# Performance work log

Hardware: AMD Instinct MI355X
Metric: run time of the kernel (lower is better)

The kernel has to match this reference:

```python
"""Hybrid diffusion / flow-matching backbone block over latent tokens.

DEPTH layers, each: adaLN-modulated RMSNorm -> ONE combined input projection whose
columns are partitioned among four parallel head groups (HGRN2 | retention |
gated DeltaNet | S5), all bidirectional -> concatenation over head groups -> ONE
output projection -> gated residual; then adaLN-modulated RMSNorm -> squared-ReLU
MLP -> gated residual. Context tokens are an un-noised prefix through the same
weights (modulated by c_ctx, reading only context); each latent scan starts from
the same direction's final context state. Final RMSNorm on the latent stream.

Inputs: x (BATCH, SEQ, D_MODEL), c (BATCH, D_MODEL), ctx (BATCH, CTX_LEN, D_MODEL),
c_ctx (D_MODEL,), per-layer parameters stacked on a leading DEPTH axis.
Output: (BATCH, SEQ, D_MODEL).
"""
import jax, jax.numpy as jnp
from jax import lax
import numpy as np

D_MODEL = 1024
BATCH = 8
SEQ = 4096
DEPTH = 2

CTX_LEN = 256
GRID_W = 64
D_GROUP = D_MODEL // 4
HG_HEADS = 4
HG_DK = D_GROUP // HG_HEADS
HG_DV = D_GROUP // HG_HEADS
HG_CHUNK = 16
RET_HEADS = 4
RET_DK = D_GROUP // RET_HEADS
RET_DV = D_GROUP // RET_HEADS
RET_CHUNK = 64
ROPE_BASE = 10000.0
GDN_HEADS = 4
GDN_DK = D_GROUP // GDN_HEADS
GDN_DV = D_GROUP // GDN_HEADS
GDN_CHUNK = 64
CONV_K = 3
S5_GROUP = 16
S5_GROUPS = D_GROUP // S5_GROUP
S5_STATE = 64
D_FF = 4 * D_MODEL
N_MOD = 6
EPS = 1e-6
LB_FLOOR = 1e-30
IN_SIZES = (D_GROUP, D_GROUP, D_GROUP, 2 * D_GROUP,
            D_GROUP, D_GROUP, D_GROUP, D_GROUP,
            3 * D_GROUP, D_GROUP, 2 * GDN_HEADS, 2 * GDN_HEADS,
            D_GROUP)
D_IN = sum(IN_SIZES)


F32 = jnp.float32


def rmsnorm(x, g):
    xf = x.astype(F32)
    return xf * lax.rsqrt(jnp.mean(xf * xf, axis=-1, keepdims=True) + EPS) * g.astype(F32)


def split_heads(a, h):
    return a.reshape(a.shape[:-1] + (h, a.shape[-1] // h))


def flip_t(a):
    return jnp.flip(a, axis=1)


def to_chunks(a, c):
    b, t = a.shape[:2]
    a = a.reshape((b, t // c, c) + a.shape[2:])
    return jnp.moveaxis(a, (1, 3), (0, 2))


def from_chunks(a):
    a = jnp.moveaxis(a, (0, 2), (1, 3))
    return a.reshape((a.shape[0], a.shape[1] * a.shape[2]) + a.shape[3:])


def gated_head_norm(o, gate, g):
    y = o * lax.rsqrt(jnp.mean(o * o, axis=-1, keepdims=True) + EPS)
    if g is not None:
        y = y * g.astype(F32)
    return y.reshape(gate.shape) * jax.nn.silu(gate)


def l2norm(a):
    return a * lax.rsqrt(jnp.sum(a * a, axis=-1, keepdims=True) + EPS)


def bidirectional_prefix_scan(core, ctx_seq, lat_seq, par, s0):
    '''core(seq_args, par_args, init) -> (out, final_state).
    ctx_seq / lat_seq / par: (forward, backward) tuples of argument tuples.
    Context scans start from s0; each latent scan starts from its direction's final context state.'''
    outs_c, outs_l = [], []
    for d in range(2):
        tf = (lambda a: a) if d == 0 else flip_t
        oc, s_ctx = core(tuple(tf(a) for a in ctx_seq[d]), par[d], s0)
        ol, _ = core(tuple(tf(a) for a in lat_seq[d]), par[d], s_ctx)
        outs_c.append(tf(oc))
        outs_l.append(tf(ol))
    return outs_c[0] + outs_c[1], outs_l[0] + outs_l[1]


def gla_chunked(seq, par, s0):
    q, v, log_f = seq
    k = -jnp.expm1(log_f)
    bsz, t, h, _ = q.shape
    c = HG_CHUNK
    q, k, v, b = (to_chunks(a, c) for a in (q, k, v, log_f))
    b = jnp.cumsum(b, axis=3)
    tri = jnp.tril(jnp.ones((c, c), bool))[:, :, None]
    diff = b[..., :, None, :] - b[..., None, :, :]
    decay = jnp.where(tri, jnp.exp(jnp.minimum(diff, 0.0)), 0.0)
    attn = jnp.einsum('nbhik,nbhjk,nbhijk->nbhij', q, k, decay)
    o_intra = jnp.einsum('nbhij,nbhjv->nbhiv', attn, v)
    q_dec = q * jnp.exp(b)
    k_dec = k * jnp.exp(b[..., -1:, :] - b)
    c_dec = jnp.exp(b[..., -1, :])
    kv = jnp.einsum('nbhjk,nbhjv->nbhkv', k_dec, v)

    def step(s, xs):
        kv_n, cd_n = xs
        return s * cd_n[..., None] + kv_n, s

    s_fin, s_prev = lax.scan(step, s0, (kv, c_dec))
    o = o_intra + jnp.einsum('nbhik,nbhkv->nbhiv', q_dec, s_prev)
    return from_chunks(o), s_fin


def forget_log(f_raw, lb):
    return jnp.logaddexp(jnp.log(jnp.maximum(lb, LB_FLOOR)) + jax.nn.log_sigmoid(-f_raw),
                         jax.nn.log_sigmoid(f_raw))


def hgrn2_mixer(pc, pl, lb, norm_g):
    def prep(p):
        q, i, g, f = p
        q = split_heads(jax.nn.silu(q), HG_HEADS) * HG_DK ** -0.5
        v = split_heads(i, HG_HEADS)
        f_dir = jnp.split(f, 2, axis=-1)
        seqs = tuple((q, v, split_heads(forget_log(f_dir[d], lb[d]), HG_HEADS)) for d in range(2))
        return seqs, g
    sc, gc = prep(pc)
    sl, gl = prep(pl)
    s0 = jnp.zeros((pc[0].shape[0], HG_HEADS, HG_DK, HG_DV), F32)
    oc, ol = bidirectional_prefix_scan(gla_chunked, sc, sl, ((), ()), s0)
    return gated_head_norm(oc, gc, norm_g), gated_head_norm(ol, gl, norm_g)


def rope(x, pos):
    half = x.shape[-1] // 2
    inv = ROPE_BASE ** (-jnp.arange(half, dtype=F32) / half)
    ang = pos.astype(F32)[:, None] * inv[None, :]
    cos = jnp.cos(ang)[None, :, None, :]
    sin = jnp.sin(ang)[None, :, None, :]
    x1, x2 = x[..., :half], x[..., half:]
    return jnp.concatenate([x1 * cos - x2 * sin, x1 * sin + x2 * cos], axis=-1)


def retention_chunked(seq, par, s0):
    q, k, v = seq
    (log_g,) = par
    c = RET_CHUNK
    q, k, v = (to_chunks(a, c) for a in (q, k, v))
    idx = jnp.arange(c, dtype=F32)
    lg = log_g[:, None]
    rel = idx[:, None] - idx[None, :]
    dmat = jnp.where(rel >= 0, jnp.exp(jnp.maximum(rel, 0.0)[None] * lg[..., None]), 0.0)
    attn = jnp.einsum('nbhik,nbhjk->nbhij', q, k) * dmat
    o_intra = jnp.einsum('nbhij,nbhjv->nbhiv', attn, v)
    q_dec = jnp.exp((idx + 1.0)[None, :] * lg)
    k_dec = jnp.exp((c - 1.0 - idx)[None, :] * lg)
    c_dec = jnp.exp(c * log_g)
    kv = jnp.einsum('nbhjk,hj,nbhjv->nbhkv', k, k_dec, v)

    def step(s, kv_n):
        return s * c_dec[:, None, None] + kv_n, s

    s_fin, s_prev = lax.scan(step, s0, kv)
    o = o_intra + jnp.einsum('nbhik,hi,nbhkv->nbhiv', q, q_dec, s_prev)
    return from_chunks(o), s_fin


def retention_mixer(pc, pl, log_gamma, pos_c, pos_l):
    def prep(p, pos):
        q, k, v, g = p
        q = rope(split_heads(q, RET_HEADS), pos)
        k = rope(split_heads(k, RET_HEADS), pos) * RET_DK ** -0.5
        s = (q, k, split_heads(v, RET_HEADS))
        return (s, s), g
    sc, gc = prep(pc, pos_c)
    sl, gl = prep(pl, pos_l)
    s0 = jnp.zeros((pc[0].shape[0], RET_HEADS, RET_DK, RET_DV), F32)
    par = ((log_gamma[0],), (log_gamma[1],))
    oc, ol = bidirectional_prefix_scan(retention_chunked, sc, sl, par, s0)
    return gated_head_norm(oc, gc, None), gated_head_norm(ol, gl, None)


def gated_delta_chunked(seq, par, s0):
    c = GDN_CHUNK
    q, k, v, log_a, beta = (to_chunks(a, c) for a in seq)
    dv = v.shape[-1]
    g = jnp.cumsum(log_a, axis=-1)
    tri = jnp.tril(jnp.ones((c, c), bool))
    strict = jnp.tril(jnp.ones((c, c), bool), -1)
    diff = g[..., :, None] - g[..., None, :]
    lmat = jnp.where(tri, jnp.exp(jnp.minimum(diff, 0.0)), 0.0)
    kb = k * beta[..., None]
    a_mat = jnp.where(strict, jnp.einsum('nbhik,nbhjk->nbhij', kb, k) * lmat, 0.0)
    rhs = jnp.concatenate([v * beta[..., None], kb * jnp.exp(g)[..., None]], axis=-1)
    uw = lax.linalg.triangular_solve(a_mat + jnp.eye(c, dtype=F32), rhs, left_side=True, lower=True)
    u, w = uw[..., :dv], uw[..., dv:]
    qk = jnp.where(tri, jnp.einsum('nbhik,nbhjk->nbhij', q, k) * lmat, 0.0)
    q_dec = q * jnp.exp(g)[..., None]
    k_dec = k * jnp.exp(g[..., -1:] - g)[..., None]
    c_dec = jnp.exp(g[..., -1])

    def step(s, xs):
        u_n, w_n, qk_n, qd_n, kd_n, cd_n = xs
        v_new = u_n - jnp.einsum('bhck,bhkv->bhcv', w_n, s)
        o_n = jnp.einsum('bhck,bhkv->bhcv', qd_n, s) + jnp.einsum('bhij,bhjv->bhiv', qk_n, v_new)
        s = s * cd_n[..., None, None] + jnp.einsum('bhck,bhcv->bhkv', kd_n, v_new)
        return s, o_n

    s_fin, o = lax.scan(step, s0, (u, w, qk, q_dec, k_dec, c_dec))
    return from_chunks(o), s_fin


def depthwise_conv2d(x, w):
    ch = x.shape[-1]
    return lax.conv_general_dilated(x, w[:, :, None, :], window_strides=(1, 1), padding='SAME',
                                    dimension_numbers=('NHWC', 'HWIO', 'NHWC'),
                                    feature_group_count=ch)


def gdn_mixer(pc, pl, rows, conv_w, a_log, dt_bias, norm_g):
    conv_w = conv_w.astype(F32)

    def prep(p, n_rows):
        qkv, g, a, b = p
        bsz, t, ch = qkv.shape
        grid = qkv.reshape(bsz, n_rows, t // n_rows, ch)
        qkv = jax.nn.silu(depthwise_conv2d(grid, conv_w)).reshape(bsz, t, ch)
        q, k, v = jnp.split(qkv, 3, axis=-1)
        q = l2norm(split_heads(q, GDN_HEADS)) * GDN_DK ** -0.5
        k = l2norm(split_heads(k, GDN_HEADS))
        v = split_heads(v, GDN_HEADS)
        a_dir = jnp.split(a, 2, axis=-1)
        b_dir = jnp.split(b, 2, axis=-1)
        seqs = tuple((q, k, v,
                      -jnp.exp(a_log[d]) * jax.nn.softplus(a_dir[d] + dt_bias[d]),
                      jax.nn.sigmoid(b_dir[d])) for d in range(2))
        return seqs, g
    sc, gc = prep(pc, 1)
    sl, gl = prep(pl, rows)
    s0 = jnp.zeros((pc[0].shape[0], GDN_HEADS, GDN_DK, GDN_DV), F32)
    oc, ol = bidirectional_prefix_scan(gated_delta_chunked, sc, sl, ((), ()), s0)
    return gated_head_norm(oc, gc, norm_g), gated_head_norm(ol, gl, norm_g)


def s5_core(seq, par, s0):
    (u,) = seq
    lam_re, lam_im, log_dt, b_re, b_im, c_re, c_im = par
    bsz, t, _ = u.shape
    ug = u.reshape(bsz, t, S5_GROUPS, S5_GROUP)
    dt = jnp.exp(log_dt)[:, None]
    mag = jnp.exp(lam_re * dt)
    ar, ai = mag * jnp.cos(lam_im * dt), mag * jnp.sin(lam_im * dt)
    den = lam_re * lam_re + lam_im * lam_im
    nr, ni = ar - 1.0, ai
    fr = (nr * lam_re + ni * lam_im) / den
    fi = (ni * lam_re - nr * lam_im) / den
    bbr = fr[..., None] * b_re - fi[..., None] * b_im
    bbi = fr[..., None] * b_im + fi[..., None] * b_re
    xr = jnp.einsum('gpc,btgc->tbgp', bbr, ug)
    xi = jnp.einsum('gpc,btgc->tbgp', bbi, ug)
    h0r, h0i = s0
    xr = xr.at[0].add(ar * h0r - ai * h0i)
    xi = xi.at[0].add(ar * h0i + ai * h0r)
    a_r = jnp.broadcast_to(ar, (t, 1) + ar.shape)
    a_i = jnp.broadcast_to(ai, (t, 1) + ai.shape)

    def combine(e1, e2):
        a1r, a1i, b1r, b1i = e1
        a2r, a2i, b2r, b2i = e2
        return (a2r * a1r - a2i * a1i, a2r * a1i + a2i * a1r,
                a2r * b1r - a2i * b1i + b2r, a2r * b1i + a2i * b1r + b2i)

    _, _, hr, hi = lax.associative_scan(combine, (a_r, a_i, xr, xi), axis=0)
    y = jnp.einsum('gcp,tbgp->btgc', c_re, hr) - jnp.einsum('gcp,tbgp->btgc', c_im, hi)
    return y.reshape(bsz, t, D_GROUP), (hr[-1], hi[-1])


def s5_mixer(uc, ul, lam_re, lam_im, log_dt, b_re, b_im, c_re, c_im, d_skip, glu_w, glu_b):
    f = lambda a: a.astype(F32)
    par = tuple((f(lam_re[d]), f(lam_im[d]), f(log_dt[d]), f(b_re), f(b_im), f(c_re), f(c_im))
                for d in range(2))
    zero = jnp.zeros((uc.shape[0], S5_GROUPS, S5_STATE), F32)
    oc, ol = bidirectional_prefix_scan(s5_core, ((uc,), (uc,)), ((ul,), (ul,)), par, (zero, zero))

    def finish(y, u):
        y = jax.nn.gelu(y + u * f(d_skip))
        return y * jax.nn.sigmoid(y @ f(glu_w) + f(glu_b))
    return finish(oc, uc), finish(ol, ul)


def split_cols(z):
    parts = jnp.split(z.astype(F32), np.cumsum(IN_SIZES)[:-1].tolist(), axis=-1)
    hq, hi, hg, hf, rq, rk, rv, rg, gqkv, gg, ga, gb, su = parts
    return (hq, hi, hg, hf), (rq, rk, rv, rg), (gqkv, gg, ga, gb), su


def hybrid_mixer(hc, hl, rows, pos_c, pos_l, need_ctx, w_in, lb, hg_norm_g, ret_log_gamma,
                 conv_w, a_log, dt_bias, gdn_norm_g, lam_re, lam_im, log_dt, b_re, b_im,
                 c_re, c_im, d_skip, glu_w, glu_b, w_out):
    pc = split_cols(hc @ w_in)
    pl = split_cols(hl @ w_in)
    a_c, a_l = hgrn2_mixer(pc[0], pl[0], lb, hg_norm_g)
    r_c, r_l = retention_mixer(pc[1], pl[1], ret_log_gamma, pos_c, pos_l)
    g_c, g_l = gdn_mixer(pc[2], pl[2], rows, conv_w, a_log.astype(F32), dt_bias.astype(F32), gdn_norm_g)
    s_c, s_l = s5_mixer(pc[3], pl[3], lam_re, lam_im, log_dt, b_re, b_im, c_re, c_im, d_skip, glu_w, glu_b)
    y_l = jnp.concatenate([a_l, r_l, g_l, s_l], axis=-1) @ w_out.astype(F32)
    y_c = jnp.concatenate([a_c, r_c, g_c, s_c], axis=-1) @ w_out.astype(F32) if need_ctx else None
    return y_c, y_l


def modulation(cvec, w, b):
    m = jax.nn.silu(cvec.reshape(-1, cvec.shape[-1]).astype(F32)) @ w.astype(F32) + b.astype(F32)
    return jnp.split(m[:, None, :], N_MOD, axis=-1)


def modulate(h, shift, scale):
    return h * (1.0 + scale) + shift


def sqrelu_mlp(h, w1, w2):
    return jnp.square(jax.nn.relu(h @ w1.astype(F32))) @ w2.astype(F32)


def setup_inputs(seed: int = 0) -> dict:
    key = jax.random.key(seed)
    ks = jax.random.split(key, 32)
    L, D, G, P = DEPTH, D_MODEL, S5_GROUPS, S5_STATE

    def nrm(k, shape, s=1.0):
        return s * jax.random.normal(k, shape, F32)

    ret_logit = jnp.log(2.0 ** (5.0 + jnp.arange(RET_HEADS, dtype=F32)) - 1.0)
    lo, hi = float(np.log(1e-3)), float(np.log(1e-1))
    gdn_dt = jnp.exp(jax.random.uniform(ks[16], (L, 2, GDN_HEADS), F32, lo, hi))
    return {
        'x': nrm(ks[0], (BATCH, SEQ, D)),
        'c': nrm(ks[1], (BATCH, D)),
        'ctx': nrm(ks[2], (BATCH, CTX_LEN, D)),
        'c_ctx': nrm(ks[3], (D,)),
        'mod_w': nrm(ks[4], (L, D, N_MOD * D), 0.5 * D ** -0.5),
        'mod_b': nrm(ks[5], (L, N_MOD * D), 0.02),
        'norm1_g': 1.0 + nrm(ks[6], (L, D), 0.02),
        'norm2_g': 1.0 + nrm(ks[7], (L, D), 0.02),
        'w_in': nrm(ks[8], (L, D, D_IN), D ** -0.5),
        'hgrn_lb_logits': nrm(ks[9], (L, 2, D_GROUP), 0.1),
        'hgrn_norm_g': 1.0 + nrm(ks[10], (L, HG_DV), 0.02),
        'ret_decay_logit': ret_logit + nrm(ks[11], (L, 2, RET_HEADS), 0.05),
        'gdn_conv_w': nrm(ks[12], (L, CONV_K, CONV_K, 3 * D_GROUP), 1.0 / CONV_K),
        'gdn_a_log': jnp.log(jax.random.uniform(ks[13], (L, 2, GDN_HEADS), F32, 1.0, 16.0)),
        'gdn_dt_bias': gdn_dt + jnp.log(-jnp.expm1(-gdn_dt)),
        'gdn_norm_g': 1.0 + nrm(ks[14], (L, GDN_DV), 0.02),
        's5_lam_re': -0.5 + nrm(ks[15], (L, 2, G, P), 0.01),
        's5_lam_im': jnp.pi * jnp.arange(P, dtype=F32) + nrm(ks[17], (L, 2, G, P), 0.01),
        's5_log_dt': jax.random.uniform(ks[18], (L, 2, G), F32, lo, hi),
        's5_b_re': nrm(ks[19], (L, G, P, S5_GROUP), (2 * S5_GROUP) ** -0.5),
        's5_b_im': nrm(ks[20], (L, G, P, S5_GROUP), (2 * S5_GROUP) ** -0.5),
        's5_c_re': nrm(ks[21], (L, G, S5_GROUP, P), P ** -0.5),
        's5_c_im': nrm(ks[22], (L, G, S5_GROUP, P), P ** -0.5),
        's5_d': nrm(ks[23], (L, D_GROUP)),
        's5_glu_w': nrm(ks[24], (L, D_GROUP, D_GROUP), D_GROUP ** -0.5),
        's5_glu_b': nrm(ks[25], (L, D_GROUP), 0.02),
        'w_out': nrm(ks[26], (L, D, D), D ** -0.5),
        'mlp_w1': nrm(ks[27], (L, D, D_FF), D ** -0.5),
        'mlp_w2': nrm(ks[28], (L, D_FF, D), D_FF ** -0.5),
        'final_norm_g': 1.0 + nrm(ks[29], (D,), 0.02),
    }


def reference(x, c, ctx, c_ctx, mod_w, mod_b, norm1_g, norm2_g, w_in, hgrn_lb_logits, hgrn_norm_g,
              ret_decay_logit, gdn_conv_w, gdn_a_log, gdn_dt_bias, gdn_norm_g, s5_lam_re, s5_lam_im,
              s5_log_dt, s5_b_re, s5_b_im, s5_c_re, s5_c_im, s5_d, s5_glu_w, s5_glu_b, w_out,
              mlp_w1, mlp_w2, final_norm_g):
    t_lat, t_ctx = x.shape[1], ctx.shape[1]
    rows = t_lat // GRID_W
    pos_c = jnp.arange(t_ctx)
    pos_l = t_ctx + jnp.arange(t_lat)
    sm = jax.nn.softmax(hgrn_lb_logits.astype(F32), axis=0)
    lbs = jnp.cumsum(sm, axis=0) - sm[:1]
    for l in range(DEPTH):
        need_ctx = l < DEPTH - 1
        ml = modulation(c, mod_w[l], mod_b[l])
        mc = modulation(c_ctx, mod_w[l], mod_b[l])
        hl = modulate(rmsnorm(x, norm1_g[l]), ml[0], ml[1])
        hc = modulate(rmsnorm(ctx, norm1_g[l]), mc[0], mc[1])
        y_c, y_l = hybrid_mixer(
            hc, hl, rows, pos_c, pos_l, need_ctx, w_in[l].astype(F32), lbs[l], hgrn_norm_g[l],
            jax.nn.log_sigmoid(ret_decay_logit[l].astype(F32)), gdn_conv_w[l], gdn_a_log[l],
            gdn_dt_bias[l], gdn_norm_g[l], s5_lam_re[l], s5_lam_im[l], s5_log_dt[l], s5_b_re[l],
            s5_b_im[l], s5_c_re[l], s5_c_im[l], s5_d[l], s5_glu_w[l], s5_glu_b[l], w_out[l])
        x = x + (ml[2] * y_l).astype(x.dtype)
        h2 = modulate(rmsnorm(x, norm2_g[l]), ml[3], ml[4])
        x = x + (ml[5] * sqrelu_mlp(h2, mlp_w1[l], mlp_w2[l])).astype(x.dtype)
        if need_ctx:
            ctx = ctx + (mc[2] * y_c).astype(ctx.dtype)
            h2c = modulate(rmsnorm(ctx, norm2_g[l]), mc[3], mc[4])
            ctx = ctx + (mc[5] * sqrelu_mlp(h2c, mlp_w1[l], mlp_w2[l])).astype(ctx.dtype)
    return rmsnorm(x, final_norm_g).astype(x.dtype)
```

## Files before the change

kernel.hip:

```cpp
#include <hip/hip_runtime.h>
#include <hip/hip_cooperative_groups.h>
#include <cstdio>
#include <cstdint>
namespace cg = cooperative_groups;

#ifndef MK_MULTI
#define MK_MULTI 0
#endif

#define LAS __attribute__((address_space(3)))
typedef unsigned short bf16_t;
typedef short bf16x8 __attribute__((ext_vector_type(8)));
typedef float f32x4 __attribute__((ext_vector_type(4)));
typedef float f32x2 __attribute__((ext_vector_type(2)));
typedef unsigned u32x4 __attribute__((ext_vector_type(4)));
typedef unsigned u32x2 __attribute__((ext_vector_type(2)));

constexpr int NB = 8, TLAT = 4096, TCTX = 256, DM = 1024, DEPTH = 2, DG = 256, DIN = 3600, NZ = 3584, DFF = 4096;
constexpr int MCTX = NB * TCTX, MLAT = NB * TLAT, MALL = MCTX + MLAT;
constexpr int TSEQ = TCTX + TLAT;
constexpr float EPS = 1e-6f;
constexpr int ZC_HQ = 0, ZC_HI = 256, ZC_HG = 512, ZC_HF = 768, ZC_RQ = 1280, ZC_RK = 1536, ZC_RV = 1792, ZC_RG = 2048, ZC_GQKV = 2304, ZC_GG = 3072, ZC_SU = 3328;

constexpr size_t SZ_WIN = (size_t)NZ * DM * 2, SZ_WOUT = (size_t)DM * DM * 2, SZ_W1 = (size_t)DFF * DM * 2, SZ_W2 = (size_t)DM * DFF * 2, SZ_GLU = (size_t)DG * DG * 2, SZ_WAB = 16 * DM * 4;
constexpr size_t SZ_WL = SZ_WIN + SZ_WOUT + SZ_W1 + SZ_W2 + SZ_GLU + SZ_WAB;
constexpr size_t WS_W = 0;
constexpr size_t WS_MOD = WS_W + 2 * SZ_WL;
constexpr size_t WS_ROPE = WS_MOD + (size_t)2 * 9 * 6144 * 4;
constexpr size_t WS_LB = WS_ROPE + (size_t)TSEQ * 32 * 2 * 4;
constexpr size_t WS_S5P = WS_LB + 4096;
constexpr size_t WS_XC = WS_S5P + (size_t)2 * 2 * 16 * 64 * 34 * 4;
constexpr size_t WS_AB = WS_XC + (size_t)MCTX * DM * 4;
constexpr size_t WS_HB = WS_AB + (size_t)MALL * 16 * 4;
constexpr size_t WS_Z = WS_HB + (size_t)MALL * DM * 2;
constexpr size_t WS_OF = WS_Z + (size_t)MALL * NZ * 2;
constexpr size_t WS_OB = WS_OF + (size_t)MALL * DM * 2;
constexpr size_t WS_END = WS_OB + (size_t)MALL * DM * 2;
constexpr size_t WS_CTL = WS_END;
constexpr size_t CTL_BYTES = 16384;
constexpr size_t WS_TOTAL = WS_CTL + CTL_BYTES;
constexpr size_t WS_U = WS_Z;
static_assert(WS_U + (size_t)MALL * DFF * 2 <= WS_END, "U overlay");
static_assert(WS_MOD % 256 == 0 && WS_ROPE % 256 == 0 && WS_S5P % 256 == 0 && WS_XC % 256 == 0 && WS_AB % 256 == 0 && WS_HB % 256 == 0 && WS_Z % 256 == 0 && WS_OF % 256 == 0, "align");

constexpr int LDS_BYTES = 147456;
constexpr int NSP = 11, NPHASE = 2 + 2 * NSP;

struct Params {
    const float* in[30];
    float* out;
    unsigned char* ws;
    int ph_lo, ph_hi;
};
typedef const __attribute__((address_space(4))) Params* KP;
struct TC { int tid, bid, G; };

__device__ __forceinline__ unsigned f2bf(float f) { unsigned u = __builtin_bit_cast(unsigned, f); return (u + 0x7fffu + ((u >> 16) & 1u)) >> 16; }
__device__ __forceinline__ unsigned pk2(float lo, float hi) { return f2bf(lo) | (f2bf(hi) << 16); }
__device__ __forceinline__ float bflo(unsigned w) { return __builtin_bit_cast(float, w << 16); }
__device__ __forceinline__ float bfhi(unsigned w) { return __builtin_bit_cast(float, w & 0xffff0000u); }
__device__ __forceinline__ float wave_sum(float v) {
#pragma unroll
    for (int o = 1; o < 64; o <<= 1) v += __shfl_xor(v, o);
    return v;
}
__device__ __forceinline__ float quad_sum(float x) {
    x += __builtin_bit_cast(float, __builtin_amdgcn_mov_dpp(__builtin_bit_cast(int, x), 0xB1, 0xf, 0xf, true));
    x += __builtin_bit_cast(float, __builtin_amdgcn_mov_dpp(__builtin_bit_cast(int, x), 0x4E, 0xf, 0xf, true));
    return x;
}
__device__ __forceinline__ float sigmoidf_(float x) { return __builtin_amdgcn_rcpf(1.0f + __builtin_amdgcn_exp2f(-1.4426950408889634f * x)); }
__device__ __forceinline__ float siluf_(float x) { return x / (1.0f + __expf(-x)); }
__device__ __forceinline__ float gelu_tanh(float x) { const float u = 0.7978845608028654f * (x + 0.044715f * x * x * x); return 0.5f * x * (1.0f + tanhf(u)); }
__device__ __forceinline__ float reduce16(float (&p)[16], int lane) {
    bool b = (lane & 32) != 0;
#pragma unroll
    for (int i = 0; i < 8; ++i) { const float keep = b ? p[i + 8] : p[i], send = b ? p[i] : p[i + 8]; p[i] = keep + __shfl_xor(send, 32); }
    b = (lane & 16) != 0;
#pragma unroll
    for (int i = 0; i < 4; ++i) { const float keep = b ? p[i + 4] : p[i], send = b ? p[i] : p[i + 4]; p[i] = keep + __shfl_xor(send, 16); }
    b = (lane & 8) != 0;
#pragma unroll
    for (int i = 0; i < 2; ++i) { const float keep = b ? p[i + 2] : p[i], send = b ? p[i] : p[i + 2]; p[i] = keep + __shfl_xor(send, 8); }
    b = (lane & 4) != 0;
    { const float keep = b ? p[1] : p[0], send = b ? p[0] : p[1]; p[0] = keep + __shfl_xor(send, 4); }
    p[0] += __shfl_xor(p[0], 2); p[0] += __shfl_xor(p[0], 1);
    return p[0];
}
__device__ __forceinline__ int seq_row(int b, int d, int j) {
    if (j < TCTX) return b * TCTX + (d ? (TCTX - 1 - j) : j);
    const int t = j - TCTX; return MCTX + b * TLAT + (d ? (TLAT - 1 - t) : t);
}

namespace pg8 {
constexpr int BM = 256, BK = 64, HALF = 128, HTB = HALF * BK * 2, STAGE_BYTES = 8 * HTB, NXCD = 8, WGM = 8;
__host__ __device__ __forceinline__ int lds_byte(int r, int c) { const int st = (r >> 4) * 2 + (c >> 5), rr = r & 15, cc = c & 31, ob = rr * 64 + cc * 2; return st * 1024 + (ob ^ (((ob >> 9) & 1) << 5)); }
__host__ __device__ __forceinline__ void stage_rc(int b, int& R, int& C) { const int st = b / 1024, sb = b % 1024, swz = sb ^ (((sb >> 9) & 1) << 5); R = (st >> 1) * 16 + swz / 64; C = (st & 1) * 32 + (swz % 64) / 2; }
__host__ __device__ __forceinline__ int perm32(int rho) { const int n = rho >> 4, i = rho & 15; return 8 * (i >> 2) + 4 * n + (i & 3); }
struct Unit { int pm, pn; };
struct Gemm { const bf16_t* A; const bf16_t* Bt; int M, N, K, lda; };
struct StaticOrder {
    int nM, nN, nwg, G, c;
    __device__ void init(int M, int N, int G_, int c_) { nM = M / BM; nN = N / BM; nwg = nM * nN; G = G_; c = c_; }
    __device__ bool next(int i, Unit& u) const {
        const long L = (long)i * G + c; if (L >= nwg) return false;
        int wgid = (int)L; { const int q = nwg / NXCD, r = nwg % NXCD, xcd = wgid % NXCD, off = wgid / NXCD; wgid = (xcd < r ? xcd * (q + 1) : r * (q + 1) + (xcd - r) * q) + off; }
        const int nig = WGM * nN, gid = wgid / nig, fm = gid * WGM, gsz = (nM - fm) < WGM ? (nM - fm) : WGM;
        u.pm = fm + ((wgid % nig) % gsz); u.pn = (wgid % nig) / gsz; return true;
    }
};
template <class Epi>
__device__ __forceinline__ void gemm_phase(const TC tc, LAS unsigned char* lds, const Gemm g, const StaticOrder& S, const Epi& E) {
    const int tid = tc.tid, wid = __builtin_amdgcn_readfirstlane(tid >> 6), lane = tid & 63, wr = wid >> 2, wc = wid & 3, fr = lane & 15, fq = lane >> 4;
    const int K = g.K, nt = K / BK, lda = g.lda;
    unsigned voffA[2], voffB[2];
#pragma unroll
    for (int i = 0; i < 2; ++i) { int R, C; stage_rc(tid * 16 + i * 8192, R, C); const int Rb = Epi::PERM ? ((R & ~31) + perm32(R & 31)) : R;
        voffA[i] = (unsigned)(R * lda + C) * 2u; voffB[i] = (unsigned)(Rb * K + C) * 2u; }
    const size_t kstep = (size_t)(BK * 2);
    const size_t hstepA = (size_t)HALF * lda * 2, hstepB = (size_t)HALF * K * 2;
    const size_t tstepA = 2 * hstepA, tstepB = 2 * hstepB;
    const unsigned ldsw = (unsigned)wid * 1024u;
    const int aoff = lds_byte(wr * 64 + fr, fq * 8), boff = lds_byte(wc * 32 + fr, fq * 8);
#define PG8_SA(b, h) (((b) * 2 + (h)) * HTB)
#define PG8_SB(b, h) ((4 + (b) * 2 + (h)) * HTB)
#define PG8_STAGE(bufoff, gbase, voff) do { _Pragma("unroll") for (int _i = 0; _i < 2; ++_i) \
        __builtin_amdgcn_global_load_lds((const unsigned*)((const char*)(gbase) + (voff)[_i]), (LAS unsigned*)(lds + (bufoff) + ldsw + _i * 8192), 16, 0, 0); } while (0)
#define PG8_LDA(dst, b, h) do { _Pragma("unroll") for (int m = 0; m < 4; ++m) _Pragma("unroll") for (int k = 0; k < 2; ++k) dst[m][k] = *(const LAS bf16x8*)(lds + PG8_SA(b, h) + aoff + m * 2048 + k * 1024); } while (0)
#define PG8_LDB(dst, b, h) do { _Pragma("unroll") for (int n = 0; n < 2; ++n) _Pragma("unroll") for (int k = 0; k < 2; ++k) dst[n][k] = *(const LAS bf16x8*)(lds + PG8_SB(b, h) + boff + n * 2048 + k * 1024); } while (0)
#define PG8_MMA(ai, bj, At, Bt) do { __builtin_amdgcn_s_setprio(1); _Pragma("unroll") for (int m = 0; m < 4; ++m) _Pragma("unroll") for (int n = 0; n < 2; ++n) _Pragma("unroll") for (int k = 0; k < 2; ++k) \
        acc[ai][bj][m][n] = __builtin_amdgcn_mfma_f32_16x16x32_bf16(Bt[n][k], At[m][k], acc[ai][bj][m][n], 0, 0, 0); __builtin_amdgcn_s_setprio(0); } while (0)
#define PG8_WAIT_V(n) asm volatile("s_waitcnt vmcnt(" #n ")" ::: "memory")
#define PG8_WAIT_L(n) asm volatile("s_waitcnt lgkmcnt(" #n ")" ::: "memory")
#define PG8_BAR __builtin_amdgcn_s_barrier()
#define PG8_SCHED __builtin_amdgcn_sched_barrier(0)
    Unit cur, nxt; int ui = 0;
    if (!S.next(0, cur)) return;
    f32x4 acc[2][2][4][2];
#pragma unroll
    for (int a = 0; a < 2; ++a)
#pragma unroll
        for (int b = 0; b < 2; ++b)
#pragma unroll
            for (int m = 0; m < 4; ++m)
#pragma unroll
                for (int n = 0; n < 2; ++n) acc[a][b][m][n] = (f32x4){0.f, 0.f, 0.f, 0.f};
    bf16x8 At[4][2], B0[2][2], B1[2][2];
    const char* cA = (const char*)g.A + (size_t)cur.pm * tstepA; const char* cB = (const char*)g.Bt + (size_t)cur.pn * tstepB;
    PG8_STAGE(PG8_SB(0, 0), cB, voffB); PG8_STAGE(PG8_SB(0, 1), cB + hstepB, voffB); PG8_STAGE(PG8_SA(0, 0), cA, voffA); PG8_STAGE(PG8_SA(0, 1), cA + hstepA, voffA);
    if (wr == 1) PG8_BAR;
    PG8_WAIT_V(2); PG8_BAR;
    PG8_STAGE(PG8_SB(1, 0), cB + kstep, voffB); PG8_STAGE(PG8_SA(1, 0), cA + kstep, voffA); PG8_STAGE(PG8_SB(1, 1), cB + hstepB + kstep, voffB);
    PG8_WAIT_V(6); PG8_BAR;
    for (;;) {
        const bool has_next = S.next(ui + 1, nxt);
        const char* nA = has_next ? (const char*)g.A + (size_t)nxt.pm * tstepA : cA; const char* nB = has_next ? (const char*)g.Bt + (size_t)nxt.pn * tstepB : cB;
        for (int t = 0; t < nt; t += 2) {
            const bool last = (t == nt - 2);
            const char* a1 = cA + (size_t)(t + 1) * kstep;
            const char* a2 = last ? nA : cA + (size_t)(t + 2) * kstep; const char* b2 = last ? nB : cB + (size_t)(t + 2) * kstep;
            const char* a3 = a2 + kstep; const char* b3 = b2 + kstep;
            PG8_LDB(B0, 0, 0); PG8_LDB(B1, 0, 1); PG8_SCHED; PG8_LDA(At, 0, 0); PG8_STAGE(PG8_SA(1, 1), a1 + hstepA, voffA);
            PG8_WAIT_V(8); PG8_WAIT_L(0); PG8_BAR; PG8_MMA(0, 0, At, B0); PG8_MMA(0, 1, At, B1); PG8_BAR; PG8_SCHED;
            PG8_LDA(At, 0, 1); PG8_STAGE(PG8_SB(0, 0), b2, voffB); PG8_STAGE(PG8_SB(0, 1), b2 + hstepB, voffB); PG8_STAGE(PG8_SA(0, 0), a2, voffA);
            PG8_WAIT_V(8); PG8_WAIT_L(0); PG8_BAR; PG8_MMA(1, 0, At, B0); PG8_MMA(1, 1, At, B1); PG8_BAR; PG8_SCHED;
            PG8_LDB(B0, 1, 0); PG8_LDB(B1, 1, 1); PG8_SCHED; PG8_LDA(At, 1, 0); PG8_STAGE(PG8_SA(0, 1), a2 + hstepA, voffA);
            PG8_WAIT_V(8); PG8_WAIT_L(0); PG8_BAR; PG8_MMA(0, 0, At, B0); PG8_MMA(0, 1, At, B1); PG8_BAR; PG8_SCHED;
            PG8_LDA(At, 1, 1); PG8_STAGE(PG8_SB(1, 0), b3, voffB); PG8_STAGE(PG8_SB(1, 1), b3 + hstepB, voffB); PG8_STAGE(PG8_SA(1, 0), a3, voffA);
            PG8_WAIT_V(8); PG8_WAIT_L(0); PG8_BAR; PG8_MMA(1, 0, At, B0); PG8_MMA(1, 1, At, B1); PG8_BAR; PG8_SCHED;
        }
        if (wr == 0) PG8_BAR;
        E(acc, cur, wr, wc, fr, fq);
        if (!has_next) break;
#pragma unroll
        for (int a = 0; a < 2; ++a)
#pragma unroll
            for (int b = 0; b < 2; ++b)
#pragma unroll
                for (int m = 0; m < 4; ++m)
#pragma unroll
                    for (int n = 0; n < 2; ++n) acc[a][b][m][n] = (f32x4){0.f, 0.f, 0.f, 0.f};
        cur = nxt; cA = nA; cB = nB; ++ui;
        if (wr == 1) PG8_BAR;
    }
    PG8_WAIT_V(0);
    PG8_BAR;
#undef PG8_SA
#undef PG8_SB
#undef PG8_STAGE
#undef PG8_LDA
#undef PG8_LDB
#undef PG8_MMA
#undef PG8_WAIT_V
#undef PG8_WAIT_L
#undef PG8_BAR
#undef PG8_SCHED
}

template <int ACT> struct EpiBf {
    static constexpr bool PERM = true;
    bf16_t* O; int ldc;
    __device__ __forceinline__ void operator()(const f32x4 (&acc)[2][2][4][2], const Unit& u, int wr, int wc, int fr, int fq) const {
        const int row0 = u.pm * BM + wr * 64 + fr, col0 = u.pn * BM + wc * 32 + 8 * fq;
#pragma unroll
        for (int ai = 0; ai < 2; ++ai)
#pragma unroll
            for (int m = 0; m < 4; ++m) { bf16_t* rowp = O + (size_t)(row0 + ai * HALF + m * 16) * ldc + col0;
#pragma unroll
                for (int bj = 0; bj < 2; ++bj) { f32x4 v0 = acc[ai][bj][m][0], v1 = acc[ai][bj][m][1];
                    if (ACT == 1) {
#pragma unroll
                        for (int e = 0; e < 4; ++e) { const float a = fmaxf(v0[e], 0.f), b = fmaxf(v1[e], 0.f); v0[e] = a * a; v1[e] = b * b; } }
                    u32x4 w; w.x = pk2(v0[0], v0[1]); w.y = pk2(v0[2], v0[3]); w.z = pk2(v1[0], v1[1]); w.w = pk2(v1[2], v1[3]);
                    *(u32x4*)(rowp + bj * HALF) = w; } }
    }
};
struct EpiRes {
    static constexpr bool PERM = false;
    const float* in_lat; const float* in_ctx; float* out_lat; float* out_ctx; const float* gate; int pm_off;
    __device__ __forceinline__ void operator()(const f32x4 (&acc)[2][2][4][2], const Unit& u, int wr, int wc, int fr, int fq) const {
        const int gpm = u.pm + pm_off;
        const float* rin; float* rout; int v;
        if (gpm < 8) { rin = in_ctx + (size_t)gpm * 256 * DM; rout = out_ctx + (size_t)gpm * 256 * DM; v = 8; }
        else { rin = in_lat + (size_t)(gpm - 8) * 256 * DM; rout = out_lat + (size_t)(gpm - 8) * 256 * DM; v = (gpm - 8) >> 4; }
        const int col0 = u.pn * BM + wc * 32 + 4 * fq;
        const float* gp = gate + (size_t)v * 6144 + col0;
        f32x4 gv[2][2];
#pragma unroll
        for (int bj = 0; bj < 2; ++bj)
#pragma unroll
            for (int n = 0; n < 2; ++n) gv[bj][n] = *(const f32x4*)(gp + bj * HALF + n * 16);
#pragma unroll
        for (int ai = 0; ai < 2; ++ai)
#pragma unroll
            for (int m = 0; m < 4; ++m) { const size_t off = (size_t)(ai * HALF + wr * 64 + m * 16 + fr) * DM + col0;
#pragma unroll
                for (int bj = 0; bj < 2; ++bj)
#pragma unroll
                    for (int n = 0; n < 2; ++n) { const f32x4 x = *(const f32x4*)(rin + off + bj * HALF + n * 16); *(f32x4*)(rout + off + bj * HALF + n * 16) = x + gv[bj][n] * acc[ai][bj][m][n]; }
                asm volatile("" ::: "memory"); }
    }
};
}

__device__ __forceinline__ void transpose_item(const float* W, int ldw, int c0, int K, bf16_t* WT, int nblk, LAS float* scr, int item, int lane) {
    const int kb = item / nblk, nb = item % nblk, k0 = 64 * kb, n0 = 32 * nb;
#pragma unroll 8
    for (int i = 0; i < 32; ++i) { const int kk = 2 * i + (lane >> 5); scr[kk * 33 + (lane & 31)] = W[(size_t)(k0 + kk) * ldw + c0 + n0 + (lane & 31)]; }
    asm volatile("s_waitcnt lgkmcnt(0)" ::: "memory");
    const int c = lane & 7;
#pragma unroll
    for (int j = 0; j < 4; ++j) { const int n = (lane >> 3) + 8 * j; const LAS float* s = scr + (8 * c) * 33 + n;
        u32x4 o; o.x = pk2(s[0 * 33], s[1 * 33]); o.y = pk2(s[2 * 33], s[3 * 33]); o.z = pk2(s[4 * 33], s[5 * 33]); o.w = pk2(s[6 * 33], s[7 * 33]);
        *(u32x4*)(WT + (size_t)(n0 + n) * K + k0 + 8 * c) = o; }
    asm volatile("s_waitcnt lgkmcnt(0)" ::: "memory");
}

__device__ __forceinline__ void phase_prologue(const TC tc, KP P, LAS unsigned char* lds) {
    const int tid = tc.tid, lane = tid & 63, wave = tid >> 6;
    const int G = tc.G, gw = tc.bid * 8 + wave, NGW = G * 8;
    unsigned char* ws = P->ws;
    {
        LAS float* scr = (LAS float*)(lds + wave * 8704);
        constexpr int I_IN_A = 16 * 104, I_IN_B = 16 * 8, I_OUT = 16 * 32, I_1 = 16 * 128, I_2 = 64 * 32, I_G = 4 * 8;
        constexpr int I_L = I_IN_A + I_IN_B + I_OUT + I_1 + I_2 + I_G;
        for (int it = gw; it < 2 * I_L; it += NGW) {
            const int l = it / I_L; int r = it % I_L;
            unsigned char* wl = ws + WS_W + (size_t)l * SZ_WL;
            bf16_t* win = (bf16_t*)wl; bf16_t* wout = (bf16_t*)(wl + SZ_WIN); bf16_t* w1 = (bf16_t*)(wl + SZ_WIN + SZ_WOUT); bf16_t* w2 = (bf16_t*)(wl + SZ_WIN + SZ_WOUT + SZ_W1);
            bf16_t* wg = (bf16_t*)(wl + SZ_WIN + SZ_WOUT + SZ_W1 + SZ_W2);
            if (r < I_IN_A) { transpose_item(P->in[8] + (size_t)l * DM * DIN, DIN, 0, DM, win, 104, scr, r, lane); continue; } r -= I_IN_A;
            if (r < I_IN_B) { transpose_item(P->in[8] + (size_t)l * DM * DIN, DIN, 3344, DM, win + (size_t)3328 * DM, 8, scr, r, lane); continue; } r -= I_IN_B;
            if (r < I_OUT) { transpose_item(P->in[26] + (size_t)l * DM * DM, DM, 0, DM, wout, 32, scr, r, lane); continue; } r -= I_OUT;
            if (r < I_1) { transpose_item(P->in[27] + (size_t)l * DM * DFF, DFF, 0, DM, w1, 128, scr, r, lane); continue; } r -= I_1;
            if (r < I_2) { transpose_item(P->in[28] + (size_t)l * DFF * DM, DM, 0, DFF, w2, 32, scr, r, lane); continue; } r -= I_2;
            transpose_item(P->in[24] + (size_t)l * DG * DG, DG, 0, DG, wg, 8, scr, r, lane);
        }
    }
    const int gt = tc.bid * 512 + tid, NGT = G * 512;
    for (int i = gt; i < 2 * 16 * DM; i += NGT) { const int l = i / (16 * DM), c = (i / DM) % 16, k = i % DM;
        ((float*)(ws + WS_W + (size_t)l * SZ_WL + SZ_WL - SZ_WAB))[c * DM + k] = P->in[8][(size_t)l * DM * DIN + (size_t)k * DIN + 3328 + c]; }
    for (int i = gt; i < TSEQ * 32; i += NGT) { const int pos = i >> 5, f = i & 31;
        const float inv = powf(10000.0f, -(float)f / 32.0f); const float ang = (float)pos * inv; float s, c; sincosf(ang, &s, &c);
        ((f32x2*)(ws + WS_ROPE))[i] = (f32x2){c, s}; }
    for (int i = gt; i < 2 * DG; i += NGT) { const float a = P->in[9][i], b = P->in[9][2 * DG + i]; const float mx = fmaxf(a, b), ea = expf(a - mx), eb = expf(b - mx);
        float* lb = (float*)(ws + WS_LB); lb[i] = 0.f; lb[2 * DG + i] = eb / (ea + eb); }
    for (int i = gt; i < 2 * 2 * 16 * 64; i += NGT) { const int p = i & 63, g = (i >> 6) & 15, d = (i >> 10) & 1, l = i >> 11;
        const float lr = P->in[16][i], li = P->in[17][i]; const float dt = expf(P->in[18][(l * 2 + d) * 16 + g]);
        const float mag = expf(lr * dt); float sn, cs; sincosf(li * dt, &sn, &cs); const float ar = mag * cs, ai = mag * sn;
        const float den = lr * lr + li * li, nr = ar - 1.0f, ni = ai; const float fr = (nr * lr + ni * li) / den, fi = (ni * lr - nr * li) / den;
        float* o = (float*)(ws + WS_S5P) + (size_t)i * 34; o[0] = ar; o[1] = ai;
        const float* bre = P->in[19] + ((size_t)(l * 16 + g) * 64 + p) * 16; const float* bim = P->in[20] + ((size_t)(l * 16 + g) * 64 + p) * 16;
        for (int c = 0; c < 16; ++c) { o[2 + c] = fr * bre[c] - fi * bim[c]; o[18 + c] = fr * bim[c] + fi * bre[c]; } }
    __syncthreads();
    {
        LAS float* sc = (LAS float*)lds;
        LAS float* red = (LAS float*)(lds + 36864);
        for (int i = tid; i < 9 * DM; i += 512) { const int v = i >> 10, k = i & 1023; const float x = v < 8 ? P->in[1][v * DM + k] : P->in[3][k]; sc[i] = siluf_(x); }
        __syncthreads();
        for (int item = tc.bid; item < 2 * 96; item += G) {
            const int l = item / 96, cg0 = (item % 96) * 64;
            const int c4 = (tid & 15) * 4, kl = tid >> 4;
            const float* W = P->in[4] + (size_t)l * DM * 6144 + cg0 + c4;
            f32x4 a[9];
#pragma unroll
            for (int v = 0; v < 9; ++v) a[v] = (f32x4){0.f, 0.f, 0.f, 0.f};
            for (int k = kl; k < DM; k += 32) { const f32x4 w = *(const f32x4*)(W + (size_t)k * 6144);
#pragma unroll
                for (int v = 0; v < 9; ++v) a[v] += w * sc[v * DM + k]; }
#pragma unroll
            for (int v = 0; v < 9; ++v) *(LAS f32x4*)(red + kl * 576 + v * 64 + c4) = a[v];
            __syncthreads();
            for (int o = tid; o < 576; o += 512) { float s = 0.f; for (int q = 0; q < 32; ++q) s += red[q * 576 + o];
                const int v = o >> 6, c = cg0 + (o & 63);
                ((float*)(ws + WS_MOD))[((size_t)l * 9 + v) * 6144 + c] = s + P->in[5][l * 6144 + c]; }
            __syncthreads();
        }
    }
}

__device__ __forceinline__ void phase_norm(const TC tc, KP P, LAS unsigned char* lds, int l, int which, const float* src_lat, const float* src_ctx, int r0, bool do_ab) {
    const int tid = tc.tid, lane = tid & 63, wave = tid >> 6;
    const int gw = tc.bid * 8 + wave, NGW = tc.G * 8;
    unsigned char* ws = P->ws;
    LAS float* wab = (LAS float*)lds;
    if (do_ab) { const float* src = (const float*)(ws + WS_W + (size_t)l * SZ_WL + SZ_WL - SZ_WAB);
        for (int i = tid; i < 16 * DM / 4; i += 512) ((LAS f32x4*)wab)[i] = ((const f32x4*)src)[i];
        __syncthreads(); }
    const float* gvec = P->in[which ? 7 : 6] + l * DM;
    const float* mod = (const float*)(ws + WS_MOD) + (size_t)l * 9 * 6144;
    bf16_t* H = (bf16_t*)(ws + WS_HB);
    float* AB = (float*)(ws + WS_AB);
    for (int r = r0 + gw; r < MALL; r += NGW) {
        const float* xrow; int v;
        if (r < MCTX) { xrow = src_ctx + (size_t)r * DM; v = 8; } else { xrow = src_lat + (size_t)(r - MCTX) * DM; v = (r - MCTX) >> 12; }
        const float* sh = mod + (size_t)v * 6144 + (which ? 3 : 0) * DM; const float* scl = mod + (size_t)v * 6144 + (which ? 4 : 1) * DM;
        f32x4 x[4]; float ss = 0.f;
#pragma unroll
        for (int j = 0; j < 4; ++j) { x[j] = ((const f32x4*)xrow)[j * 64 + lane]; ss += (x[j].x * x[j].x + x[j].y * x[j].y) + (x[j].z * x[j].z + x[j].w * x[j].w); }
        const float rstd = rsqrtf(wave_sum(ss) * (1.0f / DM) + EPS);
#pragma unroll
        for (int j = 0; j < 4; ++j) { const f32x4 g = ((const f32x4*)gvec)[j * 64 + lane], s1 = ((const f32x4*)scl)[j * 64 + lane], s0 = ((const f32x4*)sh)[j * 64 + lane];
            x[j] = x[j] * rstd * g * (1.0f + s1) + s0;
            u32x2 w; w.x = pk2(x[j].x, x[j].y); w.y = pk2(x[j].z, x[j].w);
            ((u32x2*)(H + (size_t)r * DM))[j * 64 + lane] = w; }
        if (do_ab) {
#pragma unroll 1
            for (int cq = 0; cq < 4; ++cq) {
                float p[4];
#pragma unroll
                for (int c = 0; c < 4; ++c) { float a = 0.f;
#pragma unroll
                    for (int j = 0; j < 4; ++j) { const f32x4 w = *(const LAS f32x4*)(wab + (cq * 4 + c) * DM + (j * 64 + lane) * 4); a += (x[j].x * w.x + x[j].y * w.y) + (x[j].z * w.z + x[j].w * w.w); }
                    p[c] = a; }
                bool bb = (lane & 32) != 0;
                { const float k0 = bb ? p[2] : p[0], s0 = bb ? p[0] : p[2], k1 = bb ? p[3] : p[1], s1 = bb ? p[1] : p[3]; p[0] = k0 + __shfl_xor(s0, 32); p[1] = k1 + __shfl_xor(s1, 32); }
                bb = (lane & 16) != 0;
                { const float k0 = bb ? p[1] : p[0], s0 = bb ? p[0] : p[1]; p[0] = k0 + __shfl_xor(s0, 16); }
                float tot = p[0];
                tot += __shfl_xor(tot, 8); tot += __shfl_xor(tot, 4); tot += __shfl_xor(tot, 2); tot += __shfl_xor(tot, 1);
                if ((lane & 15) == 0) { const int c = cq * 4 + 2 * ((lane >> 5) & 1) + ((lane >> 4) & 1);
                    float o;
                    if (c < 8) { const int d = c >> 2, h = c & 3; const float xx = tot + P->in[14][(l * 2 + d) * 4 + h]; const float sp = xx > 20.f ? xx : log1pf(expf(xx));
                        o = -expf(P->in[13][(l * 2 + d) * 4 + h]) * sp; }
                    else o = 1.0f / (1.0f + expf(-tot));
                    AB[(size_t)r * 16 + c] = o; }
            }
        }
    }
}

__device__ __forceinline__ void phase_mixpre(const TC tc, KP P, int l) {
    const int tid = tc.tid, lane = tid & 63, wave = tid >> 6;
    const int gw = tc.bid * 8 + wave, NGW = tc.G * 8;
    unsigned char* ws = P->ws;
    bf16_t* Z = (bf16_t*)(ws + WS_Z);
    bf16_t* QC = (bf16_t*)(ws + WS_HB);
    const float* lb = (const float*)(ws + WS_LB) + l * 2 * DG;
    const f32x2* rope = (const f32x2*)(ws + WS_ROPE);
    const float* cw = P->in[12] + (size_t)l * 9 * 768;
    for (int r = gw; r < MALL; r += NGW) {
        bf16_t* zr = Z + (size_t)r * NZ;
        int pos, b, s; bool isctx = r < MCTX;
        if (isctx) { b = r >> 8; s = r & 255; pos = s; } else { b = (r - MCTX) >> 12; s = (r - MCTX) & 4095; pos = TCTX + s; }
        { u32x2 w = ((u32x2*)(zr + ZC_HQ))[lane];
          w.x = pk2(siluf_(bflo(w.x)) * 0.125f, siluf_(bfhi(w.x)) * 0.125f); w.y = pk2(siluf_(bflo(w.y)) * 0.125f, siluf_(bfhi(w.y)) * 0.125f);
          ((u32x2*)(zr + ZC_HQ))[lane] = w; }
        { u32x4 w = ((u32x4*)(zr + ZC_HF))[lane]; const int c0 = lane * 8; unsigned* pw = (unsigned*)&w;
#pragma unroll
          for (int e = 0; e < 4; ++e) { const int c = c0 + 2 * e;
              const float f0 = bflo(pw[e]), f1 = bfhi(pw[e]);
              const float l0 = fmaxf(lb[c], 1e-30f), l1 = fmaxf(lb[c + 1], 1e-30f);
              const float s0 = 1.0f / (1.0f + expf(-f0)), s1 = 1.0f / (1.0f + expf(-f1));
              pw[e] = pk2(logf(l0 * (1.0f - s0) + s0), logf(l1 * (1.0f - s1) + s1)); }
          ((u32x4*)(zr + ZC_HF))[lane] = w; }
        {
#pragma unroll
          for (int qk = 0; qk < 2; ++qk) { bf16_t* base = zr + (qk ? ZC_RK : ZC_RQ) + (lane >> 4) * 64 + (lane & 15) * 2;
              const unsigned w1 = *(const unsigned*)base, w2 = *(const unsigned*)(base + 32);
              const f32x2 cs0 = rope[pos * 32 + (lane & 15) * 2], cs1 = rope[pos * 32 + (lane & 15) * 2 + 1];
              const float sc = qk ? 0.125f : 1.0f;
              const float a0 = bflo(w1), a1 = bfhi(w1), b0 = bflo(w2), b1 = bfhi(w2);
              *(unsigned*)base = pk2((a0 * cs0.x - b0 * cs0.y) * sc, (a1 * cs1.x - b1 * cs1.y) * sc);
              *(unsigned*)(base + 32) = pk2((a0 * cs0.y + b0 * cs0.x) * sc, (a1 * cs1.y + b1 * cs1.x) * sc); } }
        {
            float acc[3][4];
#pragma unroll
            for (int g = 0; g < 3; ++g)
#pragma unroll
                for (int e = 0; e < 4; ++e) acc[g][e] = 0.f;
            const int gx = isctx ? s : (s & 63), gy = isctx ? 0 : (s >> 6), W = isctx ? TCTX : 64, Hh = isctx ? 1 : 64;
#pragma unroll
            for (int dy = 0; dy < 3; ++dy) { const int yy = gy + dy - 1; if (yy < 0 || yy >= Hh) continue;
#pragma unroll
                for (int dx = 0; dx < 3; ++dx) { const int xx = gx + dx - 1; if (xx < 0 || xx >= W) continue;
                    const int rr = r + (dy - 1) * 64 + (dx - 1);
                    const bf16_t* zn = Z + (size_t)rr * NZ + ZC_GQKV + lane * 4; const float* wp = cw + (dy * 3 + dx) * 768 + lane * 4;
#pragma unroll
                    for (int g = 0; g < 3; ++g) { const u32x2 w = *(const u32x2*)(zn + g * 256); const f32x4 k = *(const f32x4*)(wp + g * 256);
                        acc[g][0] += bflo(w.x) * k.x; acc[g][1] += bfhi(w.x) * k.y; acc[g][2] += bflo(w.y) * k.z; acc[g][3] += bfhi(w.y) * k.w; } } }
#pragma unroll
            for (int g = 0; g < 3; ++g) {
#pragma unroll
                for (int e = 0; e < 4; ++e) acc[g][e] = siluf_(acc[g][e]);
                if (g < 2) { float ss = (acc[g][0] * acc[g][0] + acc[g][1] * acc[g][1]) + (acc[g][2] * acc[g][2] + acc[g][3] * acc[g][3]);
                    ss += __shfl_xor(ss, 1); ss += __shfl_xor(ss, 2); ss += __shfl_xor(ss, 4); ss += __shfl_xor(ss, 8);
                    const float rn = rsqrtf(ss + EPS) * (g == 0 ? 0.125f : 1.0f);
#pragma unroll
                    for (int e = 0; e < 4; ++e) acc[g][e] *= rn; }
                u32x2 w; w.x = pk2(acc[g][0], acc[g][1]); w.y = pk2(acc[g][2], acc[g][3]);
                *(u32x2*)(QC + (size_t)r * 768 + g * 256 + lane * 4) = w; }
        }
    }
}

constexpr int TB = 32, NBATCH = TSEQ / TB;
constexpr int CH_ARR = TB * 64 * 4;
constexpr int CH_BUF = 4 * CH_ARR + 256;
constexpr int CH_OS = 2 * CH_BUF;
static_assert(CH_OS + 2 * CH_ARR <= LDS_BYTES, "chain LDS");

template <int KIND>
__device__ __forceinline__ void chain_matrix(const TC tc, KP P, LAS unsigned char* lds, int l, int chain) {
    const int tid = tc.tid, lane = tid & 63, wave = tid >> 6;
    const int b = chain >> 3, h = (chain >> 1) & 3, d = chain & 1;
    unsigned char* ws = P->ws;
    const bf16_t* Z = (const bf16_t*)(ws + WS_Z);
    const bf16_t* QC = (const bf16_t*)(ws + WS_HB);
    const float* AB = (const float*)(ws + WS_AB);
    bf16_t* O = (bf16_t*)(ws + (d ? WS_OB : WS_OF));
    const int ocol = KIND * 256 + h * 64;
    const bool loader = wave >= 4;
    const int lt = tid - 256, ltok = lt >> 3, lseg = lt & 7;
    float gam = 0.f;
    if (KIND == 1) gam = 1.0f / (1.0f + expf(-P->in[11][(l * 2 + d) * 4 + h]));
    auto load = [&](int n, int bi) {
        const int row = seq_row(b, d, n * TB + ltok);
        LAS float* base = (LAS float*)(lds + bi * CH_BUF) + ltok * 64 + lseg * 8;
        u32x4 q, k, v;
        if (KIND == 0) { const bf16_t* zr = Z + (size_t)row * NZ + h * 64 + lseg * 8; q = *(const u32x4*)(zr + ZC_HQ); k = *(const u32x4*)(zr + ZC_HF + d * 256); v = *(const u32x4*)(zr + ZC_HI); }
        else if (KIND == 1) { const bf16_t* zr = Z + (size_t)row * NZ + h * 64 + lseg * 8; q = *(const u32x4*)(zr + ZC_RQ); k = *(const u32x4*)(zr + ZC_RK); v = *(const u32x4*)(zr + ZC_RV); }
        else { const bf16_t* qr = QC + (size_t)row * 768 + h * 64 + lseg * 8; q = *(const u32x4*)qr; k = *(const u32x4*)(qr + 256); v = *(const u32x4*)(qr + 512);
            if (lseg == 0) { LAS float* sc = (LAS float*)(lds + bi * CH_BUF + 4 * CH_ARR); sc[ltok * 2] = expf(AB[(size_t)row * 16 + d * 4 + h]); sc[ltok * 2 + 1] = AB[(size_t)row * 16 + 8 + d * 4 + h]; } }
        const unsigned* pq = (const unsigned*)&q; const unsigned* pk = (const unsigned*)&k; const unsigned* pv = (const unsigned*)&v;
#pragma unroll
        for (int e = 0; e < 4; ++e) {
            base[2 * e] = bflo(pq[e]); base[2 * e + 1] = bfhi(pq[e]);
            base[3 * TB * 64 + 2 * e] = bflo(pv[e]); base[3 * TB * 64 + 2 * e + 1] = bfhi(pv[e]);
            if (KIND == 0) { const float l0 = bflo(pk[e]), l1 = bfhi(pk[e]); const float f0 = expf(l0), f1 = expf(l1);
                base[TB * 64 + 2 * e] = f0; base[TB * 64 + 2 * e + 1] = f1; base[2 * TB * 64 + 2 * e] = -expm1f(l0); base[2 * TB * 64 + 2 * e + 1] = -expm1f(l1); }
            else { base[TB * 64 + 2 * e] = bflo(pk[e]); base[TB * 64 + 2 * e + 1] = bfhi(pk[e]); }
        }
    };
    auto store = [&](int n, int bi) {
        const int row = seq_row(b, d, n * TB + ltok);
        const LAS float* os = (const LAS float*)(lds + CH_OS + bi * CH_ARR) + ltok * 64 + lseg * 8;
        u32x4 w; w.x = pk2(os[0], os[1]); w.y = pk2(os[2], os[3]); w.z = pk2(os[4], os[5]); w.w = pk2(os[6], os[7]);
        *(u32x4*)(O + (size_t)row * DM + ocol + lseg * 8) = w;
    };
    float S[16];
#pragma unroll
    for (int i = 0; i < 16; ++i) S[i] = 0.f;
    const int vl = lane >> 2, kg = lane & 3, vcol = (wave & 3) * 16 + vl;
    if (loader) load(0, 0);
    __syncthreads();
    for (int n = 0; n < NBATCH; ++n) {
        if (loader) { if (n + 1 < NBATCH) load(n + 1, (n + 1) & 1); if (n >= 1) store(n - 1, (n - 1) & 1); }
        else {
            const LAS float* A0 = (const LAS float*)(lds + (n & 1) * CH_BUF);
            const LAS float* sc = (const LAS float*)(lds + (n & 1) * CH_BUF + 4 * CH_ARR);
            LAS float* os = (LAS float*)(lds + CH_OS + (n & 1) * CH_ARR);
#pragma unroll 2
            for (int tt = 0; tt < TB; ++tt) {
                const LAS float* a = A0 + tt * 64 + kg * 16;
                float q[16], k[16];
#pragma unroll
                for (int i = 0; i < 4; ++i) { const f32x4 t4 = *(const LAS f32x4*)(a + 4 * i); q[4 * i] = t4.x; q[4 * i + 1] = t4.y; q[4 * i + 2] = t4.z; q[4 * i + 3] = t4.w; }
#pragma unroll
                for (int i = 0; i < 4; ++i) { const f32x4 t4 = *(const LAS f32x4*)(a + TB * 64 + 4 * i); k[4 * i] = t4.x; k[4 * i + 1] = t4.y; k[4 * i + 2] = t4.z; k[4 * i + 3] = t4.w; }
                const float vv = A0[3 * TB * 64 + tt * 64 + vcol];
                float o = 0.f;
                if (KIND == 0) {
                    float kk[16];
#pragma unroll
                    for (int i = 0; i < 4; ++i) { const f32x4 t4 = *(const LAS f32x4*)(a + 2 * TB * 64 + 4 * i); kk[4 * i] = t4.x; kk[4 * i + 1] = t4.y; kk[4 * i + 2] = t4.z; kk[4 * i + 3] = t4.w; }
#pragma unroll
                    for (int i = 0; i < 16; ++i) { S[i] = k[i] * S[i] + kk[i] * vv; o += q[i] * S[i]; }
                } else if (KIND == 1) {
#pragma unroll
                    for (int i = 0; i < 16; ++i) { S[i] = gam * S[i] + k[i] * vv; o += q[i] * S[i]; }
                } else {
                    const float alpha = sc[tt * 2], beta = sc[tt * 2 + 1];
                    float r = 0.f;
#pragma unroll
                    for (int i = 0; i < 16; ++i) r += k[i] * S[i];
                    r = quad_sum(r);
                    const float c = beta * (vv - alpha * r);
#pragma unroll
                    for (int i = 0; i < 16; ++i) { S[i] = alpha * S[i] + k[i] * c; o += q[i] * S[i]; }
                }
                o = quad_sum(o);
                if (kg == 0) os[tt * 64 + vcol] = o;
            }
        }
        __syncthreads();
    }
    if (loader) store(NBATCH - 1, (NBATCH - 1) & 1);
    __syncthreads();
}

constexpr int S5_US = 0, S5_YS = 2 * 4 * TB * 16 * 4;
__device__ __forceinline__ void chain_s5(const TC tc, KP P, LAS unsigned char* lds, int l, int item) {
    const int tid = tc.tid, lane = tid & 63, wave = tid >> 6;
    const int b = item >> 3, d = (item >> 2) & 1, gq = item & 3;
    unsigned char* ws = P->ws;
    const bf16_t* Z = (const bf16_t*)(ws + WS_Z);
    bf16_t* O = (bf16_t*)(ws + (d ? WS_OB : WS_OF));
    const bool loader = wave >= 4;
    const int lt = tid - 256, lch = lt >> 6, ltok = (lt >> 1) & 31, lhalf = lt & 1;
    auto load = [&](int n, int bi) {
        const int row = seq_row(b, d, n * TB + ltok);
        const u32x4 u = *(const u32x4*)(Z + (size_t)row * NZ + ZC_SU + gq * 64 + lch * 16 + lhalf * 8);
        LAS float* us = (LAS float*)(lds + S5_US) + ((bi * 4 + lch) * TB + ltok) * 16 + lhalf * 8; const unsigned* pu = (const unsigned*)&u;
#pragma unroll
        for (int e = 0; e < 4; ++e) { us[2 * e] = bflo(pu[e]); us[2 * e + 1] = bfhi(pu[e]); }
    };
    auto store = [&](int n, int bi) {
        const int row = seq_row(b, d, n * TB + ltok);
        const LAS float* ys = (const LAS float*)(lds + S5_YS) + ((bi * 4 + lch) * TB + ltok) * 16 + lhalf * 8;
        u32x4 w; w.x = pk2(ys[0], ys[1]); w.y = pk2(ys[2], ys[3]); w.z = pk2(ys[4], ys[5]); w.w = pk2(ys[6], ys[7]);
        *(u32x4*)(O + (size_t)row * DM + 768 + gq * 64 + lch * 16 + lhalf * 8) = w;
    };
    float bre[16], bim[16], cre[16], cim[16], ar = 0.f, ai = 0.f, hr = 0.f, hi = 0.f;
    if (!loader) {
        const int g = gq * 4 + wave;
        const float* sp = (const float*)(ws + WS_S5P) + ((size_t)((l * 2 + d) * 16 + g) * 64 + lane) * 34;
        ar = sp[0]; ai = sp[1];
#pragma unroll
        for (int c = 0; c < 16; ++c) { bre[c] = sp[2 + c]; bim[c] = sp[18 + c];
            cre[c] = P->in[21][((size_t)(l * 16 + g) * 16 + c) * 64 + lane]; cim[c] = P->in[22][((size_t)(l * 16 + g) * 16 + c) * 64 + lane]; }
    }
    if (loader) load(0, 0);
    __syncthreads();
    for (int n = 0; n < NBATCH; ++n) {
        if (loader) { if (n + 1 < NBATCH) load(n + 1, (n + 1) & 1); if (n >= 1) store(n - 1, (n - 1) & 1); }
        else {
            const LAS float* us = (const LAS float*)(lds + S5_US) + (((n & 1) * 4 + wave) * TB) * 16;
            LAS float* ys = (LAS float*)(lds + S5_YS) + (((n & 1) * 4 + wave) * TB) * 16;
            for (int tt = 0; tt < TB; ++tt) {
                float u[16];
#pragma unroll
                for (int i = 0; i < 4; ++i) { const f32x4 t4 = *(const LAS f32x4*)(us + tt * 16 + 4 * i); u[4 * i] = t4.x; u[4 * i + 1] = t4.y; u[4 * i + 2] = t4.z; u[4 * i + 3] = t4.w; }
                float xr = 0.f, xi = 0.f;
#pragma unroll
                for (int c = 0; c < 16; ++c) { xr += bre[c] * u[c]; xi += bim[c] * u[c]; }
                const float nhr = ar * hr - ai * hi + xr, nhi = ar * hi + ai * hr + xi; hr = nhr; hi = nhi;
                float p[16];
#pragma unroll
                for (int c = 0; c < 16; ++c) p[c] = cre[c] * hr - cim[c] * hi;
                const float tot = reduce16(p, lane);
                if ((lane & 3) == 0) { const int c = 8 * ((lane >> 5) & 1) + 4 * ((lane >> 4) & 1) + 2 * ((lane >> 3) & 1) + ((lane >> 2) & 1); ys[tt * 16 + c] = tot; }
            }
        }
        __syncthreads();
    }
    if (loader) store(NBATCH - 1, (NBATCH - 1) & 1);
    __syncthreads();
}

namespace mx {
constexpr int PITCH = 144, IMG = 64 * PITCH;
__device__ __forceinline__ bf16x8 frag(const LAS unsigned char* img, int t, int ks, int fr, int fq) { return *(const LAS bf16x8*)(img + (t * 16 + fr) * PITCH + (ks * 32 + fq * 8) * 2); }
__device__ __forceinline__ void store4(LAS unsigned char* img, int row, int col0, float a, float b, float c, float d) { u32x2 w; w.x = pk2(a, b); w.y = pk2(c, d); *(LAS u32x2*)(img + row * PITCH + col0 * 2) = w; }
__device__ __forceinline__ float bfe(const u32x2& w, int e) { return e == 0 ? bflo(w.x) : e == 1 ? bfhi(w.x) : e == 2 ? bflo(w.y) : bfhi(w.y); }
__device__ __forceinline__ unsigned rawe(const u32x2& w, int e) { return e == 0 ? (w.x & 0xffffu) : e == 1 ? (w.x >> 16) : e == 2 ? (w.y & 0xffffu) : (w.y >> 16); }
__device__ __forceinline__ void tile10(int idx, int& mt, int& nt) { nt = idx >= 6 ? 3 : idx >= 3 ? 2 : idx >= 1 ? 1 : 0; mt = idx - (nt * (nt + 1)) / 2; }
}
#define MFMA16(a, b, c) __builtin_amdgcn_mfma_f32_16x16x32_bf16(a, b, c, 0, 0, 0)

__device__ __forceinline__ void lin_attn_os(const LAS unsigned char* Qg, const LAS unsigned char* VT, const LAS unsigned char* Pm, const LAS unsigned char* KdT, const LAS unsigned char* STc, LAS unsigned char* STn,
                                           f32x4& S0, f32x4& S1, const f32x4 dec, bf16_t* Og, int b, int d, int p, int ocol, int wave, int fr, int fq) {
    const int mt = wave & 3;
#pragma unroll
    for (int hh = 0; hh < 2; ++hh) {
        const int nt = (wave >> 2) + 2 * hh;
        f32x4 acc = (f32x4){0.f, 0.f, 0.f, 0.f};
        acc = MFMA16(mx::frag(VT, mt, 0, fr, fq), mx::frag(Pm, nt, 0, fr, fq), acc);
        if (nt >= 2) acc = MFMA16(mx::frag(VT, mt, 1, fr, fq), mx::frag(Pm, nt, 1, fr, fq), acc);
        acc = MFMA16(mx::frag(STc, mt, 0, fr, fq), mx::frag(Qg, nt, 0, fr, fq), acc);
        acc = MFMA16(mx::frag(STc, mt, 1, fr, fq), mx::frag(Qg, nt, 1, fr, fq), acc);
        { const int row = seq_row(b, d, p * 64 + nt * 16 + fr); u32x2 w; w.x = pk2(acc[0], acc[1]); w.y = pk2(acc[2], acc[3]);
          *(u32x2*)(Og + (size_t)row * DM + ocol + mt * 16 + fq * 4) = w; }
        f32x4 sn = (hh == 0 ? S0 : S1) * dec;
        sn = MFMA16(mx::frag(KdT, mt, 0, fr, fq), mx::frag(VT, nt, 0, fr, fq), sn);
        sn = MFMA16(mx::frag(KdT, mt, 1, fr, fq), mx::frag(VT, nt, 1, fr, fq), sn);
        if (hh == 0) S0 = sn; else S1 = sn;
        mx::store4(STn, nt * 16 + fr, mt * 16 + fq * 4, sn[0], sn[1], sn[2], sn[3]);
    }
}

__device__ __forceinline__ void chain_ret(const TC tc, KP P, LAS unsigned char* lds, int l, int chain) {
    const int tid = tc.tid, lane = tid & 63, wave = __builtin_amdgcn_readfirstlane(tid >> 6), fr = lane & 15, fq = lane >> 4;
    const int b = chain >> 3, h = (chain >> 1) & 3, d = chain & 1;
    unsigned char* ws = P->ws;
    const bf16_t* Z = (const bf16_t*)(ws + WS_Z);
    bf16_t* Og = (bf16_t*)(ws + (d ? WS_OB : WS_OF));
    const int ocol = 256 + h * 64;
    const float gam = 1.0f / (1.0f + expf(-P->in[11][(l * 2 + d) * 4 + h])), lg2 = log2f(gam);
    LAS unsigned char* Qn = lds; LAS unsigned char* Kn = lds + mx::IMG; LAS unsigned char* Qg = lds + 2 * mx::IMG; LAS unsigned char* VT = lds + 3 * mx::IMG; LAS unsigned char* KdT = lds + 4 * mx::IMG;
    LAS unsigned char* Pm = lds + 5 * mx::IMG; LAS unsigned char* ST = lds + 6 * mx::IMG;
    for (int i = tid; i < 3 * mx::IMG / 16; i += 512) *(LAS u32x4*)(Pm + i * 16) = (u32x4){0u, 0u, 0u, 0u};
    f32x4 S0 = (f32x4){0.f, 0.f, 0.f, 0.f}, S1 = S0;
    const f32x4 dec = (f32x4){1.f, 1.f, 1.f, 1.f} * exp2f(64.0f * lg2);
    const int tok = tid >> 3, seg = tid & 7, tp = tid & 31, fs = tid >> 5;
    u32x4 rq, rk; u32x2 rv0, rv1, rk0, rk1;
    auto fetch = [&](int p) {
        const bf16_t* zr = Z + (size_t)seq_row(b, d, p * 64 + tok) * NZ + h * 64 + seg * 8;
        rq = *(const u32x4*)(zr + ZC_RQ); rk = *(const u32x4*)(zr + ZC_RK);
        const bf16_t* z0 = Z + (size_t)seq_row(b, d, p * 64 + 2 * tp) * NZ + h * 64 + fs * 4; const bf16_t* z1 = Z + (size_t)seq_row(b, d, p * 64 + 2 * tp + 1) * NZ + h * 64 + fs * 4;
        rv0 = *(const u32x2*)(z0 + ZC_RV); rv1 = *(const u32x2*)(z1 + ZC_RV); rk0 = *(const u32x2*)(z0 + ZC_RK); rk1 = *(const u32x2*)(z1 + ZC_RK);
    };
    fetch(0);
    __syncthreads();
    for (int p = 0; p < 68; ++p) {
        { *(LAS u32x4*)(Qn + tok * mx::PITCH + seg * 16) = rq; *(LAS u32x4*)(Kn + tok * mx::PITCH + seg * 16) = rk;
          const float sc = exp2f((float)(tok + 1) * lg2); u32x4 g;
          g.x = pk2(bflo(rq.x) * sc, bfhi(rq.x) * sc); g.y = pk2(bflo(rq.y) * sc, bfhi(rq.y) * sc); g.z = pk2(bflo(rq.z) * sc, bfhi(rq.z) * sc); g.w = pk2(bflo(rq.w) * sc, bfhi(rq.w) * sc);
          *(LAS u32x4*)(Qg + tok * mx::PITCH + seg * 16) = g;
          const float s0 = exp2f((float)(63 - 2 * tp) * lg2), s1 = exp2f((float)(62 - 2 * tp) * lg2);
#pragma unroll
          for (int e = 0; e < 4; ++e) { const int f = fs * 4 + e;
              *(LAS unsigned*)(VT + f * mx::PITCH + tp * 4) = mx::rawe(rv0, e) | (mx::rawe(rv1, e) << 16);
              *(LAS unsigned*)(KdT + f * mx::PITCH + tp * 4) = pk2(mx::bfe(rk0, e) * s0, mx::bfe(rk1, e) * s1); } }
        __syncthreads();
        if (p + 1 < 68) fetch(p + 1);
#pragma unroll
        for (int hh = 0; hh < 2; ++hh) { const int idx = wave + 8 * hh; if (idx < 10) { int mt, nt; mx::tile10(idx, mt, nt);
            f32x4 acc = (f32x4){0.f, 0.f, 0.f, 0.f};
            acc = MFMA16(mx::frag(Kn, mt, 0, fr, fq), mx::frag(Qn, nt, 0, fr, fq), acc); acc = MFMA16(mx::frag(Kn, mt, 1, fr, fq), mx::frag(Qn, nt, 1, fr, fq), acc);
            const int e0 = 16 * (nt - mt) + fr - 4 * fq;
            float v[4];
#pragma unroll
            for (int r = 0; r < 4; ++r) { const int e = e0 - r; v[r] = e >= 0 ? acc[r] * exp2f((float)e * lg2) : 0.f; }
            mx::store4(Pm, nt * 16 + fr, mt * 16 + fq * 4, v[0], v[1], v[2], v[3]); } }
        __syncthreads();
        lin_attn_os(Qg, VT, Pm, KdT, ST + (p & 1) * mx::IMG, ST + ((p + 1) & 1) * mx::IMG, S0, S1, dec, Og, b, d, p, ocol, wave, fr, fq);
        __syncthreads();
    }
}

__device__ __forceinline__ void chain_hgrn(const TC tc, KP P, LAS unsigned char* lds, int l, int chain) {
    const int tid = tc.tid, lane = tid & 63, wave = __builtin_amdgcn_readfirstlane(tid >> 6), fr = lane & 15, fq = lane >> 4;
    const int b = chain >> 3, h = (chain >> 1) & 3, d = chain & 1;
    unsigned char* ws = P->ws;
    const bf16_t* Z = (const bf16_t*)(ws + WS_Z);
    bf16_t* Og = (bf16_t*)(ws + (d ? WS_OB : WS_OF));
    const int ocol = h * 64;
    LAS unsigned char* Qa = lds; LAS unsigned char* Qg = lds + mx::IMG; LAS unsigned char* KdT = lds + 2 * mx::IMG; LAS unsigned char* VT = lds + 3 * mx::IMG; LAS unsigned char* Pm = lds + 4 * mx::IMG;
    LAS unsigned char* ST = lds + 5 * mx::IMG; LAS unsigned char* Kr = lds + 7 * mx::IMG;
    LAS float* Bf = (LAS float*)(lds + 11 * mx::IMG);
    LAS float* tot = (LAS float*)(lds + 11 * mx::IMG + 16384);
    for (int i = tid; i < 3 * mx::IMG / 16; i += 512) *(LAS u32x4*)(Pm + i * 16) = (u32x4){0u, 0u, 0u, 0u};
    f32x4 S0 = (f32x4){0.f, 0.f, 0.f, 0.f}, S1 = S0;
    const int tok = tid >> 3, seg = tid & 7, tp = tid & 31, fs = tid >> 5, ck = tid & 63, sg = tid >> 6;
    const int zf = ZC_HF + d * 256 + h * 64;
    u32x4 rq, rl; u32x2 rv0, rv1, rl0, rl1; unsigned short rc[8];
    auto fetch = [&](int p) {
        const bf16_t* zr = Z + (size_t)seq_row(b, d, p * 64 + tok) * NZ + seg * 8;
        rq = *(const u32x4*)(zr + ZC_HQ + h * 64); rl = *(const u32x4*)(zr + zf);
        const bf16_t* z0 = Z + (size_t)seq_row(b, d, p * 64 + 2 * tp) * NZ + fs * 4; const bf16_t* z1 = Z + (size_t)seq_row(b, d, p * 64 + 2 * tp + 1) * NZ + fs * 4;
        rv0 = *(const u32x2*)(z0 + ZC_HI + h * 64); rv1 = *(const u32x2*)(z1 + ZC_HI + h * 64); rl0 = *(const u32x2*)(z0 + zf); rl1 = *(const u32x2*)(z1 + zf);
#pragma unroll
        for (int e = 0; e < 8; ++e) rc[e] = Z[(size_t)seq_row(b, d, p * 64 + sg * 8 + e) * NZ + zf + ck];
    };
    fetch(0);
    __syncthreads();
    for (int p = 0; p < 68; ++p) {
        float c[8];
        { float a = 0.f;
#pragma unroll
          for (int e = 0; e < 8; ++e) { a += __builtin_bit_cast(float, (unsigned)rc[e] << 16); c[e] = a; }
          tot[sg * 64 + ck] = a; }
        __syncthreads();
        { float off = 0.f;
#pragma unroll
          for (int s2 = 0; s2 < 7; ++s2) off += (s2 < sg) ? tot[s2 * 64 + ck] : 0.f;
#pragma unroll
          for (int e = 0; e < 8; ++e) Bf[(sg * 8 + e) * 64 + ck] = c[e] + off; }
        __syncthreads();
        { const int a = tok >> 4;
          float q[8], lf[8], bb[8];
          { const unsigned* pq = (const unsigned*)&rq; const unsigned* pl = (const unsigned*)&rl;
#pragma unroll
            for (int e = 0; e < 4; ++e) { q[2 * e] = bflo(pq[e]); q[2 * e + 1] = bfhi(pq[e]); lf[2 * e] = bflo(pl[e]); lf[2 * e + 1] = bfhi(pl[e]); } }
          { const f32x4 b0 = *(const LAS f32x4*)(Bf + tok * 64 + seg * 8), b1 = *(const LAS f32x4*)(Bf + tok * 64 + seg * 8 + 4);
            bb[0] = b0[0]; bb[1] = b0[1]; bb[2] = b0[2]; bb[3] = b0[3]; bb[4] = b1[0]; bb[5] = b1[1]; bb[6] = b1[2]; bb[7] = b1[3]; }
          float o[8];
#pragma unroll
          for (int e = 0; e < 8; ++e) o[e] = q[e] * __expf(bb[e]);
          { u32x4 w; w.x = pk2(o[0], o[1]); w.y = pk2(o[2], o[3]); w.z = pk2(o[4], o[5]); w.w = pk2(o[6], o[7]); *(LAS u32x4*)(Qg + tok * mx::PITCH + seg * 16) = w; }
#pragma unroll
          for (int a2 = 0; a2 < 4; ++a2) {
              if (a2 < a) continue;
              float rr[8];
              if (a2 == 0) {
#pragma unroll
                  for (int e = 0; e < 8; ++e) rr[e] = 0.f; }
              else { const f32x4 r0 = *(const LAS f32x4*)(Bf + (16 * a2 - 1) * 64 + seg * 8), r1 = *(const LAS f32x4*)(Bf + (16 * a2 - 1) * 64 + seg * 8 + 4);
                  rr[0] = r0[0]; rr[1] = r0[1]; rr[2] = r0[2]; rr[3] = r0[3]; rr[4] = r1[0]; rr[5] = r1[1]; rr[6] = r1[2]; rr[7] = r1[3]; }
              if (a2 == a) {
#pragma unroll
                  for (int e = 0; e < 8; ++e) o[e] = q[e] * __expf(bb[e] - rr[e]);
                  u32x4 w; w.x = pk2(o[0], o[1]); w.y = pk2(o[2], o[3]); w.z = pk2(o[4], o[5]); w.w = pk2(o[6], o[7]); *(LAS u32x4*)(Qa + tok * mx::PITCH + seg * 16) = w; }
#pragma unroll
              for (int e = 0; e < 8; ++e) o[e] = (1.0f - __expf(lf[e])) * __expf(rr[e] - bb[e]);
              u32x4 w; w.x = pk2(o[0], o[1]); w.y = pk2(o[2], o[3]); w.z = pk2(o[4], o[5]); w.w = pk2(o[6], o[7]); *(LAS u32x4*)(Kr + a2 * mx::IMG + tok * mx::PITCH + seg * 16) = w;
          }
#pragma unroll
          for (int e = 0; e < 4; ++e) { const int f = fs * 4 + e; const float b63 = Bf[63 * 64 + f];
              *(LAS unsigned*)(VT + f * mx::PITCH + tp * 4) = mx::rawe(rv0, e) | (mx::rawe(rv1, e) << 16);
              const float k0 = (1.0f - __expf(mx::bfe(rl0, e))) * __expf(b63 - Bf[(2 * tp) * 64 + f]), k1 = (1.0f - __expf(mx::bfe(rl1, e))) * __expf(b63 - Bf[(2 * tp + 1) * 64 + f]);
              *(LAS unsigned*)(KdT + f * mx::PITCH + tp * 4) = pk2(k0, k1); } }
        __syncthreads();
        if (p + 1 < 68) fetch(p + 1);
#pragma unroll
        for (int hh = 0; hh < 2; ++hh) { const int idx = wave + 8 * hh; if (idx < 10) { int mt, nt; mx::tile10(idx, mt, nt);
            f32x4 acc = (f32x4){0.f, 0.f, 0.f, 0.f};
            acc = MFMA16(mx::frag(Kr + nt * mx::IMG, mt, 0, fr, fq), mx::frag(Qa, nt, 0, fr, fq), acc); acc = MFMA16(mx::frag(Kr + nt * mx::IMG, mt, 1, fr, fq), mx::frag(Qa, nt, 1, fr, fq), acc);
            const int e0 = 16 * (nt - mt) + fr - 4 * fq;
            mx::store4(Pm, nt * 16 + fr, mt * 16 + fq * 4, e0 >= 0 ? acc[0] : 0.f, e0 >= 1 ? acc[1] : 0.f, e0 >= 2 ? acc[2] : 0.f, e0 >= 3 ? acc[3] : 0.f); } }
        f32x4 dec; { const f32x4 b63 = *(const LAS f32x4*)(Bf + 63 * 64 + (wave & 3) * 16 + fq * 4); dec = (f32x4){__expf(b63[0]), __expf(b63[1]), __expf(b63[2]), __expf(b63[3])}; }
        __syncthreads();
        lin_attn_os(Qg, VT, Pm, KdT, ST + (p & 1) * mx::IMG, ST + ((p + 1) & 1) * mx::IMG, S0, S1, dec, Og, b, d, p, ocol, wave, fr, fq);
        __syncthreads();
    }
}

__device__ __forceinline__ int nat_row(int b, int c, int t) { return c < 4 ? b * TCTX + c * 64 + t : MCTX + b * TLAT + (c - 4) * 64 + t; }
__device__ __forceinline__ void phase_gdnpre(const TC tc, KP P, LAS unsigned char* lds, int l) {
    const int tid = tc.tid, lane = tid & 63, wave = __builtin_amdgcn_readfirstlane(tid >> 6), fr = lane & 15, fq = lane >> 4;
    unsigned char* ws = P->ws;
    bf16_t* Z = (bf16_t*)(ws + WS_Z);
    const bf16_t* QC = (const bf16_t*)(ws + WS_HB);
    const float* AB = (const float*)(ws + WS_AB);
    LAS unsigned char* Qn = lds; LAS unsigned char* Kn = lds + mx::IMG; LAS unsigned char* Tim = lds + 2 * mx::IMG;
    LAS float* KKf = (LAS float*)(lds + 4 * mx::IMG);
    LAS float* Af = (LAS float*)(lds + 4 * mx::IMG + 64 * 68 * 4);
    LAS float* gar = (LAS float*)(lds + 4 * mx::IMG + 3 * 64 * 68 * 4);
    const int tok = tid >> 3, seg = tid & 7;
    for (int u = tc.bid; u < NB * 68 * 4; u += tc.G) {
        const int h = u & 3, c = (u >> 2) % 68, b = (u >> 2) / 68;
        { const bf16_t* qr = QC + (size_t)nat_row(b, c, tok) * 768 + h * 64 + seg * 8;
          *(LAS u32x4*)(Qn + tok * mx::PITCH + seg * 16) = *(const u32x4*)qr; *(LAS u32x4*)(Kn + tok * mx::PITCH + seg * 16) = *(const u32x4*)(qr + 256); }
        if (tid < 128) { const int d = tid >> 6, i = tid & 63, t = d ? 63 - i : i; const float* ab = AB + (size_t)nat_row(b, c, t) * 16;
            float g = ab[d * 4 + h];
#pragma unroll
            for (int o = 1; o < 64; o <<= 1) { const float x = __shfl_up(g, o); if (i >= o) g += x; }
            gar[d * 64 + i] = g; gar[128 + d * 64 + i] = ab[8 + d * 4 + h]; }
        __syncthreads();
#pragma unroll
        for (int hh = 0; hh < 2; ++hh) { const int mt = wave & 3, nt = (wave >> 2) + 2 * hh;
            f32x4 a1 = (f32x4){0.f, 0.f, 0.f, 0.f}, a2 = a1;
            const bf16x8 k0 = mx::frag(Kn, mt, 0, fr, fq), k1 = mx::frag(Kn, mt, 1, fr, fq);
            a1 = MFMA16(k0, mx::frag(Qn, nt, 0, fr, fq), a1); a1 = MFMA16(k1, mx::frag(Qn, nt, 1, fr, fq), a1);
            a2 = MFMA16(k0, mx::frag(Kn, nt, 0, fr, fq), a2); a2 = MFMA16(k1, mx::frag(Kn, nt, 1, fr, fq), a2);
            { u32x2 w; w.x = pk2(a1[0], a1[1]); w.y = pk2(a1[2], a1[3]); *(u32x2*)(Z + (size_t)nat_row(b, c, nt * 16 + fr) * NZ + ZC_GQKV + 512 + h * 64 + mt * 16 + fq * 4) = w; }
            *(LAS f32x4*)(KKf + (nt * 16 + fr) * 68 + mt * 16 + fq * 4) = a2; }
        __syncthreads();
#pragma unroll
        for (int it = 0; it < 16; ++it) { const int e = it * 512 + tid, d = e >> 12, i = (e >> 6) & 63, j = e & 63;
            const int ti = d ? 63 - i : i, tj = d ? 63 - j : j;
            Af[(d * 64 + i) * 68 + j] = j < i ? gar[128 + d * 64 + i] * KKf[ti * 68 + tj] * __expf(gar[d * 64 + i] - gar[d * 64 + j]) : 0.f; }
        __syncthreads();
        if (wave < 2) {
            const LAS float* A = Af + wave * 64 * 68; LAS unsigned char* To = Tim + wave * mx::IMG;
            float T[64];
#pragma unroll
            for (int i = 0; i < 64; ++i) {
                float acc = (i == lane) ? 1.0f : 0.0f;
#pragma unroll
                for (int j4 = 0; j4 < (i + 3) / 4; ++j4) { const f32x4 a = *(const LAS f32x4*)(A + i * 68 + j4 * 4);
#pragma unroll
                    for (int e = 0; e < 4; ++e) if (j4 * 4 + e < i) acc -= a[e] * T[j4 * 4 + e]; }
                T[i] = acc;
                *(LAS unsigned short*)(To + i * mx::PITCH + lane * 2) = (unsigned short)f2bf(acc);
            }
        }
        __syncthreads();
        { const int d = tid >> 8, i = (tid >> 2) & 63, qd = tid & 3;
          bf16_t* dst = Z + (size_t)nat_row(b, c, i) * NZ + ZC_GQKV + (h * 2 + d) * 64 + qd * 16;
          const LAS unsigned char* src = Tim + d * mx::IMG + i * mx::PITCH + qd * 32;
          *(u32x4*)dst = *(const LAS u32x4*)src; *(u32x4*)(dst + 8) = *(const LAS u32x4*)(src + 16); }
        __syncthreads();
    }
}

__device__ __forceinline__ void chain_gdn(const TC tc, KP P, LAS unsigned char* lds, int l, int chain) {
    const int tid = tc.tid, lane = tid & 63, wave = __builtin_amdgcn_readfirstlane(tid >> 6), fr = lane & 15, fq = lane >> 4;
    const int b = chain >> 3, h = (chain >> 1) & 3, d = chain & 1;
    unsigned char* ws = P->ws;
    const bf16_t* Z = (const bf16_t*)(ws + WS_Z);
    const bf16_t* QC = (const bf16_t*)(ws + WS_HB);
    const float* AB = (const float*)(ws + WS_AB);
    bf16_t* Og = (bf16_t*)(ws + (d ? WS_OB : WS_OF));
    const int ocol = 512 + h * 64;
    LAS unsigned char* Tm = lds; LAS unsigned char* QKm = lds + mx::IMG; LAS unsigned char* Kg = lds + 2 * mx::IMG; LAS unsigned char* Qg = lds + 3 * mx::IMG; LAS unsigned char* KdT = lds + 4 * mx::IMG;
    LAS unsigned char* VT = lds + 5 * mx::IMG; LAS unsigned char* RT = lds + 6 * mx::IMG; LAS unsigned char* VnT = lds + 7 * mx::IMG; LAS unsigned char* ST = lds + 8 * mx::IMG;
    LAS float* gar = (LAS float*)(lds + 10 * mx::IMG);
    for (int i = tid; i < 2 * mx::IMG / 16; i += 512) *(LAS u32x4*)(ST + i * 16) = (u32x4){0u, 0u, 0u, 0u};
    f32x4 S0 = (f32x4){0.f, 0.f, 0.f, 0.f}, S1 = S0;
    const int tok = tid >> 3, seg = tid & 7, tp = tid & 31, fs = tid >> 5;
    u32x4 rt, rqk, rq, rk; u32x2 rv0, rv1, rk0, rk1; float rla = 0.f, rbe = 0.f;
    auto fetch = [&](int p) {
        const int c = p < 4 ? (d ? 3 - p : p) : 4 + (d ? 67 - p : p - 4);
        rt = *(const u32x4*)(Z + (size_t)nat_row(b, c, tok) * NZ + ZC_GQKV + (h * 2 + d) * 64 + seg * 8);
        rqk = *(const u32x4*)(Z + (size_t)nat_row(b, c, d ? 63 - tok : tok) * NZ + ZC_GQKV + 512 + h * 64 + (d ? 7 - seg : seg) * 8);
        const bf16_t* qr = QC + (size_t)seq_row(b, d, p * 64 + tok) * 768 + h * 64 + seg * 8;
        rq = *(const u32x4*)qr; rk = *(const u32x4*)(qr + 256);
        const bf16_t* z0 = QC + (size_t)seq_row(b, d, p * 64 + 2 * tp) * 768 + h * 64 + fs * 4; const bf16_t* z1 = QC + (size_t)seq_row(b, d, p * 64 + 2 * tp + 1) * 768 + h * 64 + fs * 4;
        rv0 = *(const u32x2*)(z0 + 512); rv1 = *(const u32x2*)(z1 + 512); rk0 = *(const u32x2*)(z0 + 256); rk1 = *(const u32x2*)(z1 + 256);
        if (tid < 64) { const float* ab = AB + (size_t)seq_row(b, d, p * 64 + tid) * 16; rla = ab[d * 4 + h]; rbe = ab[8 + d * 4 + h]; }
    };
    fetch(0);
    __syncthreads();
    for (int p = 0; p < 68; ++p) {
        if (tid < 64) { float g = rla;
#pragma unroll
            for (int o = 1; o < 64; o <<= 1) { const float x = __shfl_up(g, o); if (tid >= o) g += x; }
            gar[tid] = g; gar[64 + tid] = rbe; }
        __syncthreads();
        { *(LAS u32x4*)(Tm + tok * mx::PITCH + seg * 16) = rt;
          const float gi = gar[tok], eg = __expf(gi);
          { const unsigned* pq = (const unsigned*)&rq; const unsigned* pk = (const unsigned*)&rk; u32x4 wq, wk; unsigned* oq = (unsigned*)&wq; unsigned* ok = (unsigned*)&wk;
#pragma unroll
            for (int e = 0; e < 4; ++e) { oq[e] = pk2(bflo(pq[e]) * eg, bfhi(pq[e]) * eg); ok[e] = pk2(bflo(pk[e]) * eg, bfhi(pk[e]) * eg); }
            *(LAS u32x4*)(Qg + tok * mx::PITCH + seg * 16) = wq; *(LAS u32x4*)(Kg + tok * mx::PITCH + seg * 16) = wk; }
          { const unsigned* pr = (const unsigned*)&rqk; float x[8];
#pragma unroll
            for (int e = 0; e < 4; ++e) { x[2 * e] = bflo(pr[e]); x[2 * e + 1] = bfhi(pr[e]); }
            float y[8];
#pragma unroll
            for (int e = 0; e < 8; ++e) { const int j = seg * 8 + e; const float raw = d ? x[7 - e] : x[e]; y[e] = j <= tok ? raw * __expf(gi - gar[j]) : 0.f; }
            u32x4 w; w.x = pk2(y[0], y[1]); w.y = pk2(y[2], y[3]); w.z = pk2(y[4], y[5]); w.w = pk2(y[6], y[7]); *(LAS u32x4*)(QKm + tok * mx::PITCH + seg * 16) = w; }
          const float g63 = gar[63], s0 = __expf(g63 - gar[2 * tp]), s1 = __expf(g63 - gar[2 * tp + 1]);
#pragma unroll
          for (int e = 0; e < 4; ++e) { const int f = fs * 4 + e;
              *(LAS unsigned*)(VT + f * mx::PITCH + tp * 4) = mx::rawe(rv0, e) | (mx::rawe(rv1, e) << 16);
              *(LAS unsigned*)(KdT + f * mx::PITCH + tp * 4) = pk2(mx::bfe(rk0, e) * s0, mx::bfe(rk1, e) * s1); } }
        __syncthreads();
        if (p + 1 < 68) fetch(p + 1);
        const LAS unsigned char* STc = ST + (p & 1) * mx::IMG; LAS unsigned char* STn = ST + ((p + 1) & 1) * mx::IMG;
        const int mt = wave & 3;
#pragma unroll
        for (int hh = 0; hh < 2; ++hh) { const int nt = (wave >> 2) + 2 * hh;
            f32x4 acc = (f32x4){0.f, 0.f, 0.f, 0.f};
            acc = MFMA16(mx::frag(Kg, mt, 0, fr, fq), mx::frag(STc, nt, 0, fr, fq), acc); acc = MFMA16(mx::frag(Kg, mt, 1, fr, fq), mx::frag(STc, nt, 1, fr, fq), acc);
            const u32x2 vv = *(const LAS u32x2*)(VT + (nt * 16 + fr) * mx::PITCH + (mt * 16 + fq * 4) * 2);
            const f32x4 be = *(const LAS f32x4*)(gar + 64 + mt * 16 + fq * 4);
            mx::store4(RT, nt * 16 + fr, mt * 16 + fq * 4, be[0] * (bflo(vv.x) - acc[0]), be[1] * (bfhi(vv.x) - acc[1]), be[2] * (bflo(vv.y) - acc[2]), be[3] * (bfhi(vv.y) - acc[3])); }
        __syncthreads();
#pragma unroll
        for (int hh = 0; hh < 2; ++hh) { const int nt = (wave >> 2) + 2 * hh;
            f32x4 acc = (f32x4){0.f, 0.f, 0.f, 0.f};
            acc = MFMA16(mx::frag(Tm, mt, 0, fr, fq), mx::frag(RT, nt, 0, fr, fq), acc); acc = MFMA16(mx::frag(Tm, mt, 1, fr, fq), mx::frag(RT, nt, 1, fr, fq), acc);
            mx::store4(VnT, nt * 16 + fr, mt * 16 + fq * 4, acc[0], acc[1], acc[2], acc[3]); }
        __syncthreads();
        { const float dg = __expf(gar[63]);
#pragma unroll
          for (int hh = 0; hh < 2; ++hh) { const int nt = (wave >> 2) + 2 * hh;
            f32x4 acc = (f32x4){0.f, 0.f, 0.f, 0.f};
            acc = MFMA16(mx::frag(VnT, mt, 0, fr, fq), mx::frag(QKm, nt, 0, fr, fq), acc); acc = MFMA16(mx::frag(VnT, mt, 1, fr, fq), mx::frag(QKm, nt, 1, fr, fq), acc);
            acc = MFMA16(mx::frag(STc, mt, 0, fr, fq), mx::frag(Qg, nt, 0, fr, fq), acc); acc = MFMA16(mx::frag(STc, mt, 1, fr, fq), mx::frag(Qg, nt, 1, fr, fq), acc);
            { const int row = seq_row(b, d, p * 64 + nt * 16 + fr); u32x2 w; w.x = pk2(acc[0], acc[1]); w.y = pk2(acc[2], acc[3]);
              *(u32x2*)(Og + (size_t)row * DM + ocol + mt * 16 + fq * 4) = w; }
            f32x4 sn = (hh == 0 ? S0 : S1) * dg;
            sn = MFMA16(mx::frag(KdT, mt, 0, fr, fq), mx::frag(VnT, nt, 0, fr, fq), sn); sn = MFMA16(mx::frag(KdT, mt, 1, fr, fq), mx::frag(VnT, nt, 1, fr, fq), sn);
            if (hh == 0) S0 = sn; else S1 = sn;
            mx::store4(STn, nt * 16 + fr, mt * 16 + fq * 4, sn[0], sn[1], sn[2], sn[3]); } }
        __syncthreads();
    }
}

constexpr int S5_XT = 128 * 80, S5_H = 16 * 272, S5_CH = 2 * S5_XT + 2 * S5_H;
static_assert(4 * S5_CH <= LDS_BYTES - 64, "S5 LDS");
__device__ __forceinline__ void chain_s5m(const TC tc, KP P, LAS unsigned char* lds, int l, int item) {
    const int tid = tc.tid, lane = tid & 63, wave = __builtin_amdgcn_readfirstlane(tid >> 6), fr = lane & 15, fq = lane >> 4;
    const int b = item >> 3, d = (item >> 2) & 1, gq = item & 3, ch = wave & 3, g = gq * 4 + ch;
    const bool isA = wave < 4;
    unsigned char* ws = P->ws;
    const bf16_t* Z = (const bf16_t*)(ws + WS_Z);
    bf16_t* Og = (bf16_t*)(ws + (d ? WS_OB : WS_OF));
    LAS unsigned char* base = lds + ch * S5_CH;
    const float* sp0 = (const float*)(ws + WS_S5P) + (size_t)((l * 2 + d) * 16 + g) * 64 * 34;
    bf16x8 bbf[8], ccf[4]; float ar = 0.f, ai = 0.f, hr = 0.f, hi = 0.f;
    if (isA) {
#pragma unroll
        for (int nt = 0; nt < 8; ++nt) { const int s = nt * 16 + fr, p = s & 63; const float* sp = sp0 + p * 34 + (s < 64 ? 2 : 18) + (fq & 1) * 8;
            u32x4 w = (u32x4){0u, 0u, 0u, 0u};
            if (fq < 2) { w.x = pk2(sp[0], sp[1]); w.y = pk2(sp[2], sp[3]); w.z = pk2(sp[4], sp[5]); w.w = pk2(sp[6], sp[7]); }
            bbf[nt] = __builtin_bit_cast(bf16x8, w); }
#pragma unroll
        for (int ks = 0; ks < 4; ++ks) { const int s0 = ks * 32 + fq * 8; const bool im = s0 >= 64; const float* cp = P->in[im ? 22 : 21] + ((size_t)(l * 16 + g) * 16 + fr) * 64 + (s0 & 63); const float sg = im ? -1.0f : 1.0f;
            u32x4 w; w.x = pk2(sg * cp[0], sg * cp[1]); w.y = pk2(sg * cp[2], sg * cp[3]); w.z = pk2(sg * cp[4], sg * cp[5]); w.w = pk2(sg * cp[6], sg * cp[7]);
            ccf[ks] = __builtin_bit_cast(bf16x8, w); }
    } else { ar = sp0[lane * 34]; ai = sp0[lane * 34 + 1]; }
    u32x4 uf = (u32x4){0u, 0u, 0u, 0u};
    auto fetchu = [&](int it) { if (fq < 2) uf = *(const u32x4*)(Z + (size_t)seq_row(b, d, it * 16 + fr) * NZ + ZC_SU + g * 16 + fq * 8); };
    if (isA) fetchu(0);
    constexpr int NST = TSEQ / 16;
    for (int it = 0; it < NST + 2; ++it) {
        if (isA) {
            if (it < NST) {
                const bf16x8 ua = __builtin_bit_cast(bf16x8, uf);
                if (it + 1 < NST) fetchu(it + 1);
                LAS unsigned char* xt = base + (it & 1) * S5_XT;
#pragma unroll
                for (int nt = 0; nt < 8; ++nt) { f32x4 acc = (f32x4){0.f, 0.f, 0.f, 0.f}; acc = MFMA16(ua, bbf[nt], acc);
                    *(LAS f32x4*)(xt + (nt * 16 + fr) * 80 + fq * 16) = acc; }
            }
            if (it >= 2) {
                const LAS unsigned char* hh = base + 2 * S5_XT + (it & 1) * S5_H;
                f32x4 acc = (f32x4){0.f, 0.f, 0.f, 0.f};
#pragma unroll
                for (int ks = 0; ks < 4; ++ks) acc = MFMA16(ccf[ks], *(const LAS bf16x8*)(hh + fr * 272 + (ks * 32 + fq * 8) * 2), acc);
                const int row = seq_row(b, d, (it - 2) * 16 + fr); u32x2 w; w.x = pk2(acc[0], acc[1]); w.y = pk2(acc[2], acc[3]);
                *(u32x2*)(Og + (size_t)row * DM + 768 + g * 16 + fq * 4) = w;
            }
        } else if (it >= 1 && it <= NST) {
            const LAS unsigned char* xt = base + ((it - 1) & 1) * S5_XT; LAS unsigned char* hh = base + 2 * S5_XT + ((it - 1) & 1) * S5_H;
#pragma unroll
            for (int tq = 0; tq < 4; ++tq) { const f32x4 xr = *(const LAS f32x4*)(xt + lane * 80 + tq * 16), xi = *(const LAS f32x4*)(xt + (64 + lane) * 80 + tq * 16);
#pragma unroll
                for (int e = 0; e < 4; ++e) { const float nr = ar * hr - ai * hi + xr[e], ni = ar * hi + ai * hr + xi[e]; hr = nr; hi = ni;
                    *(LAS unsigned short*)(hh + (tq * 4 + e) * 272 + lane * 2) = (unsigned short)f2bf(hr); *(LAS unsigned short*)(hh + (tq * 4 + e) * 272 + 128 + lane * 2) = (unsigned short)f2bf(hi); } }
        }
        __syncthreads();
    }
}

#ifndef CHAIN_NEW
#define CHAIN_NEW 15
#endif
__device__ __forceinline__ void phase_mixscan(const TC tc, KP P, LAS unsigned char* lds, int l) {
    for (int item = tc.bid; item < 256; item += tc.G) {
        const int kind = item >> 6, c = item & 63;
        if (kind == 0) { if (CHAIN_NEW & 1) chain_hgrn(tc, P, lds, l, c); else chain_matrix<0>(tc, P, lds, l, c); }
        else if (kind == 1) { if (CHAIN_NEW & 2) chain_ret(tc, P, lds, l, c); else chain_matrix<1>(tc, P, lds, l, c); }
        else if (kind == 2) { if (CHAIN_NEW & 4) chain_gdn(tc, P, lds, l, c); else chain_matrix<2>(tc, P, lds, l, c); }
        else { if (CHAIN_NEW & 8) chain_s5m(tc, P, lds, l, c); else chain_s5(tc, P, lds, l, c); }
    }
}

__device__ __forceinline__ void phase_combine(const TC tc, KP P, int l, int r0) {
    const int tid = tc.tid, lane = tid & 63, wave = tid >> 6;
    const int gw = tc.bid * 8 + wave, NGW = tc.G * 8;
    unsigned char* ws = P->ws;
    const bf16_t* Z = (const bf16_t*)(ws + WS_Z);
    const bf16_t* OF = (const bf16_t*)(ws + WS_OF); const bf16_t* OB = (const bf16_t*)(ws + WS_OB);
    bf16_t* CAT = (bf16_t*)(ws + WS_HB);
    const float* ghg = P->in[10] + l * 64; const float* ggd = P->in[15] + l * 64; const float* dsk = P->in[23] + l * DG;
    const int hc = (lane & 15) * 4;
    const f32x4 g_h = *(const f32x4*)(ghg + hc), g_g = *(const f32x4*)(ggd + hc);
    const f32x4 dv = *(const f32x4*)(dsk + lane * 4);
    for (int r = r0 + gw; r < MALL; r += NGW) {
        const bf16_t* zr = Z + (size_t)r * NZ;
#pragma unroll
        for (int mx = 0; mx < 3; ++mx) {
            const u32x2 a = *(const u32x2*)(OF + (size_t)r * DM + mx * 256 + lane * 4), bb = *(const u32x2*)(OB + (size_t)r * DM + mx * 256 + lane * 4);
            f32x4 o = (f32x4){bflo(a.x) + bflo(bb.x), bfhi(a.x) + bfhi(bb.x), bflo(a.y) + bflo(bb.y), bfhi(a.y) + bfhi(bb.y)};
            float ss = (o.x * o.x + o.y * o.y) + (o.z * o.z + o.w * o.w);
            ss += __shfl_xor(ss, 1); ss += __shfl_xor(ss, 2); ss += __shfl_xor(ss, 4); ss += __shfl_xor(ss, 8);
            const float rn = rsqrtf(ss * (1.0f / 64.0f) + EPS);
            o = o * rn; if (mx == 0) o = o * g_h; if (mx == 2) o = o * g_g;
            const u32x2 gt = *(const u32x2*)(zr + (mx == 0 ? ZC_HG : mx == 1 ? ZC_RG : ZC_GG) + lane * 4);
            u32x2 w; w.x = pk2(o.x * siluf_(bflo(gt.x)), o.y * siluf_(bfhi(gt.x))); w.y = pk2(o.z * siluf_(bflo(gt.y)), o.w * siluf_(bfhi(gt.y)));
            *(u32x2*)(CAT + (size_t)r * DM + mx * 256 + lane * 4) = w;
        }
        { const u32x2 a = *(const u32x2*)(OF + (size_t)r * DM + 768 + lane * 4), bb = *(const u32x2*)(OB + (size_t)r * DM + 768 + lane * 4);
          const u32x2 uu = *(const u32x2*)(zr + ZC_SU + lane * 4);
          const float y0 = bflo(a.x) + bflo(bb.x) + bflo(uu.x) * dv.x, y1 = bfhi(a.x) + bfhi(bb.x) + bfhi(uu.x) * dv.y, y2 = bflo(a.y) + bflo(bb.y) + bflo(uu.y) * dv.z, y3 = bfhi(a.y) + bfhi(bb.y) + bfhi(uu.y) * dv.w;
          u32x2 w; w.x = pk2(gelu_tanh(y0), gelu_tanh(y1)); w.y = pk2(gelu_tanh(y2), gelu_tanh(y3));
          *(u32x2*)(CAT + (size_t)r * DM + 768 + lane * 4) = w; }
    }
}

__device__ __forceinline__ void phase_glu(const TC tc, KP P, LAS unsigned char* lds, int l, int r0) {
    const int tid = tc.tid, lane = tid & 63, wave = tid >> 6;
    const int gw = tc.bid * 8 + wave, NGW = tc.G * 8;
    const int ntile = (MALL - r0) / 16;
    if (tc.bid * 8 >= ntile) return;
    unsigned char* ws = P->ws;
    const bf16_t* wg = (const bf16_t*)(ws + WS_W + (size_t)l * SZ_WL + SZ_WIN + SZ_WOUT + SZ_W1 + SZ_W2);
    for (int i = tid; i < 256 * 32; i += 512) { const int n = i >> 5, c = i & 31; *(LAS u32x4*)(lds + n * 528 + c * 16) = *(const u32x4*)(wg + n * 256 + c * 8); }
    __syncthreads();
    bf16_t* CAT = (bf16_t*)(ws + WS_HB);
    const float* bias = P->in[25] + l * DG;
    const int fr = lane & 15, fq = lane >> 4;
    for (int t = gw; t < ntile; t += NGW) {
        bf16_t* rowp = CAT + (size_t)(r0 + t * 16 + fr) * DM + 768;
        bf16x8 af[8];
#pragma unroll
        for (int ks = 0; ks < 8; ++ks) af[ks] = *(const bf16x8*)(rowp + ks * 32 + fq * 8);
        f32x4 acc[16];
#pragma unroll
        for (int nt = 0; nt < 16; ++nt) acc[nt] = (f32x4){0.f, 0.f, 0.f, 0.f};
#pragma unroll
        for (int ks = 0; ks < 8; ++ks)
#pragma unroll
            for (int nt = 0; nt < 16; ++nt) { const bf16x8 wf = *(const LAS bf16x8*)(lds + (nt * 16 + fr) * 528 + (ks * 32 + fq * 8) * 2);
                acc[nt] = __builtin_amdgcn_mfma_f32_16x16x32_bf16(wf, af[ks], acc[nt], 0, 0, 0); if ((nt & 7) == 7) asm volatile("" ::: "memory"); }
#pragma unroll
        for (int nt = 0; nt < 16; ++nt) { const int c = nt * 16 + 4 * fq; asm volatile("" ::: "memory"); const f32x4 bv = *(const f32x4*)(bias + c); const u32x2 y = *(const u32x2*)(rowp + c);
            u32x2 w; w.x = pk2(bflo(y.x) * sigmoidf_(acc[nt][0] + bv[0]), bfhi(y.x) * sigmoidf_(acc[nt][1] + bv[1])); w.y = pk2(bflo(y.y) * sigmoidf_(acc[nt][2] + bv[2]), bfhi(y.y) * sigmoidf_(acc[nt][3] + bv[3]));
            *(u32x2*)(rowp + c) = w; }
    }
}

__device__ __forceinline__ void phase_final(const TC tc, KP P) {
    const int tid = tc.tid, lane = tid & 63, wave = tid >> 6;
    const int gw = tc.bid * 8 + wave, NGW = tc.G * 8;
    const float* g = P->in[29];
    for (int r = gw; r < MLAT; r += NGW) {
        float* xr = P->out + (size_t)r * DM;
        f32x4 x[4]; float ss = 0.f;
#pragma unroll
        for (int j = 0; j < 4; ++j) { x[j] = ((const f32x4*)xr)[j * 64 + lane]; ss += (x[j].x * x[j].x + x[j].y * x[j].y) + (x[j].z * x[j].z + x[j].w * x[j].w); }
        const float rstd = rsqrtf(wave_sum(ss) * (1.0f / DM) + EPS);
#pragma unroll
        for (int j = 0; j < 4; ++j) ((f32x4*)xr)[j * 64 + lane] = x[j] * rstd * ((const f32x4*)g)[j * 64 + lane];
    }
}


#define XB_TMO      128
#define XB_XCNT(j)  (256  + 64 * (j))
#define XB_XSUB(j)  (1280 + 64 * (j))
#define XB_XGEN(j)  (2304 + 64 * (j))
#define XB_TOP      3328
#define XB_TOPGEN   3392
#define XCD_BAR_WORDS 3456
#define XB_SPIN_CAP (1u << 22)
__device__ __forceinline__ unsigned xb_ld(unsigned* p)              { return __hip_atomic_load(p, __ATOMIC_RELAXED, __HIP_MEMORY_SCOPE_AGENT); }
__device__ __forceinline__ unsigned xb_add(unsigned* p, unsigned v) { return __hip_atomic_fetch_add(p, v, __ATOMIC_RELAXED, __HIP_MEMORY_SCOPE_AGENT); }
__device__ __forceinline__ unsigned xb_xcc_id() { return (unsigned)__builtin_amdgcn_s_getreg((3 << 11) | 20) & 0xFu; }
#define XB_SPIN(cond, bar) do { unsigned _sp = 0; while (cond) { __builtin_amdgcn_s_sleep(1); \
    if ((++_sp & 255u) == 0u) { if (xb_ld(&(bar)[XB_TMO])) break; if (_sp > XB_SPIN_CAP) { atomicAdd(&(bar)[XB_TMO], 1u); break; } } } } while (0)
__device__ __forceinline__ void xcd_barrier_complete(unsigned* bar, unsigned x, unsigned G, unsigned& nloc, unsigned& nx) {
    unsigned sum, cnt, mine, sp = 0u;
    for (;;) {
        sum = 0u; cnt = 0u; mine = 0u;
#pragma unroll
        for (unsigned j = 0; j < 16; ++j) { const unsigned c = xb_ld(&bar[XB_XCNT(j)]); sum += c; cnt += (c > 0u) ? 1u : 0u; mine = (j == x) ? c : mine; }
        if (sum == G) break;
        __builtin_amdgcn_s_sleep(1);
        if ((++sp & 255u) == 0u) { if (xb_ld(&bar[XB_TMO])) break; if (sp > XB_SPIN_CAP) { atomicAdd(&bar[XB_TMO], 1u); break; } }
    }
    nloc = mine > 0u ? mine : 1u; nx = cnt > 0u ? cnt : 1u;
}
__device__ __forceinline__ void xcd_barrier(unsigned* bar, volatile LAS unsigned* st, int tid, unsigned G) {
    asm volatile("s_waitcnt vmcnt(0)" ::: "memory");
    __syncthreads();
    if (tid == 0) {
        __builtin_amdgcn_s_waitcnt(0);
        const unsigned x = xb_xcc_id();
        unsigned nloc = st[0], nx = st[1];
        if (nloc == 0u) { xcd_barrier_complete(bar, x, G, nloc, nx); st[0] = nloc; st[1] = nx; }
        const unsigned old = xb_add(&bar[XB_XSUB(x)], 1u);
        const unsigned gen = old / nloc;
        if (old + 1u == (gen + 1u) * nloc) {
            __builtin_amdgcn_fence(__ATOMIC_RELEASE, "agent");
            asm volatile("s_waitcnt vmcnt(0)" ::: "memory");
            const unsigned og = xb_add(&bar[XB_TOP], 1u);
            const unsigned tg = og / nx;
            if (og + 1u == (tg + 1u) * nx) xb_add(&bar[XB_TOPGEN], 1u);
            else XB_SPIN(xb_ld(&bar[XB_TOPGEN]) == tg, bar);
            __builtin_amdgcn_fence(__ATOMIC_ACQUIRE, "agent");
            xb_add(&bar[XB_XGEN(x)], 1u);
            asm volatile("s_waitcnt vmcnt(0)" ::: "memory");
        } else {
            XB_SPIN(xb_ld(&bar[XB_XGEN(x)]) == gen, bar);
            __builtin_amdgcn_fence(__ATOMIC_ACQUIRE, "agent");
            asm volatile("s_waitcnt vmcnt(0)" ::: "memory");
        }
    }
    __syncthreads();
}

__global__ void __launch_bounds__(512, 2) mega(Params Pk) {
    extern __shared__ __attribute__((aligned(16))) unsigned char lds_raw[];
    LAS unsigned char* lds = (LAS unsigned char*)lds_raw;
    cg::grid_group grid = cg::this_grid();
    volatile LAS unsigned* bst = (volatile LAS unsigned*)(lds + LDS_BYTES - 64);
    if (threadIdx.x < 16) bst[threadIdx.x] = 0u;
    __syncthreads();
    if (threadIdx.x == 0) (void)xb_add((unsigned*)(Pk.ws + WS_CTL) + XB_XCNT(xb_xcc_id()), 1u);
#ifndef PROBE_DUP
#define PROBE_DUP 0
#endif
    for (int phx = Pk.ph_lo * 2; phx < Pk.ph_hi * 2; ++phx) {
        const int ph = phx >> 1;
        if (phx & 1) { if (!(PROBE_DUP && ph >= 1 && ph < NPHASE - 1 && ((PROBE_DUP >> ((ph - 1) % NSP)) & 1))) continue; xcd_barrier((unsigned*)(Pk.ws + WS_CTL), bst, threadIdx.x, gridDim.x); }
        KP P = (KP)__builtin_amdgcn_kernarg_segment_ptr();
        asm volatile("" : "+s"(P));
        TC tc; tc.tid = threadIdx.x; tc.bid = blockIdx.x; tc.G = gridDim.x;
        asm volatile("" : "+v"(tc.tid)); asm volatile("" : "+s"(tc.bid)); asm volatile("" : "+s"(tc.G));
        unsigned char* ws = P->ws;
#ifndef PHMASK
#define PHMASK 0xFFFF
#endif
        if (ph == 0) { if (PHMASK & 1) phase_prologue(tc, P, lds); }
        else if (ph == NPHASE - 1) { if (PHMASK & 2) phase_final(tc, P); }
        else {
            const int l = (ph - 1) / NSP, sp = (ph - 1) % NSP;
            const int pm_off = (l == DEPTH - 1) ? 8 : 0, r0 = pm_off * 256, Mrows = MALL - r0;
#define WL(off) ((const bf16_t*)(ws + WS_W + (size_t)l * SZ_WL + (off)))
#define HB_ ((bf16_t*)(ws + WS_HB))
#define XC_ ((float*)(ws + WS_XC))
#define MODL ((const float*)(ws + WS_MOD) + (size_t)l * 9 * 6144)
            switch (sp) {
            case 0: if (PHMASK & (1 << 2)) phase_norm(tc, P, lds, l, 0, (l == 0) ? P->in[0] : (const float*)P->out, (l == 0) ? P->in[2] : (const float*)XC_, 0, true); break;
            case 1: if (PHMASK & (1 << 3)) { pg8::Gemm g{HB_, WL(0), MALL, NZ, DM, DM}; pg8::StaticOrder S; S.init(MALL, NZ, tc.G, tc.bid); pg8::EpiBf<0> E{(bf16_t*)(ws + WS_Z), NZ}; pg8::gemm_phase(tc, lds, g, S, E); } break;
            case 2: if (PHMASK & (1 << 4)) phase_mixpre(tc, P, l); break;
            case 3: if (PHMASK & (1 << 5)) { if (CHAIN_NEW & 4) phase_gdnpre(tc, P, lds, l); } break;
            case 4: if (PHMASK & (1 << 6)) phase_mixscan(tc, P, lds, l); break;
            case 5: if (PHMASK & (1 << 7)) phase_combine(tc, P, l, r0); break;
            case 6: if (PHMASK & (1 << 8)) phase_glu(tc, P, lds, l, r0); break;
            case 7: if (PHMASK & (1 << 9)) { pg8::Gemm g{HB_ + (size_t)r0 * DM, WL(SZ_WIN), Mrows, DM, DM, DM}; pg8::StaticOrder S; S.init(Mrows, DM, tc.G, tc.bid);
                      pg8::EpiRes E{(l == 0) ? P->in[0] : (const float*)P->out, (l == 0) ? P->in[2] : (const float*)XC_, P->out, XC_, MODL + 2 * DM, pm_off}; pg8::gemm_phase(tc, lds, g, S, E); } break;
            case 8: if (PHMASK & (1 << 10)) phase_norm(tc, P, lds, l, 1, P->out, XC_, r0, false); break;
            case 9: if (PHMASK & (1 << 11)) { pg8::Gemm g{HB_ + (size_t)r0 * DM, WL(SZ_WIN + SZ_WOUT), Mrows, DFF, DM, DM}; pg8::StaticOrder S; S.init(Mrows, DFF, tc.G, tc.bid); pg8::EpiBf<1> E{(bf16_t*)(ws + WS_U) + (size_t)r0 * DFF, DFF}; pg8::gemm_phase(tc, lds, g, S, E); } break;
            case 10: if (PHMASK & (1 << 12)) { pg8::Gemm g{(const bf16_t*)(ws + WS_U) + (size_t)r0 * DFF, WL(SZ_WIN + SZ_WOUT + SZ_W1), Mrows, DM, DFF, DFF}; pg8::StaticOrder S; S.init(Mrows, DM, tc.G, tc.bid);
                      pg8::EpiRes E{P->out, XC_, P->out, XC_, MODL + 5 * DM, pm_off}; pg8::gemm_phase(tc, lds, g, S, E); } break;
            }
        }
        if (ph + 1 < Pk.ph_hi) { if (ph == Pk.ph_lo) grid.sync(); else xcd_barrier((unsigned*)(P->ws + WS_CTL), bst, tc.tid, (unsigned)tc.G); }
    }
}

extern "C" void kernel_launch(void* const* d_in, const int* in_sizes, int n_in, void* d_out, int out_size, void* d_ws, size_t ws_size, hipStream_t stream) {
    static int grid = 0;
    if (grid == 0) {
        if (n_in != 30 || in_sizes[0] != MLAT * DM || out_size != MLAT * DM || ws_size < WS_TOTAL) {
            fprintf(stderr, "kernel_launch: unexpected shapes: n_in %d in0 %d out %d ws %zu (need %zu)\n", n_in, n_in > 0 ? in_sizes[0] : -1, out_size, ws_size, (size_t)WS_TOTAL); grid = -1; return; }
        int dev = 0, cus = 0, per_cu = 0;
        hipGetDevice(&dev); hipDeviceGetAttribute(&cus, hipDeviceAttributeMultiprocessorCount, dev);
        if (hipFuncSetAttribute((const void*)mega, hipFuncAttributeMaxDynamicSharedMemorySize, LDS_BYTES) != hipSuccess) { fprintf(stderr, "kernel_launch: hipFuncSetAttribute failed\n"); grid = -1; return; }
        if (hipOccupancyMaxActiveBlocksPerMultiprocessor(&per_cu, (const void*)mega, 512, LDS_BYTES) != hipSuccess || per_cu < 1) { fprintf(stderr, "kernel_launch: occupancy query failed (%d)\n", per_cu); (void)hipGetLastError(); per_cu = 1; }
        grid = cus * 1;
        if (per_cu < 1) grid = -1;
    }
    if (grid < 0) return;
    if (hipMemsetAsync((char*)d_ws + WS_CTL, 0, CTL_BYTES, stream) != hipSuccess) { fprintf(stderr, "kernel_launch: memset failed\n"); return; }
    Params p{};
    for (int i = 0; i < 30; ++i) p.in[i] = (const float*)d_in[i];
    p.out = (float*)d_out; p.ws = (unsigned char*)d_ws;
#if MK_MULTI
    for (int ph = 0; ph < NPHASE; ++ph) { p.ph_lo = ph; p.ph_hi = ph + 1; hipLaunchKernelGGL(mega, dim3(grid), dim3(512), LDS_BYTES, stream, p); }
#else
    p.ph_lo = 0; p.ph_hi = NPHASE;
    void* args[] = {&p};
    hipError_t e = hipLaunchCooperativeKernel((const void*)mega, dim3(grid), dim3(512), args, LDS_BYTES, stream);
    if (e != hipSuccess) fprintf(stderr, "cooperative launch failed: %s (grid %d)\n", hipGetErrorString(e), grid);
#endif
}
```

Baseline: 4.049 ms.

## Prefetch rows across scans and norms, hoist constants, use hardware bf16 packing

The changes touch many phases at once. Row loads in the norm, final-norm and gating phases are now software-pipelined: the next row is fetched while the current one is processed. The retention and HGRN chains double-buffer their global fetches two chunks ahead, precompute decay factors, and interleave their MFMAs. Conv weights are hoisted into registers, row index math is made uniform via readfirstlane, and float-to-bf16 packing uses the native conversion. The trade-off is higher register pressure, and the norm phase now uses contiguous row blocks per wave instead of strided rows.

```diff
diff --git a/kernel.hip b/kernel.hip
--- a/kernel.hip
+++ b/kernel.hip
@@ -6,6 +6,12 @@
 
 #ifndef MK_MULTI
 #define MK_MULTI 0
+#endif
+#ifndef CHAIN_DUP
+#define CHAIN_DUP 0
+#endif
+#ifndef HG_DUP
+#define HG_DUP 0
 #endif
 
 #define LAS __attribute__((address_space(3)))
@@ -56,7 +62,8 @@
 struct TC { int tid, bid, G; };
 
 __device__ __forceinline__ unsigned f2bf(float f) { unsigned u = __builtin_bit_cast(unsigned, f); return (u + 0x7fffu + ((u >> 16) & 1u)) >> 16; }
-__device__ __forceinline__ unsigned pk2(float lo, float hi) { return f2bf(lo) | (f2bf(hi) << 16); }
+typedef __bf16 bf16x2_t __attribute__((ext_vector_type(2)));
+__device__ __forceinline__ unsigned pk2(float lo, float hi) { const f32x2 v = {lo, hi}; return __builtin_bit_cast(unsigned, __builtin_convertvector(v, bf16x2_t)); }
 __device__ __forceinline__ float bflo(unsigned w) { return __builtin_bit_cast(float, w << 16); }
 __device__ __forceinline__ float bfhi(unsigned w) { return __builtin_bit_cast(float, w & 0xffff0000u); }
 __device__ __forceinline__ float wave_sum(float v) {
@@ -91,6 +98,8 @@
     if (j < TCTX) return b * TCTX + (d ? (TCTX - 1 - j) : j);
     const int t = j - TCTX; return MCTX + b * TLAT + (d ? (TLAT - 1 - t) : t);
 }
+
+__device__ __forceinline__ int seq_row0(int b, int d, int j0) { return __builtin_amdgcn_readfirstlane(seq_row(b, d, j0)); }
 
 namespace pg8 {
 constexpr int BM = 256, BK = 64, HALF = 128, HTB = HALF * BK * 2, STAGE_BYTES = 8 * HTB, NXCD = 8, WGM = 8;
@@ -331,17 +340,29 @@
     const float* mod = (const float*)(ws + WS_MOD) + (size_t)l * 9 * 6144;
     bf16_t* H = (bf16_t*)(ws + WS_HB);
     float* AB = (float*)(ws + WS_AB);
-    for (int r = r0 + gw; r < MALL; r += NGW) {
-        const float* xrow; int v;
-        if (r < MCTX) { xrow = src_ctx + (size_t)r * DM; v = 8; } else { xrow = src_lat + (size_t)(r - MCTX) * DM; v = (r - MCTX) >> 12; }
-        const float* sh = mod + (size_t)v * 6144 + (which ? 3 : 0) * DM; const float* scl = mod + (size_t)v * 6144 + (which ? 4 : 1) * DM;
-        f32x4 x[4]; float ss = 0.f;
-#pragma unroll
-        for (int j = 0; j < 4; ++j) { x[j] = ((const f32x4*)xrow)[j * 64 + lane]; ss += (x[j].x * x[j].x + x[j].y * x[j].y) + (x[j].z * x[j].z + x[j].w * x[j].w); }
+    const int per = (MALL - r0 + NGW - 1) / NGW, rbeg = r0 + gw * per, rend = (rbeg + per < MALL) ? rbeg + per : MALL;
+    int vcur = -1; f32x4 gs[4], sh[4], x[4], nx[4];
+    auto rowptr = [&](int r) -> const float* { return r < MCTX ? src_ctx + (size_t)r * DM : src_lat + (size_t)(r - MCTX) * DM; };
+    if (rbeg < rend) {
+#pragma unroll
+        for (int j = 0; j < 4; ++j) nx[j] = ((const f32x4*)rowptr(rbeg))[j * 64 + lane]; }
+    for (int r = rbeg; r < rend; ++r) {
+        const int v = r < MCTX ? 8 : (r - MCTX) >> 12;
+#pragma unroll
+        for (int j = 0; j < 4; ++j) x[j] = nx[j];
+        if (r + 1 < rend) {
+#pragma unroll
+            for (int j = 0; j < 4; ++j) nx[j] = ((const f32x4*)rowptr(r + 1))[j * 64 + lane]; }
+        if (v != vcur) { vcur = v;
+            const float* shp = mod + (size_t)v * 6144 + (which ? 3 : 0) * DM; const float* scl = mod + (size_t)v * 6144 + (which ? 4 : 1) * DM;
+#pragma unroll
+            for (int j = 0; j < 4; ++j) { gs[j] = ((const f32x4*)gvec)[j * 64 + lane] * (1.0f + ((const f32x4*)scl)[j * 64 + lane]); sh[j] = ((const f32x4*)shp)[j * 64 + lane]; } }
+        float ss = 0.f;
+#pragma unroll
+        for (int j = 0; j < 4; ++j) ss += (x[j].x * x[j].x + x[j].y * x[j].y) + (x[j].z * x[j].z + x[j].w * x[j].w);
         const float rstd = rsqrtf(wave_sum(ss) * (1.0f / DM) + EPS);
 #pragma unroll
-        for (int j = 0; j < 4; ++j) { const f32x4 g = ((const f32x4*)gvec)[j * 64 + lane], s1 = ((const f32x4*)scl)[j * 64 + lane], s0 = ((const f32x4*)sh)[j * 64 + lane];
-            x[j] = x[j] * rstd * g * (1.0f + s1) + s0;
+        for (int j = 0; j < 4; ++j) { x[j] = x[j] * rstd * gs[j] + sh[j];
             u32x2 w; w.x = pk2(x[j].x, x[j].y); w.y = pk2(x[j].z, x[j].w);
             ((u32x2*)(H + (size_t)r * DM))[j * 64 + lane] = w; }
         if (do_ab) {
@@ -379,6 +400,9 @@
     const float* lb = (const float*)(ws + WS_LB) + l * 2 * DG;
     const f32x2* rope = (const f32x2*)(ws + WS_ROPE);
     const float* cw = P->in[12] + (size_t)l * 9 * 768;
+    f32x4 cwr[27];
+#pragma unroll
+    for (int i = 0; i < 27; ++i) cwr[i] = *(const f32x4*)(cw + (i / 3) * 768 + (i % 3) * 256 + lane * 4);
     for (int r = gw; r < MALL; r += NGW) {
         bf16_t* zr = Z + (size_t)r * NZ;
         int pos, b, s; bool isctx = r < MCTX;
@@ -415,9 +439,9 @@
 #pragma unroll
                 for (int dx = 0; dx < 3; ++dx) { const int xx = gx + dx - 1; if (xx < 0 || xx >= W) continue;
                     const int rr = r + (dy - 1) * 64 + (dx - 1);
-                    const bf16_t* zn = Z + (size_t)rr * NZ + ZC_GQKV + lane * 4; const float* wp = cw + (dy * 3 + dx) * 768 + lane * 4;
-#pragma unroll
-                    for (int g = 0; g < 3; ++g) { const u32x2 w = *(const u32x2*)(zn + g * 256); const f32x4 k = *(const f32x4*)(wp + g * 256);
+                    const bf16_t* zn = Z + (size_t)rr * NZ + ZC_GQKV + lane * 4;
+#pragma unroll
+                    for (int g = 0; g < 3; ++g) { const u32x2 w = *(const u32x2*)(zn + g * 256); const f32x4 k = cwr[(dy * 3 + dx) * 3 + g];
                         acc[g][0] += bflo(w.x) * k.x; acc[g][1] += bfhi(w.x) * k.y; acc[g][2] += bflo(w.y) * k.z; acc[g][3] += bfhi(w.y) * k.w; } } }
 #pragma unroll
             for (int g = 0; g < 3; ++g) {
@@ -597,26 +621,26 @@
 __device__ __forceinline__ void tile10(int idx, int& mt, int& nt) { nt = idx >= 6 ? 3 : idx >= 3 ? 2 : idx >= 1 ? 1 : 0; mt = idx - (nt * (nt + 1)) / 2; }
 }
 #define MFMA16(a, b, c) __builtin_amdgcn_mfma_f32_16x16x32_bf16(a, b, c, 0, 0, 0)
+__device__ __forceinline__ float ex2(float x) { return __builtin_amdgcn_exp2f(x); }
+__device__ __forceinline__ float exn(float x) { return __builtin_amdgcn_exp2f(x * 1.4426950408889634f); }
 
 __device__ __forceinline__ void lin_attn_os(const LAS unsigned char* Qg, const LAS unsigned char* VT, const LAS unsigned char* Pm, const LAS unsigned char* KdT, const LAS unsigned char* STc, LAS unsigned char* STn,
-                                           f32x4& S0, f32x4& S1, const f32x4 dec, bf16_t* Og, int b, int d, int p, int ocol, int wave, int fr, int fq) {
-    const int mt = wave & 3;
-#pragma unroll
-    for (int hh = 0; hh < 2; ++hh) {
-        const int nt = (wave >> 2) + 2 * hh;
-        f32x4 acc = (f32x4){0.f, 0.f, 0.f, 0.f};
-        acc = MFMA16(mx::frag(VT, mt, 0, fr, fq), mx::frag(Pm, nt, 0, fr, fq), acc);
-        if (nt >= 2) acc = MFMA16(mx::frag(VT, mt, 1, fr, fq), mx::frag(Pm, nt, 1, fr, fq), acc);
-        acc = MFMA16(mx::frag(STc, mt, 0, fr, fq), mx::frag(Qg, nt, 0, fr, fq), acc);
-        acc = MFMA16(mx::frag(STc, mt, 1, fr, fq), mx::frag(Qg, nt, 1, fr, fq), acc);
-        { const int row = seq_row(b, d, p * 64 + nt * 16 + fr); u32x2 w; w.x = pk2(acc[0], acc[1]); w.y = pk2(acc[2], acc[3]);
-          *(u32x2*)(Og + (size_t)row * DM + ocol + mt * 16 + fq * 4) = w; }
-        f32x4 sn = (hh == 0 ? S0 : S1) * dec;
-        sn = MFMA16(mx::frag(KdT, mt, 0, fr, fq), mx::frag(VT, nt, 0, fr, fq), sn);
-        sn = MFMA16(mx::frag(KdT, mt, 1, fr, fq), mx::frag(VT, nt, 1, fr, fq), sn);
-        if (hh == 0) S0 = sn; else S1 = sn;
-        mx::store4(STn, nt * 16 + fr, mt * 16 + fq * 4, sn[0], sn[1], sn[2], sn[3]);
-    }
+                                           f32x4& S0, f32x4& S1, const f32x4 dec, bf16_t* Og, int r0, int dirs, int ocol, int wave, int fr, int fq) {
+    const int mt = wave & 3, n0 = wave >> 2, n1 = n0 + 2;
+    const bf16x8 vx0 = mx::frag(VT, mt, 0, fr, fq), vx1 = mx::frag(VT, mt, 1, fr, fq), sx0 = mx::frag(STc, mt, 0, fr, fq), sx1 = mx::frag(STc, mt, 1, fr, fq), kx0 = mx::frag(KdT, mt, 0, fr, fq), kx1 = mx::frag(KdT, mt, 1, fr, fq);
+    const bf16x8 pa0 = mx::frag(Pm, n0, 0, fr, fq), pa1 = mx::frag(Pm, n0, 1, fr, fq), pb0 = mx::frag(Pm, n1, 0, fr, fq), pb1 = mx::frag(Pm, n1, 1, fr, fq);
+    const bf16x8 qa0 = mx::frag(Qg, n0, 0, fr, fq), qa1 = mx::frag(Qg, n0, 1, fr, fq), qb0 = mx::frag(Qg, n1, 0, fr, fq), qb1 = mx::frag(Qg, n1, 1, fr, fq);
+    const bf16x8 va0 = mx::frag(VT, n0, 0, fr, fq), va1 = mx::frag(VT, n0, 1, fr, fq), vb0 = mx::frag(VT, n1, 0, fr, fq), vb1 = mx::frag(VT, n1, 1, fr, fq);
+    f32x4 oa = (f32x4){0.f, 0.f, 0.f, 0.f}, ob = oa, sa = S0 * dec, sb = S1 * dec;
+    oa = MFMA16(vx0, pa0, oa); ob = MFMA16(vx0, pb0, ob); sa = MFMA16(kx0, va0, sa); sb = MFMA16(kx0, vb0, sb);
+    oa = MFMA16(vx1, pa1, oa); ob = MFMA16(vx1, pb1, ob); sa = MFMA16(kx1, va1, sa); sb = MFMA16(kx1, vb1, sb);
+    oa = MFMA16(sx0, qa0, oa); ob = MFMA16(sx0, qb0, ob);
+    oa = MFMA16(sx1, qa1, oa); ob = MFMA16(sx1, qb1, ob);
+    S0 = sa; S1 = sb;
+    mx::store4(STn, n0 * 16 + fr, mt * 16 + fq * 4, sa[0], sa[1], sa[2], sa[3]);
+    mx::store4(STn, n1 * 16 + fr, mt * 16 + fq * 4, sb[0], sb[1], sb[2], sb[3]);
+    { const unsigned off = (unsigned)(r0 + dirs * (n0 * 16 + fr)) * DM + ocol + mt * 16 + fq * 4; u32x2 w; w.x = pk2(oa[0], oa[1]); w.y = pk2(oa[2], oa[3]); *(u32x2*)(Og + off) = w; }
+    { const unsigned off = (unsigned)(r0 + dirs * (n1 * 16 + fr)) * DM + ocol + mt * 16 + fq * 4; u32x2 w; w.x = pk2(ob[0], ob[1]); w.y = pk2(ob[2], ob[3]); *(u32x2*)(Og + off) = w; }
 }
 
 __device__ __forceinline__ void chain_ret(const TC tc, KP P, LAS unsigned char* lds, int l, int chain) {
@@ -633,40 +657,48 @@
     f32x4 S0 = (f32x4){0.f, 0.f, 0.f, 0.f}, S1 = S0;
     const f32x4 dec = (f32x4){1.f, 1.f, 1.f, 1.f} * exp2f(64.0f * lg2);
     const int tok = tid >> 3, seg = tid & 7, tp = tid & 31, fs = tid >> 5;
-    u32x4 rq, rk; u32x2 rv0, rv1, rk0, rk1;
-    auto fetch = [&](int p) {
-        const bf16_t* zr = Z + (size_t)seq_row(b, d, p * 64 + tok) * NZ + h * 64 + seg * 8;
+    struct RS { u32x4 rq, rk; u32x2 rv0, rv1, rk0, rk1; };
+    RS RA, RB;
+    auto fetch = [&](int p, RS& R) {
+        auto& rq = R.rq; auto& rk = R.rk; auto& rv0 = R.rv0; auto& rv1 = R.rv1; auto& rk0 = R.rk0; auto& rk1 = R.rk1;
+        const int r0 = seq_row0(b, d, p * 64), dirs = d ? -1 : 1;
+        const bf16_t* zr = Z + ((unsigned)(r0 + dirs * tok) * NZ + h * 64 + seg * 8);
         rq = *(const u32x4*)(zr + ZC_RQ); rk = *(const u32x4*)(zr + ZC_RK);
-        const bf16_t* z0 = Z + (size_t)seq_row(b, d, p * 64 + 2 * tp) * NZ + h * 64 + fs * 4; const bf16_t* z1 = Z + (size_t)seq_row(b, d, p * 64 + 2 * tp + 1) * NZ + h * 64 + fs * 4;
+        const bf16_t* z0 = Z + ((unsigned)(r0 + dirs * 2 * tp) * NZ + h * 64 + fs * 4); const bf16_t* z1 = z0 + dirs * NZ;
         rv0 = *(const u32x2*)(z0 + ZC_RV); rv1 = *(const u32x2*)(z1 + ZC_RV); rk0 = *(const u32x2*)(z0 + ZC_RK); rk1 = *(const u32x2*)(z1 + ZC_RK);
     };
-    fetch(0);
+    const float sc = ex2((float)(tok + 1) * lg2), s0 = ex2((float)(63 - 2 * tp) * lg2), s1 = ex2((float)(62 - 2 * tp) * lg2);
+    int pmt[2], pnt[2]; float pf[2][4];
+#pragma unroll
+    for (int hh = 0; hh < 2; ++hh) { int idx = wave + 8 * hh; if (idx >= 10) idx -= 8; mx::tile10(idx, pmt[hh], pnt[hh]);
+        const int e0 = 16 * (pnt[hh] - pmt[hh]) + fr - 4 * fq;
+#pragma unroll
+        for (int r = 0; r < 4; ++r) pf[hh][r] = (e0 - r) >= 0 ? ex2((float)(e0 - r) * lg2) : 0.f; }
+    fetch(0, RA); fetch(1, RB);
     __syncthreads();
-    for (int p = 0; p < 68; ++p) {
+    auto step = [&](int p, RS& R) {
+        auto& rq = R.rq; auto& rk = R.rk; auto& rv0 = R.rv0; auto& rv1 = R.rv1; auto& rk0 = R.rk0; auto& rk1 = R.rk1;
         { *(LAS u32x4*)(Qn + tok * mx::PITCH + seg * 16) = rq; *(LAS u32x4*)(Kn + tok * mx::PITCH + seg * 16) = rk;
-          const float sc = exp2f((float)(tok + 1) * lg2); u32x4 g;
+          u32x4 g;
           g.x = pk2(bflo(rq.x) * sc, bfhi(rq.x) * sc); g.y = pk2(bflo(rq.y) * sc, bfhi(rq.y) * sc); g.z = pk2(bflo(rq.z) * sc, bfhi(rq.z) * sc); g.w = pk2(bflo(rq.w) * sc, bfhi(rq.w) * sc);
           *(LAS u32x4*)(Qg + tok * mx::PITCH + seg * 16) = g;
-          const float s0 = exp2f((float)(63 - 2 * tp) * lg2), s1 = exp2f((float)(62 - 2 * tp) * lg2);
 #pragma unroll
           for (int e = 0; e < 4; ++e) { const int f = fs * 4 + e;
               *(LAS unsigned*)(VT + f * mx::PITCH + tp * 4) = mx::rawe(rv0, e) | (mx::rawe(rv1, e) << 16);
               *(LAS unsigned*)(KdT + f * mx::PITCH + tp * 4) = pk2(mx::bfe(rk0, e) * s0, mx::bfe(rk1, e) * s1); } }
         __syncthreads();
-        if (p + 1 < 68) fetch(p + 1);
-#pragma unroll
-        for (int hh = 0; hh < 2; ++hh) { const int idx = wave + 8 * hh; if (idx < 10) { int mt, nt; mx::tile10(idx, mt, nt);
-            f32x4 acc = (f32x4){0.f, 0.f, 0.f, 0.f};
-            acc = MFMA16(mx::frag(Kn, mt, 0, fr, fq), mx::frag(Qn, nt, 0, fr, fq), acc); acc = MFMA16(mx::frag(Kn, mt, 1, fr, fq), mx::frag(Qn, nt, 1, fr, fq), acc);
-            const int e0 = 16 * (nt - mt) + fr - 4 * fq;
-            float v[4];
-#pragma unroll
-            for (int r = 0; r < 4; ++r) { const int e = e0 - r; v[r] = e >= 0 ? acc[r] * exp2f((float)e * lg2) : 0.f; }
-            mx::store4(Pm, nt * 16 + fr, mt * 16 + fq * 4, v[0], v[1], v[2], v[3]); } }
-        __syncthreads();
-        lin_attn_os(Qg, VT, Pm, KdT, ST + (p & 1) * mx::IMG, ST + ((p + 1) & 1) * mx::IMG, S0, S1, dec, Og, b, d, p, ocol, wave, fr, fq);
-        __syncthreads();
-    }
+        if (p + 2 < 68) fetch(p + 2, R);
+        { const bf16x8 ka0 = mx::frag(Kn, pmt[0], 0, fr, fq), ka1 = mx::frag(Kn, pmt[0], 1, fr, fq), kb0 = mx::frag(Kn, pmt[1], 0, fr, fq), kb1 = mx::frag(Kn, pmt[1], 1, fr, fq);
+          const bf16x8 qa0 = mx::frag(Qn, pnt[0], 0, fr, fq), qa1 = mx::frag(Qn, pnt[0], 1, fr, fq), qb0 = mx::frag(Qn, pnt[1], 0, fr, fq), qb1 = mx::frag(Qn, pnt[1], 1, fr, fq);
+          f32x4 a0 = (f32x4){0.f, 0.f, 0.f, 0.f}, a1 = a0;
+          a0 = MFMA16(ka0, qa0, a0); a1 = MFMA16(kb0, qb0, a1); a0 = MFMA16(ka1, qa1, a0); a1 = MFMA16(kb1, qb1, a1);
+          mx::store4(Pm, pnt[0] * 16 + fr, pmt[0] * 16 + fq * 4, a0[0] * pf[0][0], a0[1] * pf[0][1], a0[2] * pf[0][2], a0[3] * pf[0][3]);
+          mx::store4(Pm, pnt[1] * 16 + fr, pmt[1] * 16 + fq * 4, a1[0] * pf[1][0], a1[1] * pf[1][1], a1[2] * pf[1][2], a1[3] * pf[1][3]); }
+        __syncthreads();
+        lin_attn_os(Qg, VT, Pm, KdT, ST + (p & 1) * mx::IMG, ST + ((p + 1) & 1) * mx::IMG, S0, S1, dec, Og, seq_row0(b, d, p * 64), d ? -1 : 1, ocol, wave, fr, fq);
+        __syncthreads();
+    };
+    for (int p = 0; p < 68; p += 2) { step(p, RA); step(p + 1, RB); }
 }
 
 __device__ __forceinline__ void chain_hgrn(const TC tc, KP P, LAS unsigned char* lds, int l, int chain) {
@@ -679,139 +711,155 @@
     LAS unsigned char* Qa = lds; LAS unsigned char* Qg = lds + mx::IMG; LAS unsigned char* KdT = lds + 2 * mx::IMG; LAS unsigned char* VT = lds + 3 * mx::IMG; LAS unsigned char* Pm = lds + 4 * mx::IMG;
     LAS unsigned char* ST = lds + 5 * mx::IMG; LAS unsigned char* Kr = lds + 7 * mx::IMG;
     LAS float* Bf = (LAS float*)(lds + 11 * mx::IMG);
-    LAS float* tot = (LAS float*)(lds + 11 * mx::IMG + 16384);
+    LAS unsigned char* LT = lds + 11 * mx::IMG + 16384; LAS unsigned char* Lm = LT + mx::IMG;
+    for (int i = tid; i < 64 * 32; i += 512) { const int r = i >> 5, c2 = (i & 31) * 2; *(LAS unsigned*)(Lm + r * mx::PITCH + c2 * 2) = (c2 <= r ? 0x3F80u : 0u) | (c2 + 1 <= r ? 0x3F800000u : 0u); }
     for (int i = tid; i < 3 * mx::IMG / 16; i += 512) *(LAS u32x4*)(Pm + i * 16) = (u32x4){0u, 0u, 0u, 0u};
     f32x4 S0 = (f32x4){0.f, 0.f, 0.f, 0.f}, S1 = S0;
-    const int tok = tid >> 3, seg = tid & 7, tp = tid & 31, fs = tid >> 5, ck = tid & 63, sg = tid >> 6;
     const int zf = ZC_HF + d * 256 + h * 64;
-    u32x4 rq, rl; u32x2 rv0, rv1, rl0, rl1; unsigned short rc[8];
-    auto fetch = [&](int p) {
-        const bf16_t* zr = Z + (size_t)seq_row(b, d, p * 64 + tok) * NZ + seg * 8;
+    struct RS { u32x4 rq, rl; u32x2 rv0, rv1, rl0, rl1; };
+    RS RA, RB;
+    auto fetch = [&](int p, RS& R) {
+        int t2 = tid; asm volatile("" : "+v"(t2)); const int tok = t2 >> 3, seg = t2 & 7, tp = t2 & 31, fs = t2 >> 5;
+        auto& rq = R.rq; auto& rl = R.rl; auto& rv0 = R.rv0; auto& rv1 = R.rv1; auto& rl0 = R.rl0; auto& rl1 = R.rl1;
+        const int r0 = seq_row0(b, d, p * 64), dirs = d ? -1 : 1;
+        const bf16_t* zr = Z + ((unsigned)(r0 + dirs * tok) * NZ + seg * 8);
         rq = *(const u32x4*)(zr + ZC_HQ + h * 64); rl = *(const u32x4*)(zr + zf);
-        const bf16_t* z0 = Z + (size_t)seq_row(b, d, p * 64 + 2 * tp) * NZ + fs * 4; const bf16_t* z1 = Z + (size_t)seq_row(b, d, p * 64 + 2 * tp + 1) * NZ + fs * 4;
+        const bf16_t* z0 = Z + ((unsigned)(r0 + dirs * 2 * tp) * NZ + fs * 4); const bf16_t* z1 = z0 + dirs * NZ;
         rv0 = *(const u32x2*)(z0 + ZC_HI + h * 64); rv1 = *(const u32x2*)(z1 + ZC_HI + h * 64); rl0 = *(const u32x2*)(z0 + zf); rl1 = *(const u32x2*)(z1 + zf);
-#pragma unroll
-        for (int e = 0; e < 8; ++e) rc[e] = Z[(size_t)seq_row(b, d, p * 64 + sg * 8 + e) * NZ + zf + ck];
     };
-    fetch(0);
+    int pmt[2], pnt[2];
+#pragma unroll
+    for (int hh = 0; hh < 2; ++hh) { int idx = wave + 8 * hh; if (idx >= 10) idx -= 8; mx::tile10(idx, pmt[hh], pnt[hh]); }
+    const int asub = wave >> 1;
+    fetch(0, RA); fetch(1, RB);
     __syncthreads();
-    for (int p = 0; p < 68; ++p) {
-        float c[8];
-        { float a = 0.f;
-#pragma unroll
-          for (int e = 0; e < 8; ++e) { a += __builtin_bit_cast(float, (unsigned)rc[e] << 16); c[e] = a; }
-          tot[sg * 64 + ck] = a; }
-        __syncthreads();
-        { float off = 0.f;
-#pragma unroll
-          for (int s2 = 0; s2 < 7; ++s2) off += (s2 < sg) ? tot[s2 * 64 + ck] : 0.f;
-#pragma unroll
-          for (int e = 0; e < 8; ++e) Bf[(sg * 8 + e) * 64 + ck] = c[e] + off; }
-        __syncthreads();
-        { const int a = tok >> 4;
-          float q[8], lf[8], bb[8];
-          { const unsigned* pq = (const unsigned*)&rq; const unsigned* pl = (const unsigned*)&rl;
-#pragma unroll
-            for (int e = 0; e < 4; ++e) { q[2 * e] = bflo(pq[e]); q[2 * e + 1] = bfhi(pq[e]); lf[2 * e] = bflo(pl[e]); lf[2 * e + 1] = bfhi(pl[e]); } }
-          { const f32x4 b0 = *(const LAS f32x4*)(Bf + tok * 64 + seg * 8), b1 = *(const LAS f32x4*)(Bf + tok * 64 + seg * 8 + 4);
-            bb[0] = b0[0]; bb[1] = b0[1]; bb[2] = b0[2]; bb[3] = b0[3]; bb[4] = b1[0]; bb[5] = b1[1]; bb[6] = b1[2]; bb[7] = b1[3]; }
+    auto step = [&](int p, RS& R) {
+        int t2 = tid; asm volatile("" : "+v"(t2)); const int tok = t2 >> 3, seg = t2 & 7, tp = t2 & 31, fs = t2 >> 5;
+        auto& rq = R.rq; auto& rl = R.rl; auto& rv0 = R.rv0; auto& rv1 = R.rv1; auto& rl0 = R.rl0; auto& rl1 = R.rl1;
+#pragma unroll
+        for (int e = 0; e < 4; ++e) *(LAS unsigned*)(LT + (fs * 4 + e) * mx::PITCH + tp * 4) = mx::rawe(rl0, e) | (mx::rawe(rl1, e) << 16);
+        __syncthreads();
+        { const int mtc = wave & 3, na = wave >> 2, nb = na + 2;
+          const bf16x8 x0 = mx::frag(LT, mtc, 0, fr, fq), x1 = mx::frag(LT, mtc, 1, fr, fq), ya0 = mx::frag(Lm, na, 0, fr, fq), ya1 = mx::frag(Lm, na, 1, fr, fq), yb0 = mx::frag(Lm, nb, 0, fr, fq), yb1 = mx::frag(Lm, nb, 1, fr, fq);
+          f32x4 a0 = (f32x4){0.f, 0.f, 0.f, 0.f}, a1 = a0;
+          a0 = MFMA16(x0, ya0, a0); a1 = MFMA16(x0, yb0, a1); a0 = MFMA16(x1, ya1, a0); a1 = MFMA16(x1, yb1, a1);
+          *(LAS f32x4*)(Bf + (na * 16 + fr) * 64 + mtc * 16 + fq * 4) = a0 * 1.4426950408889634f; *(LAS f32x4*)(Bf + (nb * 16 + fr) * 64 + mtc * 16 + fq * 4) = a1 * 1.4426950408889634f; }
+        __syncthreads();
+        float q[8], kk[8], bb[8];
+        { const unsigned* pq = (const unsigned*)&rq; const unsigned* pl = (const unsigned*)&rl;
+#pragma unroll
+          for (int e = 0; e < 4; ++e) { q[2 * e] = bflo(pq[e]); q[2 * e + 1] = bfhi(pq[e]); kk[2 * e] = 1.0f - exn(bflo(pl[e])); kk[2 * e + 1] = 1.0f - exn(bfhi(pl[e])); } }
+        { const f32x4 b0 = *(const LAS f32x4*)(Bf + tok * 64 + seg * 8), b1 = *(const LAS f32x4*)(Bf + tok * 64 + seg * 8 + 4);
+          bb[0] = b0[0]; bb[1] = b0[1]; bb[2] = b0[2]; bb[3] = b0[3]; bb[4] = b1[0]; bb[5] = b1[1]; bb[6] = b1[2]; bb[7] = b1[3]; }
+        {
           float o[8];
 #pragma unroll
-          for (int e = 0; e < 8; ++e) o[e] = q[e] * __expf(bb[e]);
+          for (int e = 0; e < 8; ++e) o[e] = q[e] * ex2(bb[e]);
           { u32x4 w; w.x = pk2(o[0], o[1]); w.y = pk2(o[2], o[3]); w.z = pk2(o[4], o[5]); w.w = pk2(o[6], o[7]); *(LAS u32x4*)(Qg + tok * mx::PITCH + seg * 16) = w; }
-#pragma unroll
-          for (int a2 = 0; a2 < 4; ++a2) {
-              if (a2 < a) continue;
+          for (int a2 = asub; a2 < 4; ++a2) {
               float rr[8];
               if (a2 == 0) {
 #pragma unroll
                   for (int e = 0; e < 8; ++e) rr[e] = 0.f; }
               else { const f32x4 r0 = *(const LAS f32x4*)(Bf + (16 * a2 - 1) * 64 + seg * 8), r1 = *(const LAS f32x4*)(Bf + (16 * a2 - 1) * 64 + seg * 8 + 4);
                   rr[0] = r0[0]; rr[1] = r0[1]; rr[2] = r0[2]; rr[3] = r0[3]; rr[4] = r1[0]; rr[5] = r1[1]; rr[6] = r1[2]; rr[7] = r1[3]; }
-              if (a2 == a) {
-#pragma unroll
-                  for (int e = 0; e < 8; ++e) o[e] = q[e] * __expf(bb[e] - rr[e]);
+              if (a2 == asub) {
+#pragma unroll
+                  for (int e = 0; e < 8; ++e) o[e] = q[e] * ex2(bb[e] - rr[e]);
                   u32x4 w; w.x = pk2(o[0], o[1]); w.y = pk2(o[2], o[3]); w.z = pk2(o[4], o[5]); w.w = pk2(o[6], o[7]); *(LAS u32x4*)(Qa + tok * mx::PITCH + seg * 16) = w; }
 #pragma unroll
-              for (int e = 0; e < 8; ++e) o[e] = (1.0f - __expf(lf[e])) * __expf(rr[e] - bb[e]);
+              for (int e = 0; e < 8; ++e) o[e] = kk[e] * ex2(rr[e] - bb[e]);
               u32x4 w; w.x = pk2(o[0], o[1]); w.y = pk2(o[2], o[3]); w.z = pk2(o[4], o[5]); w.w = pk2(o[6], o[7]); *(LAS u32x4*)(Kr + a2 * mx::IMG + tok * mx::PITCH + seg * 16) = w;
           }
 #pragma unroll
           for (int e = 0; e < 4; ++e) { const int f = fs * 4 + e; const float b63 = Bf[63 * 64 + f];
               *(LAS unsigned*)(VT + f * mx::PITCH + tp * 4) = mx::rawe(rv0, e) | (mx::rawe(rv1, e) << 16);
-              const float k0 = (1.0f - __expf(mx::bfe(rl0, e))) * __expf(b63 - Bf[(2 * tp) * 64 + f]), k1 = (1.0f - __expf(mx::bfe(rl1, e))) * __expf(b63 - Bf[(2 * tp + 1) * 64 + f]);
+              const float k0 = (1.0f - exn(mx::bfe(rl0, e))) * ex2(b63 - Bf[(2 * tp) * 64 + f]), k1 = (1.0f - exn(mx::bfe(rl1, e))) * ex2(b63 - Bf[(2 * tp + 1) * 64 + f]);
               *(LAS unsigned*)(KdT + f * mx::PITCH + tp * 4) = pk2(k0, k1); } }
         __syncthreads();
-        if (p + 1 < 68) fetch(p + 1);
-#pragma unroll
-        for (int hh = 0; hh < 2; ++hh) { const int idx = wave + 8 * hh; if (idx < 10) { int mt, nt; mx::tile10(idx, mt, nt);
-            f32x4 acc = (f32x4){0.f, 0.f, 0.f, 0.f};
-            acc = MFMA16(mx::frag(Kr + nt * mx::IMG, mt, 0, fr, fq), mx::frag(Qa, nt, 0, fr, fq), acc); acc = MFMA16(mx::frag(Kr + nt * mx::IMG, mt, 1, fr, fq), mx::frag(Qa, nt, 1, fr, fq), acc);
-            const int e0 = 16 * (nt - mt) + fr - 4 * fq;
-            mx::store4(Pm, nt * 16 + fr, mt * 16 + fq * 4, e0 >= 0 ? acc[0] : 0.f, e0 >= 1 ? acc[1] : 0.f, e0 >= 2 ? acc[2] : 0.f, e0 >= 3 ? acc[3] : 0.f); } }
-        f32x4 dec; { const f32x4 b63 = *(const LAS f32x4*)(Bf + 63 * 64 + (wave & 3) * 16 + fq * 4); dec = (f32x4){__expf(b63[0]), __expf(b63[1]), __expf(b63[2]), __expf(b63[3])}; }
-        __syncthreads();
-        lin_attn_os(Qg, VT, Pm, KdT, ST + (p & 1) * mx::IMG, ST + ((p + 1) & 1) * mx::IMG, S0, S1, dec, Og, b, d, p, ocol, wave, fr, fq);
-        __syncthreads();
-    }
+        for (int rep4 = 0; rep4 < 1 + ((HG_DUP >> 4) & 1); ++rep4) if (p + 2 < 68) fetch(p + 2, R);
+        for (int rep3 = 0; rep3 < 1 + ((HG_DUP >> 2) & 1); ++rep3)
+        { const LAS unsigned char* KrA = Kr + pnt[0] * mx::IMG; const LAS unsigned char* KrB = Kr + pnt[1] * mx::IMG;
+          const bf16x8 ka0 = mx::frag(KrA, pmt[0], 0, fr, fq), ka1 = mx::frag(KrA, pmt[0], 1, fr, fq), kb0 = mx::frag(KrB, pmt[1], 0, fr, fq), kb1 = mx::frag(KrB, pmt[1], 1, fr, fq);
+          const bf16x8 qa0 = mx::frag(Qa, pnt[0], 0, fr, fq), qa1 = mx::frag(Qa, pnt[0], 1, fr, fq), qb0 = mx::frag(Qa, pnt[1], 0, fr, fq), qb1 = mx::frag(Qa, pnt[1], 1, fr, fq);
+          f32x4 a0 = (f32x4){0.f, 0.f, 0.f, 0.f}, a1 = a0;
+          a0 = MFMA16(ka0, qa0, a0); a1 = MFMA16(kb0, qb0, a1); a0 = MFMA16(ka1, qa1, a0); a1 = MFMA16(kb1, qb1, a1);
+          const int ea = 16 * (pnt[0] - pmt[0]) + fr - 4 * fq, eb = 16 * (pnt[1] - pmt[1]) + fr - 4 * fq;
+          mx::store4(Pm, pnt[0] * 16 + fr, pmt[0] * 16 + fq * 4, ea >= 0 ? a0[0] : 0.f, ea >= 1 ? a0[1] : 0.f, ea >= 2 ? a0[2] : 0.f, ea >= 3 ? a0[3] : 0.f);
+          mx::store4(Pm, pnt[1] * 16 + fr, pmt[1] * 16 + fq * 4, eb >= 0 ? a1[0] : 0.f, eb >= 1 ? a1[1] : 0.f, eb >= 2 ? a1[2] : 0.f, eb >= 3 ? a1[3] : 0.f); }
+        f32x4 dec; { const f32x4 b63 = *(const LAS f32x4*)(Bf + 63 * 64 + (wave & 3) * 16 + fq * 4); dec = (f32x4){ex2(b63[0]), ex2(b63[1]), ex2(b63[2]), ex2(b63[3])}; }
+        __syncthreads();
+        if (HG_DUP & 8) { f32x4 t0 = S0, t1 = S1; lin_attn_os(Qg, VT, Pm, KdT, ST + (p & 1) * mx::IMG, ST + ((p + 1) & 1) * mx::IMG, t0, t1, dec, Og, seq_row0(b, d, p * 64), d ? -1 : 1, ocol, wave, fr, fq); asm volatile("" :: "v"(t0), "v"(t1)); }
+        lin_attn_os(Qg, VT, Pm, KdT, ST + (p & 1) * mx::IMG, ST + ((p + 1) & 1) * mx::IMG, S0, S1, dec, Og, seq_row0(b, d, p * 64), d ? -1 : 1, ocol, wave, fr, fq);
+        __syncthreads();
+    };
+    for (int p = 0; p < 68; p += 2) { step(p, RA); step(p + 1, RB); }
 }
 
 __device__ __forceinline__ int nat_row(int b, int c, int t) { return c < 4 ? b * TCTX + c * 64 + t : MCTX + b * TLAT + (c - 4) * 64 + t; }
+constexpr int GP_WAVE = 64 * 68 * 4 + 512;
+static_assert(8 * GP_WAVE <= LDS_BYTES - 64, "gdnpre LDS");
 __device__ __forceinline__ void phase_gdnpre(const TC tc, KP P, LAS unsigned char* lds, int l) {
-    const int tid = tc.tid, lane = tid & 63, wave = __builtin_amdgcn_readfirstlane(tid >> 6), fr = lane & 15, fq = lane >> 4;
+    const int tid = tc.tid, wave = __builtin_amdgcn_readfirstlane(tid >> 6);
     unsigned char* ws = P->ws;
     bf16_t* Z = (bf16_t*)(ws + WS_Z);
     const bf16_t* QC = (const bf16_t*)(ws + WS_HB);
-    const float* AB = (const float*)(ws + WS_AB);
-    LAS unsigned char* Qn = lds; LAS unsigned char* Kn = lds + mx::IMG; LAS unsigned char* Tim = lds + 2 * mx::IMG;
-    LAS float* KKf = (LAS float*)(lds + 4 * mx::IMG);
-    LAS float* Af = (LAS float*)(lds + 4 * mx::IMG + 64 * 68 * 4);
-    LAS float* gar = (LAS float*)(lds + 4 * mx::IMG + 3 * 64 * 68 * 4);
-    const int tok = tid >> 3, seg = tid & 7;
-    for (int u = tc.bid; u < NB * 68 * 4; u += tc.G) {
-        const int h = u & 3, c = (u >> 2) % 68, b = (u >> 2) / 68;
-        { const bf16_t* qr = QC + (size_t)nat_row(b, c, tok) * 768 + h * 64 + seg * 8;
-          *(LAS u32x4*)(Qn + tok * mx::PITCH + seg * 16) = *(const u32x4*)qr; *(LAS u32x4*)(Kn + tok * mx::PITCH + seg * 16) = *(const u32x4*)(qr + 256); }
-        if (tid < 128) { const int d = tid >> 6, i = tid & 63, t = d ? 63 - i : i; const float* ab = AB + (size_t)nat_row(b, c, t) * 16;
-            float g = ab[d * 4 + h];
-#pragma unroll
-            for (int o = 1; o < 64; o <<= 1) { const float x = __shfl_up(g, o); if (i >= o) g += x; }
-            gar[d * 64 + i] = g; gar[128 + d * 64 + i] = ab[8 + d * 4 + h]; }
-        __syncthreads();
-#pragma unroll
-        for (int hh = 0; hh < 2; ++hh) { const int mt = wave & 3, nt = (wave >> 2) + 2 * hh;
-            f32x4 a1 = (f32x4){0.f, 0.f, 0.f, 0.f}, a2 = a1;
-            const bf16x8 k0 = mx::frag(Kn, mt, 0, fr, fq), k1 = mx::frag(Kn, mt, 1, fr, fq);
-            a1 = MFMA16(k0, mx::frag(Qn, nt, 0, fr, fq), a1); a1 = MFMA16(k1, mx::frag(Qn, nt, 1, fr, fq), a1);
-            a2 = MFMA16(k0, mx::frag(Kn, nt, 0, fr, fq), a2); a2 = MFMA16(k1, mx::frag(Kn, nt, 1, fr, fq), a2);
-            { u32x2 w; w.x = pk2(a1[0], a1[1]); w.y = pk2(a1[2], a1[3]); *(u32x2*)(Z + (size_t)nat_row(b, c, nt * 16 + fr) * NZ + ZC_GQKV + 512 + h * 64 + mt * 16 + fq * 4) = w; }
-            *(LAS f32x4*)(KKf + (nt * 16 + fr) * 68 + mt * 16 + fq * 4) = a2; }
-        __syncthreads();
-#pragma unroll
-        for (int it = 0; it < 16; ++it) { const int e = it * 512 + tid, d = e >> 12, i = (e >> 6) & 63, j = e & 63;
-            const int ti = d ? 63 - i : i, tj = d ? 63 - j : j;
-            Af[(d * 64 + i) * 68 + j] = j < i ? gar[128 + d * 64 + i] * KKf[ti * 68 + tj] * __expf(gar[d * 64 + i] - gar[d * 64 + j]) : 0.f; }
-        __syncthreads();
-        if (wave < 2) {
-            const LAS float* A = Af + wave * 64 * 68; LAS unsigned char* To = Tim + wave * mx::IMG;
-            float T[64];
-#pragma unroll
-            for (int i = 0; i < 64; ++i) {
-                float acc = (i == lane) ? 1.0f : 0.0f;
-#pragma unroll
-                for (int j4 = 0; j4 < (i + 3) / 4; ++j4) { const f32x4 a = *(const LAS f32x4*)(A + i * 68 + j4 * 4);
-#pragma unroll
-                    for (int e = 0; e < 4; ++e) if (j4 * 4 + e < i) acc -= a[e] * T[j4 * 4 + e]; }
+    float* AB = (float*)(ws + WS_AB);
+    LAS unsigned char* wl = lds + wave * GP_WAVE;
+    LAS unsigned char* Kn = wl; LAS float* Af = (LAS float*)wl; LAS float* gb = (LAS float*)(wl + 64 * 68 * 4);
+    for (int task = tc.bid * 8 + wave; task < NB * 68 * 4 * 2; task += tc.G * 8) {
+        int t2 = tid; asm volatile("" : "+v"(t2)); const int lane = t2 & 63, fr = lane & 15, fq = lane >> 4;
+        const int d = task & 1, h = (task >> 1) & 3, c = (task >> 3) % 68, b = (task >> 3) / 68;
+        const int cb = __builtin_amdgcn_readfirstlane(nat_row(b, c, 0));
+#pragma unroll
+        for (int it = 0; it < 8; ++it) { const int row = it * 8 + (lane >> 3), seg = lane & 7;
+            *(LAS u32x4*)(Kn + row * mx::PITCH + seg * 16) = *(const u32x4*)(QC + ((unsigned)(cb + row) * 768 + 256 + h * 64 + seg * 8)); }
+        { const int t = d ? 63 - lane : lane; const float* ab = AB + (unsigned)(cb + t) * 16; float g = ab[d * 4 + h]; const float be = ab[8 + d * 4 + h];
+#pragma unroll
+          for (int o = 1; o < 64; o <<= 1) { const float x = __shfl_up(g, o); if (lane >= o) g += x; }
+          AB[(unsigned)(cb + lane) * 16 + d * 4 + h] = g;
+          gb[lane] = g; gb[64 + lane] = be; }
+        asm volatile("s_waitcnt lgkmcnt(0)" ::: "memory");
+        bf16x8 kf[4][2];
+#pragma unroll
+        for (int mt = 0; mt < 4; ++mt) { kf[mt][0] = mx::frag(Kn, mt, 0, fr, fq); kf[mt][1] = mx::frag(Kn, mt, 1, fr, fq); }
+        asm volatile("s_waitcnt lgkmcnt(0)" ::: "memory");
+#pragma unroll
+        for (int nt = 0; nt < 4; ++nt) { const int n = nt * 16 + fr, i = d ? 63 - n : n; const float gi = gb[i], bi = gb[64 + i];
+#pragma unroll
+            for (int mt = 0; mt < 4; ++mt) { f32x4 kk = (f32x4){0.f, 0.f, 0.f, 0.f}; kk = MFMA16(kf[mt][0], kf[nt][0], kk); kk = MFMA16(kf[mt][1], kf[nt][1], kk);
+                const int m0 = mt * 16 + fq * 4; float v[4];
+#pragma unroll
+                for (int r = 0; r < 4; ++r) { const int j = d ? 63 - (m0 + r) : m0 + r; v[r] = j < i ? bi * kk[r] * exn(gi - gb[j]) : 0.f; }
+                if (d) *(LAS f32x4*)(Af + i * 68 + (60 - m0)) = (f32x4){v[3], v[2], v[1], v[0]}; else *(LAS f32x4*)(Af + i * 68 + m0) = (f32x4){v[0], v[1], v[2], v[3]};
+                asm volatile("" ::: "memory"); } }
+        asm volatile("s_waitcnt lgkmcnt(0)" ::: "memory");
+        {
+            LAS unsigned char* Tl = wl + lane * 2;
+            float T[64]; f32x4 rw[16];
+            rw[0] = *(const LAS f32x4*)(Af + 68);
+            T[0] = (lane == 0) ? 1.0f : 0.0f;
+            *(LAS unsigned short*)Tl = (unsigned short)f2bf(T[0]);
+#pragma unroll
+            for (int i = 1; i < 64; ++i) {
+                float ac[4] = {(i == lane) ? 1.0f : 0.0f, 0.f, 0.f, 0.f};
+#pragma unroll
+                for (int j4 = 0; j4 < (i + 3) / 4; ++j4) {
+#pragma unroll
+                    for (int e = 0; e < 4; ++e) if (j4 * 4 + e < i) ac[e] -= rw[j4][e] * T[j4 * 4 + e];
+                    if (i + 1 < 64) { asm volatile("" ::: "memory"); rw[j4] = *(const LAS f32x4*)(Af + (i + 1) * 68 + j4 * 4); } }
+                if (i + 1 < 64 && (i + 4) / 4 > (i + 3) / 4) rw[(i + 3) / 4] = *(const LAS f32x4*)(Af + (i + 1) * 68 + ((i + 3) / 4) * 4);
+                const float acc = (ac[0] + ac[1]) + (ac[2] + ac[3]);
                 T[i] = acc;
-                *(LAS unsigned short*)(To + i * mx::PITCH + lane * 2) = (unsigned short)f2bf(acc);
+                asm volatile("" ::: "memory");
+                *(LAS unsigned short*)(Tl + i * 272) = (unsigned short)f2bf(acc);
             }
         }
-        __syncthreads();
-        { const int d = tid >> 8, i = (tid >> 2) & 63, qd = tid & 3;
-          bf16_t* dst = Z + (size_t)nat_row(b, c, i) * NZ + ZC_GQKV + (h * 2 + d) * 64 + qd * 16;
-          const LAS unsigned char* src = Tim + d * mx::IMG + i * mx::PITCH + qd * 32;
-          *(u32x4*)dst = *(const LAS u32x4*)src; *(u32x4*)(dst + 8) = *(const LAS u32x4*)(src + 16); }
-        __syncthreads();
+        asm volatile("s_waitcnt lgkmcnt(0)" ::: "memory");
+#pragma unroll
+        for (int it = 0; it < 8; ++it) { const int row = it * 8 + (lane >> 3), seg = lane & 7;
+            *(u32x4*)(Z + ((unsigned)(cb + row) * NZ + ZC_GQKV + (h * 2 + d) * 64 + seg * 8)) = *(const LAS u32x4*)(wl + row * 272 + seg * 16); }
+        asm volatile("s_waitcnt lgkmcnt(0)" ::: "memory");
     }
 }
 
@@ -826,79 +874,91 @@
     const int ocol = 512 + h * 64;
     LAS unsigned char* Tm = lds; LAS unsigned char* QKm = lds + mx::IMG; LAS unsigned char* Kg = lds + 2 * mx::IMG; LAS unsigned char* Qg = lds + 3 * mx::IMG; LAS unsigned char* KdT = lds + 4 * mx::IMG;
     LAS unsigned char* VT = lds + 5 * mx::IMG; LAS unsigned char* RT = lds + 6 * mx::IMG; LAS unsigned char* VnT = lds + 7 * mx::IMG; LAS unsigned char* ST = lds + 8 * mx::IMG;
-    LAS float* gar = (LAS float*)(lds + 10 * mx::IMG);
+    LAS unsigned char* Qn = lds + 10 * mx::IMG; LAS unsigned char* Kn = lds + 11 * mx::IMG;
+    LAS float* garb = (LAS float*)(lds + 12 * mx::IMG);
     for (int i = tid; i < 2 * mx::IMG / 16; i += 512) *(LAS u32x4*)(ST + i * 16) = (u32x4){0u, 0u, 0u, 0u};
+    for (int i = tid; i < mx::IMG / 16; i += 512) *(LAS u32x4*)(QKm + i * 16) = (u32x4){0u, 0u, 0u, 0u};
     f32x4 S0 = (f32x4){0.f, 0.f, 0.f, 0.f}, S1 = S0;
-    const int tok = tid >> 3, seg = tid & 7, tp = tid & 31, fs = tid >> 5;
-    u32x4 rt, rqk, rq, rk; u32x2 rv0, rv1, rk0, rk1; float rla = 0.f, rbe = 0.f;
-    auto fetch = [&](int p) {
+    struct RS { u32x4 rt, rq, rk; u32x2 rv0, rv1, rk0, rk1; float rla, rbe; };
+    RS RA, RB; RA.rla = RA.rbe = RB.rla = RB.rbe = 0.f;
+    auto fetch = [&](int p, RS& R) {
+        int t2 = tid; asm volatile("" : "+v"(t2)); const int tok = t2 >> 3, seg = t2 & 7, tp = t2 & 31, fs = t2 >> 5;
+        auto& rt = R.rt; auto& rq = R.rq; auto& rk = R.rk; auto& rv0 = R.rv0; auto& rv1 = R.rv1; auto& rk0 = R.rk0; auto& rk1 = R.rk1; auto& rla = R.rla; auto& rbe = R.rbe;
         const int c = p < 4 ? (d ? 3 - p : p) : 4 + (d ? 67 - p : p - 4);
-        rt = *(const u32x4*)(Z + (size_t)nat_row(b, c, tok) * NZ + ZC_GQKV + (h * 2 + d) * 64 + seg * 8);
-        rqk = *(const u32x4*)(Z + (size_t)nat_row(b, c, d ? 63 - tok : tok) * NZ + ZC_GQKV + 512 + h * 64 + (d ? 7 - seg : seg) * 8);
-        const bf16_t* qr = QC + (size_t)seq_row(b, d, p * 64 + tok) * 768 + h * 64 + seg * 8;
+        const int cb = __builtin_amdgcn_readfirstlane(nat_row(b, c, 0)), r0 = seq_row0(b, d, p * 64), dirs = d ? -1 : 1;
+        rt = *(const u32x4*)(Z + ((unsigned)(cb + tok) * NZ + ZC_GQKV + (h * 2 + d) * 64 + seg * 8));
+        const bf16_t* qr = QC + ((unsigned)(r0 + dirs * tok) * 768 + h * 64 + seg * 8);
         rq = *(const u32x4*)qr; rk = *(const u32x4*)(qr + 256);
-        const bf16_t* z0 = QC + (size_t)seq_row(b, d, p * 64 + 2 * tp) * 768 + h * 64 + fs * 4; const bf16_t* z1 = QC + (size_t)seq_row(b, d, p * 64 + 2 * tp + 1) * 768 + h * 64 + fs * 4;
+        const bf16_t* z0 = QC + ((unsigned)(r0 + dirs * 2 * tp) * 768 + h * 64 + fs * 4); const bf16_t* z1 = z0 + dirs * 768;
         rv0 = *(const u32x2*)(z0 + 512); rv1 = *(const u32x2*)(z1 + 512); rk0 = *(const u32x2*)(z0 + 256); rk1 = *(const u32x2*)(z1 + 256);
-        if (tid < 64) { const float* ab = AB + (size_t)seq_row(b, d, p * 64 + tid) * 16; rla = ab[d * 4 + h]; rbe = ab[8 + d * 4 + h]; }
+        if (tid < 64) { rla = AB[(unsigned)(cb + tid) * 16 + d * 4 + h]; rbe = AB[(unsigned)(r0 + dirs * tid) * 16 + 8 + d * 4 + h]; }
     };
-    fetch(0);
+    fetch(0, RA); fetch(1, RB);
+    if (tid < 64) { garb[tid] = RA.rla; garb[64 + tid] = RA.rbe; }
     __syncthreads();
-    for (int p = 0; p < 68; ++p) {
-        if (tid < 64) { float g = rla;
-#pragma unroll
-            for (int o = 1; o < 64; o <<= 1) { const float x = __shfl_up(g, o); if (tid >= o) g += x; }
-            gar[tid] = g; gar[64 + tid] = rbe; }
-        __syncthreads();
+    const int mt = wave & 3, n0 = wave >> 2, n1 = n0 + 2;
+    auto step = [&](int p, RS& R, RS& RN) {
+        int t2 = tid; asm volatile("" : "+v"(t2)); const int tok = t2 >> 3, seg = t2 & 7, tp = t2 & 31, fs = t2 >> 5;
+        auto& rt = R.rt; auto& rq = R.rq; auto& rk = R.rk; auto& rv0 = R.rv0; auto& rv1 = R.rv1; auto& rk0 = R.rk0; auto& rk1 = R.rk1; auto& rla = R.rla; auto& rbe = R.rbe;
+        const LAS float* gar = garb + (p & 1) * 128;
         { *(LAS u32x4*)(Tm + tok * mx::PITCH + seg * 16) = rt;
-          const float gi = gar[tok], eg = __expf(gi);
+          const float gi = gar[tok], eg = exn(gi);
           { const unsigned* pq = (const unsigned*)&rq; const unsigned* pk = (const unsigned*)&rk; u32x4 wq, wk; unsigned* oq = (unsigned*)&wq; unsigned* ok = (unsigned*)&wk;
 #pragma unroll
             for (int e = 0; e < 4; ++e) { oq[e] = pk2(bflo(pq[e]) * eg, bfhi(pq[e]) * eg); ok[e] = pk2(bflo(pk[e]) * eg, bfhi(pk[e]) * eg); }
             *(LAS u32x4*)(Qg + tok * mx::PITCH + seg * 16) = wq; *(LAS u32x4*)(Kg + tok * mx::PITCH + seg * 16) = wk; }
-          { const unsigned* pr = (const unsigned*)&rqk; float x[8];
-#pragma unroll
-            for (int e = 0; e < 4; ++e) { x[2 * e] = bflo(pr[e]); x[2 * e + 1] = bfhi(pr[e]); }
-            float y[8];
-#pragma unroll
-            for (int e = 0; e < 8; ++e) { const int j = seg * 8 + e; const float raw = d ? x[7 - e] : x[e]; y[e] = j <= tok ? raw * __expf(gi - gar[j]) : 0.f; }
-            u32x4 w; w.x = pk2(y[0], y[1]); w.y = pk2(y[2], y[3]); w.z = pk2(y[4], y[5]); w.w = pk2(y[6], y[7]); *(LAS u32x4*)(QKm + tok * mx::PITCH + seg * 16) = w; }
-          const float g63 = gar[63], s0 = __expf(g63 - gar[2 * tp]), s1 = __expf(g63 - gar[2 * tp + 1]);
+          *(LAS u32x4*)(Qn + tok * mx::PITCH + seg * 16) = rq; *(LAS u32x4*)(Kn + tok * mx::PITCH + seg * 16) = rk;
+          const float g63 = gar[63], s0 = exn(g63 - gar[2 * tp]), s1 = exn(g63 - gar[2 * tp + 1]);
 #pragma unroll
           for (int e = 0; e < 4; ++e) { const int f = fs * 4 + e;
               *(LAS unsigned*)(VT + f * mx::PITCH + tp * 4) = mx::rawe(rv0, e) | (mx::rawe(rv1, e) << 16);
               *(LAS unsigned*)(KdT + f * mx::PITCH + tp * 4) = pk2(mx::bfe(rk0, e) * s0, mx::bfe(rk1, e) * s1); } }
         __syncthreads();
-        if (p + 1 < 68) fetch(p + 1);
+        if (p + 2 < 68) fetch(p + 2, R);
         const LAS unsigned char* STc = ST + (p & 1) * mx::IMG; LAS unsigned char* STn = ST + ((p + 1) & 1) * mx::IMG;
-        const int mt = wave & 3;
-#pragma unroll
-        for (int hh = 0; hh < 2; ++hh) { const int nt = (wave >> 2) + 2 * hh;
-            f32x4 acc = (f32x4){0.f, 0.f, 0.f, 0.f};
-            acc = MFMA16(mx::frag(Kg, mt, 0, fr, fq), mx::frag(STc, nt, 0, fr, fq), acc); acc = MFMA16(mx::frag(Kg, mt, 1, fr, fq), mx::frag(STc, nt, 1, fr, fq), acc);
-            const u32x2 vv = *(const LAS u32x2*)(VT + (nt * 16 + fr) * mx::PITCH + (mt * 16 + fq * 4) * 2);
-            const f32x4 be = *(const LAS f32x4*)(gar + 64 + mt * 16 + fq * 4);
-            mx::store4(RT, nt * 16 + fr, mt * 16 + fq * 4, be[0] * (bflo(vv.x) - acc[0]), be[1] * (bfhi(vv.x) - acc[1]), be[2] * (bflo(vv.y) - acc[2]), be[3] * (bfhi(vv.y) - acc[3])); }
-        __syncthreads();
-#pragma unroll
-        for (int hh = 0; hh < 2; ++hh) { const int nt = (wave >> 2) + 2 * hh;
-            f32x4 acc = (f32x4){0.f, 0.f, 0.f, 0.f};
-            acc = MFMA16(mx::frag(Tm, mt, 0, fr, fq), mx::frag(RT, nt, 0, fr, fq), acc); acc = MFMA16(mx::frag(Tm, mt, 1, fr, fq), mx::frag(RT, nt, 1, fr, fq), acc);
-            mx::store4(VnT, nt * 16 + fr, mt * 16 + fq * 4, acc[0], acc[1], acc[2], acc[3]); }
-        __syncthreads();
-        { const float dg = __expf(gar[63]);
-#pragma unroll
-          for (int hh = 0; hh < 2; ++hh) { const int nt = (wave >> 2) + 2 * hh;
-            f32x4 acc = (f32x4){0.f, 0.f, 0.f, 0.f};
-            acc = MFMA16(mx::frag(VnT, mt, 0, fr, fq), mx::frag(QKm, nt, 0, fr, fq), acc); acc = MFMA16(mx::frag(VnT, mt, 1, fr, fq), mx::frag(QKm, nt, 1, fr, fq), acc);
-            acc = MFMA16(mx::frag(STc, mt, 0, fr, fq), mx::frag(Qg, nt, 0, fr, fq), acc); acc = MFMA16(mx::frag(STc, mt, 1, fr, fq), mx::frag(Qg, nt, 1, fr, fq), acc);
-            { const int row = seq_row(b, d, p * 64 + nt * 16 + fr); u32x2 w; w.x = pk2(acc[0], acc[1]); w.y = pk2(acc[2], acc[3]);
-              *(u32x2*)(Og + (size_t)row * DM + ocol + mt * 16 + fq * 4) = w; }
-            f32x4 sn = (hh == 0 ? S0 : S1) * dg;
-            sn = MFMA16(mx::frag(KdT, mt, 0, fr, fq), mx::frag(VnT, nt, 0, fr, fq), sn); sn = MFMA16(mx::frag(KdT, mt, 1, fr, fq), mx::frag(VnT, nt, 1, fr, fq), sn);
-            if (hh == 0) S0 = sn; else S1 = sn;
-            mx::store4(STn, nt * 16 + fr, mt * 16 + fq * 4, sn[0], sn[1], sn[2], sn[3]); } }
-        __syncthreads();
-    }
+        { const bf16x8 x0 = mx::frag(Kg, mt, 0, fr, fq), x1 = mx::frag(Kg, mt, 1, fr, fq), ya0 = mx::frag(STc, n0, 0, fr, fq), ya1 = mx::frag(STc, n0, 1, fr, fq), yb0 = mx::frag(STc, n1, 0, fr, fq), yb1 = mx::frag(STc, n1, 1, fr, fq);
+          const u32x2 va = *(const LAS u32x2*)(VT + (n0 * 16 + fr) * mx::PITCH + (mt * 16 + fq * 4) * 2), vb = *(const LAS u32x2*)(VT + (n1 * 16 + fr) * mx::PITCH + (mt * 16 + fq * 4) * 2);
+          const f32x4 be = *(const LAS f32x4*)(gar + 64 + mt * 16 + fq * 4);
+          f32x4 a0 = (f32x4){0.f, 0.f, 0.f, 0.f}, a1 = a0;
+          a0 = MFMA16(x0, ya0, a0); a1 = MFMA16(x0, yb0, a1); a0 = MFMA16(x1, ya1, a0); a1 = MFMA16(x1, yb1, a1);
+          mx::store4(RT, n0 * 16 + fr, mt * 16 + fq * 4, be[0] * (bflo(va.x) - a0[0]), be[1] * (bfhi(va.x) - a0[1]), be[2] * (bflo(va.y) - a0[2]), be[3] * (bfhi(va.y) - a0[3]));
+          mx::store4(RT, n1 * 16 + fr, mt * 16 + fq * 4, be[0] * (bflo(vb.x) - a1[0]), be[1] * (bfhi(vb.x) - a1[1]), be[2] * (bflo(vb.y) - a1[2]), be[3] * (bfhi(vb.y) - a1[3])); }
+        { int pm0, pn0, pm1, pn1; { int i0 = wave, i1 = wave + 8; if (i1 >= 10) i1 -= 8; mx::tile10(i0, pm0, pn0); mx::tile10(i1, pm1, pn1); }
+          const bf16x8 ka0 = mx::frag(Kn, pm0, 0, fr, fq), ka1 = mx::frag(Kn, pm0, 1, fr, fq), kb0 = mx::frag(Kn, pm1, 0, fr, fq), kb1 = mx::frag(Kn, pm1, 1, fr, fq);
+          const bf16x8 qa0 = mx::frag(Qn, pn0, 0, fr, fq), qa1 = mx::frag(Qn, pn0, 1, fr, fq), qb0 = mx::frag(Qn, pn1, 0, fr, fq), qb1 = mx::frag(Qn, pn1, 1, fr, fq);
+          f32x4 a0 = (f32x4){0.f, 0.f, 0.f, 0.f}, a1 = a0;
+          a0 = MFMA16(ka0, qa0, a0); a1 = MFMA16(kb0, qb0, a1); a0 = MFMA16(ka1, qa1, a0); a1 = MFMA16(kb1, qb1, a1);
+          { const int i = pn0 * 16 + fr, j0 = pm0 * 16 + fq * 4; const float gi = gar[i]; const f32x4 gj = *(const LAS f32x4*)(gar + j0);
+            mx::store4(QKm, i, j0, j0 <= i ? a0[0] * exn(gi - gj[0]) : 0.f, j0 + 1 <= i ? a0[1] * exn(gi - gj[1]) : 0.f, j0 + 2 <= i ? a0[2] * exn(gi - gj[2]) : 0.f, j0 + 3 <= i ? a0[3] * exn(gi - gj[3]) : 0.f); }
+          { const int i = pn1 * 16 + fr, j0 = pm1 * 16 + fq * 4; const float gi = gar[i]; const f32x4 gj = *(const LAS f32x4*)(gar + j0);
+            mx::store4(QKm, i, j0, j0 <= i ? a1[0] * exn(gi - gj[0]) : 0.f, j0 + 1 <= i ? a1[1] * exn(gi - gj[1]) : 0.f, j0 + 2 <= i ? a1[2] * exn(gi - gj[2]) : 0.f, j0 + 3 <= i ? a1[3] * exn(gi - gj[3]) : 0.f); } }
+        __syncthreads();
+        { const bf16x8 x0 = mx::frag(Tm, mt, 0, fr, fq), x1 = mx::frag(Tm, mt, 1, fr, fq), ya0 = mx::frag(RT, n0, 0, fr, fq), ya1 = mx::frag(RT, n0, 1, fr, fq), yb0 = mx::frag(RT, n1, 0, fr, fq), yb1 = mx::frag(RT, n1, 1, fr, fq);
+          f32x4 a0 = (f32x4){0.f, 0.f, 0.f, 0.f}, a1 = a0;
+          a0 = MFMA16(x0, ya0, a0); a1 = MFMA16(x0, yb0, a1); a0 = MFMA16(x1, ya1, a0); a1 = MFMA16(x1, yb1, a1);
+          mx::store4(VnT, n0 * 16 + fr, mt * 16 + fq * 4, a0[0], a0[1], a0[2], a0[3]);
+          mx::store4(VnT, n1 * 16 + fr, mt * 16 + fq * 4, a1[0], a1[1], a1[2], a1[3]); }
+        __syncthreads();
+        { const float dg = exn(gar[63]);
+          const bf16x8 vx0 = mx::frag(VnT, mt, 0, fr, fq), vx1 = mx::frag(VnT, mt, 1, fr, fq), sx0 = mx::frag(STc, mt, 0, fr, fq), sx1 = mx::frag(STc, mt, 1, fr, fq), kx0 = mx::frag(KdT, mt, 0, fr, fq), kx1 = mx::frag(KdT, mt, 1, fr, fq);
+          const bf16x8 pa0 = mx::frag(QKm, n0, 0, fr, fq), pa1 = mx::frag(QKm, n0, 1, fr, fq), pb0 = mx::frag(QKm, n1, 0, fr, fq), pb1 = mx::frag(QKm, n1, 1, fr, fq);
+          const bf16x8 qa0 = mx::frag(Qg, n0, 0, fr, fq), qa1 = mx::frag(Qg, n0, 1, fr, fq), qb0 = mx::frag(Qg, n1, 0, fr, fq), qb1 = mx::frag(Qg, n1, 1, fr, fq);
+          const bf16x8 va0 = mx::frag(VnT, n0, 0, fr, fq), va1 = mx::frag(VnT, n0, 1, fr, fq), vb0 = mx::frag(VnT, n1, 0, fr, fq), vb1 = mx::frag(VnT, n1, 1, fr, fq);
+          f32x4 oa = (f32x4){0.f, 0.f, 0.f, 0.f}, ob = oa, sa = S0 * dg, sb = S1 * dg;
+          oa = MFMA16(vx0, pa0, oa); ob = MFMA16(vx0, pb0, ob); sa = MFMA16(kx0, va0, sa); sb = MFMA16(kx0, vb0, sb);
+          oa = MFMA16(vx1, pa1, oa); ob = MFMA16(vx1, pb1, ob); sa = MFMA16(kx1, va1, sa); sb = MFMA16(kx1, vb1, sb);
+          oa = MFMA16(sx0, qa0, oa); ob = MFMA16(sx0, qb0, ob);
+          oa = MFMA16(sx1, qa1, oa); ob = MFMA16(sx1, qb1, ob);
+          S0 = sa; S1 = sb;
+          mx::store4(STn, n0 * 16 + fr, mt * 16 + fq * 4, sa[0], sa[1], sa[2], sa[3]);
+          mx::store4(STn, n1 * 16 + fr, mt * 16 + fq * 4, sb[0], sb[1], sb[2], sb[3]);
+          const int r0 = seq_row0(b, d, p * 64), dirs = d ? -1 : 1;
+          { const unsigned off = (unsigned)(r0 + dirs * (n0 * 16 + fr)) * DM + ocol + mt * 16 + fq * 4; u32x2 w; w.x = pk2(oa[0], oa[1]); w.y = pk2(oa[2], oa[3]); *(u32x2*)(Og + off) = w; }
+          { const unsigned off = (unsigned)(r0 + dirs * (n1 * 16 + fr)) * DM + ocol + mt * 16 + fq * 4; u32x2 w; w.x = pk2(ob[0], ob[1]); w.y = pk2(ob[2], ob[3]); *(u32x2*)(Og + off) = w; } }
+        if (tid < 64 && p + 1 < 68) { LAS float* gn = garb + ((p + 1) & 1) * 128; gn[tid] = RN.rla; gn[64 + tid] = RN.rbe; }
+        __syncthreads();
+    };
+    for (int p = 0; p < 68; p += 2) { step(p, RA, RB); step(p + 1, RB, RA); }
 }
 
 constexpr int S5_XT = 128 * 80, S5_H = 16 * 272, S5_CH = 2 * S5_XT + 2 * S5_H;
@@ -920,19 +980,21 @@
             if (fq < 2) { w.x = pk2(sp[0], sp[1]); w.y = pk2(sp[2], sp[3]); w.z = pk2(sp[4], sp[5]); w.w = pk2(sp[6], sp[7]); }
             bbf[nt] = __builtin_bit_cast(bf16x8, w); }
 #pragma unroll
-        for (int ks = 0; ks < 4; ++ks) { const int s0 = ks * 32 + fq * 8; const bool im = s0 >= 64; const float* cp = P->in[im ? 22 : 21] + ((size_t)(l * 16 + g) * 16 + fr) * 64 + (s0 & 63); const float sg = im ? -1.0f : 1.0f;
-            u32x4 w; w.x = pk2(sg * cp[0], sg * cp[1]); w.y = pk2(sg * cp[2], sg * cp[3]); w.z = pk2(sg * cp[4], sg * cp[5]); w.w = pk2(sg * cp[6], sg * cp[7]);
+        for (int ks = 0; ks < 4; ++ks) { const int p0 = ks * 16 + fq * 4;
+            const float* cr = P->in[21] + ((size_t)(l * 16 + g) * 16 + fr) * 64 + p0; const float* ci = P->in[22] + ((size_t)(l * 16 + g) * 16 + fr) * 64 + p0;
+            u32x4 w; w.x = pk2(cr[0], -ci[0]); w.y = pk2(cr[1], -ci[1]); w.z = pk2(cr[2], -ci[2]); w.w = pk2(cr[3], -ci[3]);
             ccf[ks] = __builtin_bit_cast(bf16x8, w); }
     } else { ar = sp0[lane * 34]; ai = sp0[lane * 34 + 1]; }
-    u32x4 uf = (u32x4){0u, 0u, 0u, 0u};
-    auto fetchu = [&](int it) { if (fq < 2) uf = *(const u32x4*)(Z + (size_t)seq_row(b, d, it * 16 + fr) * NZ + ZC_SU + g * 16 + fq * 8); };
-    if (isA) fetchu(0);
+    u32x4 uf = (u32x4){0u, 0u, 0u, 0u}, uf2 = uf;
+    auto fetchu = [&](int it, u32x4& dst) { if (fq < 2) dst = *(const u32x4*)(Z + ((unsigned)(seq_row0(b, d, it * 16) + (d ? -fr : fr)) * NZ + ZC_SU + g * 16 + fq * 8)); };
+    if (isA) { fetchu(0, uf); fetchu(1, uf2); }
     constexpr int NST = TSEQ / 16;
+#pragma unroll 1
     for (int it = 0; it < NST + 2; ++it) {
         if (isA) {
             if (it < NST) {
                 const bf16x8 ua = __builtin_bit_cast(bf16x8, uf);
-                if (it + 1 < NST) fetchu(it + 1);
+                uf = uf2; if (it + 2 < NST) fetchu(it + 2, uf2);
                 LAS unsigned char* xt = base + (it & 1) * S5_XT;
 #pragma unroll
                 for (int nt = 0; nt < 8; ++nt) { f32x4 acc = (f32x4){0.f, 0.f, 0.f, 0.f}; acc = MFMA16(ua, bbf[nt], acc);
@@ -943,8 +1005,8 @@
                 f32x4 acc = (f32x4){0.f, 0.f, 0.f, 0.f};
 #pragma unroll
                 for (int ks = 0; ks < 4; ++ks) acc = MFMA16(ccf[ks], *(const LAS bf16x8*)(hh + fr * 272 + (ks * 32 + fq * 8) * 2), acc);
-                const int row = seq_row(b, d, (it - 2) * 16 + fr); u32x2 w; w.x = pk2(acc[0], acc[1]); w.y = pk2(acc[2], acc[3]);
-                *(u32x2*)(Og + (size_t)row * DM + 768 + g * 16 + fq * 4) = w;
+                const unsigned off = (unsigned)(seq_row0(b, d, (it - 2) * 16) + (d ? -fr : fr)) * DM + 768 + g * 16 + fq * 4; u32x2 w; w.x = pk2(acc[0], acc[1]); w.y = pk2(acc[2], acc[3]);
+                *(u32x2*)(Og + off) = w;
             }
         } else if (it >= 1 && it <= NST) {
             const LAS unsigned char* xt = base + ((it - 1) & 1) * S5_XT; LAS unsigned char* hh = base + 2 * S5_XT + ((it - 1) & 1) * S5_H;
@@ -952,7 +1014,7 @@
             for (int tq = 0; tq < 4; ++tq) { const f32x4 xr = *(const LAS f32x4*)(xt + lane * 80 + tq * 16), xi = *(const LAS f32x4*)(xt + (64 + lane) * 80 + tq * 16);
 #pragma unroll
                 for (int e = 0; e < 4; ++e) { const float nr = ar * hr - ai * hi + xr[e], ni = ar * hi + ai * hr + xi[e]; hr = nr; hi = ni;
-                    *(LAS unsigned short*)(hh + (tq * 4 + e) * 272 + lane * 2) = (unsigned short)f2bf(hr); *(LAS unsigned short*)(hh + (tq * 4 + e) * 272 + 128 + lane * 2) = (unsigned short)f2bf(hi); } }
+                    *(LAS unsigned*)(hh + (tq * 4 + e) * 272 + lane * 4) = pk2(hr, hi); } }
         }
         __syncthreads();
     }
@@ -962,8 +1024,12 @@
 #define CHAIN_NEW 15
 #endif
 __device__ __forceinline__ void phase_mixscan(const TC tc, KP P, LAS unsigned char* lds, int l) {
-    for (int item = tc.bid; item < 256; item += tc.G) {
-        const int kind = item >> 6, c = item & 63;
+    for (int item = tc.bid; item < (CHAIN_DUP ? 512 : 256); item += tc.G) {
+        const int kind = (item >> 6) & 3, c = item & 63;
+        if (item >= 256 && !((CHAIN_DUP >> kind) & 1)) continue;
+#ifdef CHAIN_ONLY
+        if (kind != CHAIN_ONLY) continue;
+#endif
         if (kind == 0) { if (CHAIN_NEW & 1) chain_hgrn(tc, P, lds, l, c); else chain_matrix<0>(tc, P, lds, l, c); }
         else if (kind == 1) { if (CHAIN_NEW & 2) chain_ret(tc, P, lds, l, c); else chain_matrix<1>(tc, P, lds, l, c); }
         else if (kind == 2) { if (CHAIN_NEW & 4) chain_gdn(tc, P, lds, l, c); else chain_matrix<2>(tc, P, lds, l, c); }
@@ -982,22 +1048,31 @@
     const int hc = (lane & 15) * 4;
     const f32x4 g_h = *(const f32x4*)(ghg + hc), g_g = *(const f32x4*)(ggd + hc);
     const f32x4 dv = *(const f32x4*)(dsk + lane * 4);
+    u32x2 cf[4], cb[4], cz[4], nf[4], nb[4], nz[4];
+    auto ld = [&](int r, u32x2 (&f)[4], u32x2 (&bk)[4], u32x2 (&z)[4]) {
+        const bf16_t* zr = Z + (size_t)r * NZ + lane * 4;
+#pragma unroll
+        for (int m = 0; m < 4; ++m) { f[m] = *(const u32x2*)(OF + (size_t)r * DM + m * 256 + lane * 4); bk[m] = *(const u32x2*)(OB + (size_t)r * DM + m * 256 + lane * 4); }
+        z[0] = *(const u32x2*)(zr + ZC_HG); z[1] = *(const u32x2*)(zr + ZC_RG); z[2] = *(const u32x2*)(zr + ZC_GG); z[3] = *(const u32x2*)(zr + ZC_SU);
+    };
+    if (r0 + gw < MALL) ld(r0 + gw, nf, nb, nz);
     for (int r = r0 + gw; r < MALL; r += NGW) {
-        const bf16_t* zr = Z + (size_t)r * NZ;
+#pragma unroll
+        for (int m = 0; m < 4; ++m) { cf[m] = nf[m]; cb[m] = nb[m]; cz[m] = nz[m]; }
+        if (r + NGW < MALL) ld(r + NGW, nf, nb, nz);
 #pragma unroll
         for (int mx = 0; mx < 3; ++mx) {
-            const u32x2 a = *(const u32x2*)(OF + (size_t)r * DM + mx * 256 + lane * 4), bb = *(const u32x2*)(OB + (size_t)r * DM + mx * 256 + lane * 4);
+            const u32x2 a = cf[mx], bb = cb[mx];
             f32x4 o = (f32x4){bflo(a.x) + bflo(bb.x), bfhi(a.x) + bfhi(bb.x), bflo(a.y) + bflo(bb.y), bfhi(a.y) + bfhi(bb.y)};
             float ss = (o.x * o.x + o.y * o.y) + (o.z * o.z + o.w * o.w);
             ss += __shfl_xor(ss, 1); ss += __shfl_xor(ss, 2); ss += __shfl_xor(ss, 4); ss += __shfl_xor(ss, 8);
             const float rn = rsqrtf(ss * (1.0f / 64.0f) + EPS);
             o = o * rn; if (mx == 0) o = o * g_h; if (mx == 2) o = o * g_g;
-            const u32x2 gt = *(const u32x2*)(zr + (mx == 0 ? ZC_HG : mx == 1 ? ZC_RG : ZC_GG) + lane * 4);
+            const u32x2 gt = cz[mx];
             u32x2 w; w.x = pk2(o.x * siluf_(bflo(gt.x)), o.y * siluf_(bfhi(gt.x))); w.y = pk2(o.z * siluf_(bflo(gt.y)), o.w * siluf_(bfhi(gt.y)));
             *(u32x2*)(CAT + (size_t)r * DM + mx * 256 + lane * 4) = w;
         }
-        { const u32x2 a = *(const u32x2*)(OF + (size_t)r * DM + 768 + lane * 4), bb = *(const u32x2*)(OB + (size_t)r * DM + 768 + lane * 4);
-          const u32x2 uu = *(const u32x2*)(zr + ZC_SU + lane * 4);
+        { const u32x2 a = cf[3], bb = cb[3], uu = cz[3];
           const float y0 = bflo(a.x) + bflo(bb.x) + bflo(uu.x) * dv.x, y1 = bfhi(a.x) + bfhi(bb.x) + bfhi(uu.x) * dv.y, y2 = bflo(a.y) + bflo(bb.y) + bflo(uu.y) * dv.z, y3 = bfhi(a.y) + bfhi(bb.y) + bfhi(uu.y) * dv.w;
           u32x2 w; w.x = pk2(gelu_tanh(y0), gelu_tanh(y1)); w.y = pk2(gelu_tanh(y2), gelu_tanh(y3));
           *(u32x2*)(CAT + (size_t)r * DM + 768 + lane * 4) = w; }
@@ -1040,17 +1115,27 @@
     const int tid = tc.tid, lane = tid & 63, wave = tid >> 6;
     const int gw = tc.bid * 8 + wave, NGW = tc.G * 8;
     const float* g = P->in[29];
+    f32x4 gg[4], x[4], nx[4];
+#pragma unroll
+    for (int j = 0; j < 4; ++j) gg[j] = ((const f32x4*)g)[j * 64 + lane];
+    if (gw < MLAT) {
+#pragma unroll
+        for (int j = 0; j < 4; ++j) nx[j] = ((const f32x4*)(P->out + (size_t)gw * DM))[j * 64 + lane]; }
     for (int r = gw; r < MLAT; r += NGW) {
         float* xr = P->out + (size_t)r * DM;
-        f32x4 x[4]; float ss = 0.f;
-#pragma unroll
-        for (int j = 0; j < 4; ++j) { x[j] = ((const f32x4*)xr)[j * 64 + lane]; ss += (x[j].x * x[j].x + x[j].y * x[j].y) + (x[j].z * x[j].z + x[j].w * x[j].w); }
+#pragma unroll
+        for (int j = 0; j < 4; ++j) x[j] = nx[j];
+        if (r + NGW < MLAT) {
+#pragma unroll
+            for (int j = 0; j < 4; ++j) nx[j] = ((const f32x4*)(xr + (size_t)NGW * DM))[j * 64 + lane]; }
+        float ss = 0.f;
+#pragma unroll
+        for (int j = 0; j < 4; ++j) ss += (x[j].x * x[j].x + x[j].y * x[j].y) + (x[j].z * x[j].z + x[j].w * x[j].w);
         const float rstd = rsqrtf(wave_sum(ss) * (1.0f / DM) + EPS);
 #pragma unroll
-        for (int j = 0; j < 4; ++j) ((f32x4*)xr)[j * 64 + lane] = x[j] * rstd * ((const f32x4*)g)[j * 64 + lane];
-    }
-}
-
+        for (int j = 0; j < 4; ++j) ((f32x4*)xr)[j * 64 + lane] = x[j] * rstd * gg[j];
+    }
+}
 
 #define XB_TMO      128
 #define XB_XCNT(j)  (256  + 64 * (j))
```

Result: faster. 3.573 ms (-11.8%).
